# Performance work log

Measured on AMD Instinct MI355X. Metric: run time of the kernel, lower is better.

Reference implementation:

```python
"""One inference step of a hybrid decoder trunk (YOCO-style dual path), DEPTH layers.

Layers 0..N_A_LAYERS-1 (self path): x += ShortConv(RMSNorm(x)); x += SqReLU-MLP(RMSNorm(x)).
  ShortConv: [b, c, h] = x W_in ; u = c * h ; z = causal depthwise width-3 conv of u ; y = (b * z) W_out.
After the last short-conv layer (including its MLP) the residual stream is normed once and projected
once into K/V rows of the three NSA branches (compressed, selected, window). These rows are shared by
every later layer.
Layers N_A_LAYERS..DEPTH-1 (cross path): x += NSA(RMSNorm(x)); x += SqReLU-MLP(RMSNorm(x)).
  NSA: own combined query+gate projection, per-head RMS-normed queries (keys are RMS-normed on the
  shared side), three branches: attention over mean-pooled 32-row compressed blocks; attention over
  top-N_SEL gathered 64-row blocks chosen per token and per kv group from the compressed-branch
  probabilities; banded sliding-window attention; merged by per-head sigmoid gates; own output proj.
No positional encoding (NoPE); order comes from causality and the short convolutions.

Inputs
  x_prompt     (BATCH, SEQ, D_MODEL)                    positions 0..SEQ-1
  x_sample     (DEC_BATCH, DEC_SEQ, D_MODEL)            positions PAST_LEN..PAST_LEN+DEC_SEQ-1
  cache_cmp_kv (N_POOL, PAGE_SIZE, 2, N_KV, HEAD_DIM)   paged raw k / v rows, compressed branch
  cache_slc_kv (N_POOL, PAGE_SIZE, 2, N_KV, HEAD_DIM)   paged normed-k / v rows, selection branch
  cache_win_kv (DEC_BATCH, W_BUF, 2, N_KV, HEAD_DIM)    last W_BUF = min(WINDOW, PAST_LEN) window rows
  state_conv   (N_A_LAYERS, DEC_BATCH, 2, D_MODEL)      last 2 conv-input rows of each short-conv layer
  page_table   (DEC_BATCH, N_PAGES) int32, N_PAGES = PAST_LEN // PAGE_SIZE
  weights (see setup_inputs)
Returns (y_prompt, y_sample, p_cmp_rows, p_slc_rows, p_win_buf, p_conv, s_cmp_rows, s_slc_rows, s_win_buf, s_conv)
  y_prompt   (BATCH, SEQ, D_MODEL)          y_sample   (DEC_BATCH, DEC_SEQ, D_MODEL)
  p_cmp_rows (BATCH, SEQ, 2, N_KV, HEAD_DIM)   s_cmp_rows (DEC_BATCH, DEC_SEQ, 2, N_KV, HEAD_DIM)
  p_slc_rows (BATCH, SEQ, 2, N_KV, HEAD_DIM)   s_slc_rows (DEC_BATCH, DEC_SEQ, 2, N_KV, HEAD_DIM)
  p_win_buf  (BATCH, min(WINDOW, SEQ), 2, N_KV, HEAD_DIM)   s_win_buf (DEC_BATCH, W_BUF, 2, N_KV, HEAD_DIM)
  p_conv     (N_A_LAYERS, BATCH, 2, D_MODEL)   s_conv     (N_A_LAYERS, DEC_BATCH, 2, D_MODEL)
"""
import jax, jax.numpy as jnp
from jax import lax

D_MODEL = 1024
BATCH = 2
SEQ = 8192
DEPTH = 4
DEC_BATCH = 128
DEC_SEQ = 8
PAST_LEN = 2048
PAGE_SIZE = 128

N_A_LAYERS = DEPTH // 2
N_B_LAYERS = DEPTH - N_A_LAYERS
CONV_W = 3
D_FF = 4 * D_MODEL
N_HEADS = 16
N_KV = 4
HEAD_DIM = D_MODEL // N_HEADS
GROUP = N_HEADS // N_KV
N_BRANCH = 3
L_CMP = 32
L_SEL = 64
N_SEL = 8
WINDOW = 512
Q_BLOCK = 128
EPS = 1e-6
NEG = -1e30
FORCE = 1e4


def rmsnorm(x, g):
    xf = x.astype(jnp.float32)
    y = xf * lax.rsqrt(jnp.mean(xf * xf, axis=-1, keepdims=True) + EPS)
    return (y * g.astype(jnp.float32)).astype(x.dtype)


def masked_softmax(s, mask):
    p = jax.nn.softmax(jnp.where(mask, s.astype(jnp.float32), NEG), axis=-1)
    return jnp.where(mask, p, 0.0)


def sq_relu_mlp(h, w_up, w_down):
    return jnp.square(jax.nn.relu(h @ w_up)) @ w_down


def short_conv_mixer(h, prev, w_in, conv_w, w_out):
    bg, cg, xin = jnp.split(h @ w_in, 3, axis=-1)
    u = cg * xin
    T = u.shape[1]
    u_ext = jnp.concatenate([prev.astype(u.dtype), u], axis=1)
    z = conv_w[0] * u_ext[:, 0:T] + conv_w[1] * u_ext[:, 1:T + 1] + conv_w[2] * u_ext[:, 2:T + 2]
    return (bg * z) @ w_out, u_ext[:, -(CONV_W - 1):]


def shared_kv_rows(h, kv_norm, w_kv, ks_norm, kw_norm):
    B, T, _ = h.shape
    kv = (rmsnorm(h, kv_norm) @ w_kv).reshape(B, T, N_BRANCH, 2, N_KV, HEAD_DIM)
    cmp_rows = kv[:, :, 0]
    slc_rows = jnp.stack([rmsnorm(kv[:, :, 1, 0], ks_norm), kv[:, :, 1, 1]], axis=2)
    win_rows = jnp.stack([rmsnorm(kv[:, :, 2, 0], kw_norm), kv[:, :, 2, 1]], axis=2)
    return cmp_rows, slc_rows, win_rows


def compress(cmp_rows, kc_norm):
    B, T = cmp_rows.shape[:2]
    nbc = T // L_CMP
    blocks = cmp_rows[:, :nbc * L_CMP].reshape((B, nbc, L_CMP) + cmp_rows.shape[2:])
    blocks = blocks.astype(jnp.float32).mean(axis=2).astype(cmp_rows.dtype)
    return rmsnorm(blocks[:, :, 0], kc_norm), blocks[:, :, 1]


def nsa_attend(q, gates, kc, vc, slc_rows, win_rows, q_start, win_start):
    B, Tq = q.shape[:2]
    T = slc_rows.shape[1]
    nbc = kc.shape[1]
    nbs = -(-T // L_SEL)
    k_sel = min(N_SEL, nbs)
    n_key = k_sel * L_SEL
    qb = Q_BLOCK if Tq % Q_BLOCK == 0 else Tq
    n_chunks = Tq // qb
    scale = HEAD_DIM ** -0.5
    ks = slc_rows[:, :, 0].transpose(0, 2, 1, 3)
    vs = slc_rows[:, :, 1].transpose(0, 2, 1, 3)
    pad = jnp.zeros((B, WINDOW) + win_rows.shape[2:], win_rows.dtype)
    win_pad = jnp.concatenate([pad, win_rows], axis=1)
    cmp_end = (jnp.arange(nbc) + 1) * L_CMP - 1
    blk = jnp.arange(nbs)
    q6 = q.reshape(B, n_chunks, qb, N_KV, GROUP, HEAD_DIM).transpose(1, 0, 2, 3, 4, 5)
    g6 = gates.reshape(B, n_chunks, qb, N_KV, GROUP, N_BRANCH).transpose(1, 0, 2, 3, 4, 5)

    def chunk(args):
        qc, gc, c0 = args
        t = q_start + c0 + jnp.arange(qb)
        s_c = jnp.einsum('bqgrd,bngd->bqgrn', qc, kc) * scale
        m_c = (cmp_end[None, :] <= t[:, None])[None, :, None, None, :]
        p_c = masked_softmax(s_c, m_c)
        o_c = jnp.einsum('bqgrn,bngd->bqgrd', p_c.astype(vc.dtype), vc)
        imp = p_c.sum(axis=3)
        imp = jnp.pad(imp, ((0, 0), (0, 0), (0, 0), (0, 2 * nbs - nbc)))
        imp = imp.reshape(B, qb, N_KV, nbs, 2).sum(-1)
        cur = (t // L_SEL)[:, None]
        forced = (blk[None] == 0) | (blk[None] == cur) | (blk[None] == cur - 1)
        imp = jnp.where(forced[None, :, None, :], FORCE, imp)
        imp = jnp.where((blk[None] > cur)[None, :, None, :], NEG, imp)
        top_v, top_i = lax.top_k(imp, k_sel)
        pos5 = top_i[..., None] * L_SEL + jnp.arange(L_SEL)
        valid = (top_v > 0.5 * NEG)[..., None] & (pos5 <= t[None, :, None, None, None])
        m_s = valid.reshape(B, qb, N_KV, n_key)
        idx = jnp.minimum(pos5.reshape(B, qb, N_KV, n_key), T - 1)
        idx = idx.transpose(0, 2, 1, 3).reshape(B, N_KV, qb * n_key, 1)
        kg = jnp.take_along_axis(ks, idx, axis=2).reshape(B, N_KV, qb, n_key, HEAD_DIM)
        vg = jnp.take_along_axis(vs, idx, axis=2).reshape(B, N_KV, qb, n_key, HEAD_DIM)
        s_s = jnp.einsum('bqgrd,bgqkd->bqgrk', qc, kg) * scale
        p_s = masked_softmax(s_s, m_s[:, :, :, None, :])
        o_s = jnp.einsum('bqgrk,bgqkd->bqgrd', p_s.astype(vg.dtype), vg)
        start = q_start - win_start + c0
        wr = lax.dynamic_slice_in_dim(win_pad, start, qb + WINDOW, axis=1)
        wpos = q_start + c0 - WINDOW + jnp.arange(qb + WINDOW)
        dist = t[:, None] - wpos[None, :]
        m_w = ((wpos >= win_start)[None, :] & (dist >= 0) & (dist <= WINDOW))[None, :, None, None, :]
        s_w = jnp.einsum('bqgrd,bkgd->bqgrk', qc, wr[:, :, 0]) * scale
        p_w = masked_softmax(s_w, m_w)
        o_w = jnp.einsum('bqgrk,bkgd->bqgrd', p_w.astype(wr.dtype), wr[:, :, 1])
        return gc[..., 0:1] * o_c + gc[..., 1:2] * o_s + gc[..., 2:3] * o_w

    out = lax.map(chunk, (q6, g6, jnp.arange(n_chunks, dtype=jnp.int32) * qb))
    return out.transpose(1, 0, 2, 3, 4, 5).reshape(B, Tq, N_HEADS * HEAD_DIM)


def nsa_mixer(h, w_qg, q_norm, w_o, kc, vc, slc_rows, win_rows, q_start, win_start):
    B, T, _ = h.shape
    qg = h @ w_qg
    q = rmsnorm(qg[..., :N_HEADS * HEAD_DIM].reshape(B, T, N_HEADS, HEAD_DIM), q_norm)
    gates = jax.nn.sigmoid(qg[..., N_HEADS * HEAD_DIM:].reshape(B, T, N_HEADS, N_BRANCH))
    o = nsa_attend(q, gates, kc, vc, slc_rows, win_rows, q_start, win_start)
    return o @ w_o


def trunk(x, conv_prev, past_cmp, past_slc, past_win, win_keep,
          norm1, a_w_in, a_conv_w, a_w_out, kv_norm, w_kv, kc_norm, ks_norm, kw_norm,
          b_w_qg, b_q_norm, b_w_o, norm2, w_up, w_down):
    P = past_cmp.shape[1]
    win_start = P - past_win.shape[1]
    conv_new = []
    for l in range(DEPTH):
        h = rmsnorm(x, norm1[l])
        if l < N_A_LAYERS:
            y, st = short_conv_mixer(h, conv_prev[l], a_w_in[l], a_conv_w[l], a_w_out[l])
            conv_new.append(st)
        else:
            j = l - N_A_LAYERS
            y = nsa_mixer(h, b_w_qg[j], b_q_norm[j], b_w_o[j], kc, vc, slc_all, win_all, P, win_start)
        x = x + y
        x = x + sq_relu_mlp(rmsnorm(x, norm2[l]), w_up[l], w_down[l])
        if l == N_A_LAYERS - 1:
            cmp_new, slc_new, win_new = shared_kv_rows(x, kv_norm, w_kv, ks_norm, kw_norm)
            kc, vc = compress(jnp.concatenate([past_cmp, cmp_new], axis=1), kc_norm)
            slc_all = jnp.concatenate([past_slc, slc_new], axis=1)
            win_all = jnp.concatenate([past_win, win_new], axis=1)
    return x, cmp_new, slc_new, win_all[:, -win_keep:], jnp.stack(conv_new)


def setup_inputs(seed: int = 0) -> dict:
    key = jax.random.key(seed)
    ks = jax.random.split(key, 24)
    n_pages = PAST_LEN // PAGE_SIZE
    n_used = DEC_BATCH * n_pages
    n_pool = n_used + n_used // 4
    w_buf = min(WINDOW, PAST_LEN)
    row = (2, N_KV, HEAD_DIM)

    def w(k, shape, fan_in):
        return jax.random.normal(k, shape, jnp.float32) * fan_in ** -0.5

    def gain(k, shape):
        return 1.0 + 0.02 * jax.random.normal(k, shape, jnp.float32)

    page_table = jax.random.permutation(ks[0], n_pool)[:n_used].reshape(DEC_BATCH, n_pages).astype(jnp.int32)
    return {
        'x_prompt': jax.random.normal(ks[1], (BATCH, SEQ, D_MODEL), jnp.float32),
        'x_sample': jax.random.normal(ks[2], (DEC_BATCH, DEC_SEQ, D_MODEL), jnp.float32),
        'cache_cmp_kv': jax.random.normal(ks[3], (n_pool, PAGE_SIZE) + row, jnp.float32),
        'cache_slc_kv': jax.random.normal(ks[4], (n_pool, PAGE_SIZE) + row, jnp.float32),
        'cache_win_kv': jax.random.normal(ks[5], (DEC_BATCH, w_buf) + row, jnp.float32),
        'state_conv': jax.random.normal(ks[6], (N_A_LAYERS, DEC_BATCH, CONV_W - 1, D_MODEL), jnp.float32),
        'page_table': page_table,
        'norm1': gain(ks[7], (DEPTH, D_MODEL)),
        'a_w_in': w(ks[8], (N_A_LAYERS, D_MODEL, 3 * D_MODEL), D_MODEL),
        'a_conv_w': w(ks[9], (N_A_LAYERS, CONV_W, D_MODEL), CONV_W),
        'a_w_out': w(ks[10], (N_A_LAYERS, D_MODEL, D_MODEL), D_MODEL),
        'kv_norm': gain(ks[11], (D_MODEL,)),
        'w_kv': w(ks[12], (D_MODEL, N_BRANCH * 2 * N_KV * HEAD_DIM), D_MODEL),
        'kc_norm': gain(ks[13], (HEAD_DIM,)),
        'ks_norm': gain(ks[14], (HEAD_DIM,)),
        'kw_norm': gain(ks[15], (HEAD_DIM,)),
        'b_w_qg': w(ks[16], (N_B_LAYERS, D_MODEL, N_HEADS * HEAD_DIM + N_HEADS * N_BRANCH), D_MODEL),
        'b_q_norm': gain(ks[17], (N_B_LAYERS, HEAD_DIM)),
        'b_w_o': w(ks[18], (N_B_LAYERS, N_HEADS * HEAD_DIM, D_MODEL), N_HEADS * HEAD_DIM),
        'norm2': gain(ks[19], (DEPTH, D_MODEL)),
        'w_up': w(ks[20], (DEPTH, D_MODEL, D_FF), D_MODEL),
        'w_down': w(ks[21], (DEPTH, D_FF, D_MODEL), D_FF),
    }


def reference(x_prompt, x_sample, cache_cmp_kv, cache_slc_kv, cache_win_kv, state_conv, page_table,
              norm1, a_w_in, a_conv_w, a_w_out, kv_norm, w_kv, kc_norm, ks_norm, kw_norm,
              b_w_qg, b_q_norm, b_w_o, norm2, w_up, w_down):
    weights = (norm1, a_w_in, a_conv_w, a_w_out, kv_norm, w_kv, kc_norm, ks_norm, kw_norm,
               b_w_qg, b_q_norm, b_w_o, norm2, w_up, w_down)
    n_seq, n_pages = page_table.shape
    past_len = n_pages * PAGE_SIZE

    def gather_pages(pool):
        return pool[page_table].reshape((n_seq, past_len) + pool.shape[2:])

    b_p, t_p = x_prompt.shape[:2]
    empty = jnp.zeros((b_p, 0, 2, N_KV, HEAD_DIM), x_prompt.dtype)
    conv0 = jnp.zeros((N_A_LAYERS, b_p, CONV_W - 1, D_MODEL), x_prompt.dtype)
    y_prompt, p_cmp, p_slc, p_win, p_conv = trunk(
        x_prompt, conv0, empty, empty, empty, min(WINDOW, t_p), *weights)
    y_sample, s_cmp, s_slc, s_win, s_conv = trunk(
        x_sample, state_conv, gather_pages(cache_cmp_kv), gather_pages(cache_slc_kv),
        cache_win_kv, cache_win_kv.shape[1], *weights)
    return (y_prompt, y_sample, p_cmp, p_slc, p_win, p_conv, s_cmp, s_slc, s_win, s_conv)
```

## Files before the change

### kernel.hip

```cpp
#include <hip/hip_runtime.h>
#include <cstdio>
#include <cstdint>
#include <cmath>
namespace pg8 {
#define PG8_LAS __attribute__((address_space(3)))
typedef unsigned short bf16_t;
typedef short bf16x8 __attribute__((ext_vector_type(8)));
typedef float f32x4 __attribute__((ext_vector_type(4)));
typedef unsigned u32x4 __attribute__((ext_vector_type(4)));
constexpr int BM = 256, BK = 64, HALF = 128, HTB = HALF * BK * 2  , STAGE_BYTES = 8 * HTB, NXCD = 8, WGM = 8;

__host__ __device__ __forceinline__ int lds_byte(int r, int c) { const int st = (r >> 4) * 2 + (c >> 5), rr = r & 15, cc = c & 31, ob = rr * 64 + cc * 2; return st * 1024 + (ob ^ (((ob >> 9) & 1) << 5)); }
__host__ __device__ __forceinline__ void stage_rc(int b, int& R, int& C) { const int st = b / 1024, sb = b % 1024, swz = sb ^ (((sb >> 9) & 1) << 5); R = (st >> 1) * 16 + swz / 64; C = (st & 1) * 32 + (swz % 64) / 2; }
__host__ __device__ __forceinline__ int perm32(int rho) { const int n = rho >> 4, i = rho & 15; return 8 * (i >> 2) + 4 * n + (i & 3); }

struct Unit { int pm, pn, kt0, nkt, kind, slab, ri; };
struct Gemm { const bf16_t* A; const bf16_t* Bt; int M, N, K, lda, ldb; };

struct StaticOrder {
    int nM, nN, nwg, G, c, nK;
    __host__ __device__ void init(int M, int N, int G_, int c_, int K = 1024) { nM = M / BM; nN = N / BM; nwg = nM * nN; G = G_; c = c_; nK = K / BK; }
    template <class A> __device__ __forceinline__ void slab_store(const A&, const Unit&, int, int) const {}
    __device__ __forceinline__ void acc_init(f32x4 (&acc)[2][2][4][2], const Unit&, int, int) const {
#pragma unroll
        for (int a = 0; a < 2; ++a)
#pragma unroll
            for (int b = 0; b < 2; ++b)
#pragma unroll
                for (int m = 0; m < 4; ++m)
#pragma unroll
                    for (int n = 0; n < 2; ++n) acc[a][b][m][n] = (f32x4){0.f, 0.f, 0.f, 0.f}; }

    __host__ __device__ bool next(int i, Unit& u) const {
        const long L = (long)i * G + c; if (L >= nwg) return false;
        int wgid = (int)L; { const int q = nwg / NXCD, r = nwg % NXCD, xcd = wgid % NXCD, off = wgid / NXCD; wgid = (xcd < r ? xcd * (q + 1) : r * (q + 1) + (xcd - r) * q) + off; }
        const int nig = WGM * nN, gid = wgid / nig, fm = gid * WGM, gsz = (nM - fm) < WGM ? (nM - fm) : WGM;
        u.pm = fm + ((wgid % nig) % gsz); u.pn = (wgid % nig) / gsz; u.kt0 = 0; u.nkt = nK; u.kind = 0; u.slab = 0; u.ri = i; return true;
    }
    __device__ __forceinline__ void a_ready(const Unit&) const {}
    __device__ __forceinline__ void done(const Unit&) const {}
};

__device__ __forceinline__ unsigned cvt_pk_bf16(float lo, float hi) { unsigned r; asm volatile("v_cvt_pk_bf16_f32 %0, %1, %2" : "=v"(r) : "v"(lo), "v"(hi)); return r; }
typedef float f32x2 __attribute__((ext_vector_type(2)));
constexpr int MPROMPT = 16384, XBLD = 1024;
#define PG8_GAS __attribute__((address_space(1)))
__device__ __forceinline__ float pg8_sum4rows(float x) {
    auto a = __builtin_amdgcn_permlane16_swap(__float_as_uint(x), __float_as_uint(x), false, false); x = __uint_as_float(a[0]) + __uint_as_float(a[1]);
    auto b = __builtin_amdgcn_permlane32_swap(__float_as_uint(x), __float_as_uint(x), false, false); return __uint_as_float(b[0]) + __uint_as_float(b[1]);
}
template <int NR>
__device__ __forceinline__ void rstd_rows(const float* ssq, int row0, int q4, float (&rs)[NR]) {
    const PG8_GAS f32x4* base = (const PG8_GAS f32x4*)ssq + 2 * q4;
    f32x4 t[NR][2];
#pragma unroll
    for (int i = 0; i < NR; ++i) { const PG8_GAS f32x4* p = base + (size_t)(row0 + 16 * i) * 8; t[i][0] = p[0]; t[i][1] = p[1]; }
#pragma unroll
    for (int i = 0; i < NR; ++i) { const f32x4 u = t[i][0] + t[i][1]; const float s = pg8_sum4rows((u[0] + u[1]) + (u[2] + u[3])); rs[i] = 1.0f / sqrtf(s * (1.0f / 1024.0f) + 1e-6f); }
}
template <class Sched>
__device__ __forceinline__ void prep_rstd(PG8_LAS float* rl, const float* ssq, const Sched& S, int wave_id) {
    int lane; asm volatile("v_mbcnt_lo_u32_b32 %0, -1, 0\n\tv_mbcnt_hi_u32_b32 %0, -1, %0" : "=v"(lane));
    const int t = wave_id * 64 + lane; Unit u;
#pragma unroll 1
    for (int i = 0; S.next(i, u); ++i) {
        if (t < 256) { const PG8_GAS f32x4* p = (const PG8_GAS f32x4*)ssq + (size_t)(u.pm * BM + t) * 8;
            f32x4 a = (p[0] + p[1]) + (p[2] + p[3]); a += (p[4] + p[5]) + (p[6] + p[7]);
            rl[i * 256 + t] = 1.0f / sqrtf(((a[0] + a[1]) + (a[2] + a[3])) * (1.0f / 1024.0f) + 1e-6f); }
    }
    __syncthreads();
}
template <class Sched> struct PreRstd { PG8_LAS float* rl; const float* ssq; const Sched* S; int wave_id;
    __device__ __forceinline__ void operator()() const { prep_rstd(rl, ssq, *S, wave_id); } };
template <int ACT> struct EpiScaleBf16 {
    static constexpr bool PERM = true, AFTER_DRAIN = false;
    bf16_t* O; int ldc; const PG8_LAS float* rl;
    __device__ __forceinline__ void operator()(const f32x4 (&acc)[2][2][4][2], const Unit& u, int wr, int wc, int fr, int fq) const {
        const int row0 = u.pm * BM + wr * 64 + fr, col0 = u.pn * BM + wc * 32 + 8 * fq;
        const PG8_LAS float* rp = rl + u.ri * 256 + wr * 64 + fr;
#pragma unroll
        for (int ai = 0; ai < 2; ++ai)
#pragma unroll
            for (int m = 0; m < 4; ++m) { const int row = row0 + ai * HALF + m * 16; const float r = rp[ai * HALF + m * 16]; PG8_GAS bf16_t* rowp = (PG8_GAS bf16_t*)O + (size_t)row * ldc + col0;
#pragma unroll
                for (int bj = 0; bj < 2; ++bj) { f32x4 v0 = acc[ai][bj][m][0] * r, v1 = acc[ai][bj][m][1] * r;
                    if (ACT == 1) {
#pragma unroll
                        for (int e = 0; e < 4; ++e) { const float a0 = fmaxf(v0[e], 0.f), a1 = fmaxf(v1[e], 0.f); v0[e] = a0 * a0; v1[e] = a1 * a1; } }
                    u32x4 w; w.x = cvt_pk_bf16(v0[0], v0[1]); w.y = cvt_pk_bf16(v0[2], v0[3]); w.z = cvt_pk_bf16(v1[0], v1[1]); w.w = cvt_pk_bf16(v1[2], v1[3]);
                    *(PG8_GAS u32x4*)(rowp + bj * HALF) = w; } }
    }
};
struct EpiScaleF32 {
    static constexpr bool PERM = false, AFTER_DRAIN = false;
    float* O; int ldc; const PG8_LAS float* rl;
    __device__ __forceinline__ void operator()(const f32x4 (&acc)[2][2][4][2], const Unit& u, int wr, int wc, int fr, int fq) const {
        const int row0 = u.pm * BM + wr * 64 + fr, col0 = u.pn * BM + wc * 32 + 4 * fq;
        const PG8_LAS float* rp = rl + u.ri * 256 + wr * 64 + fr;
#pragma unroll
        for (int ai = 0; ai < 2; ++ai)
#pragma unroll
            for (int m = 0; m < 4; ++m) { const int row = row0 + ai * HALF + m * 16; const float r = rp[ai * HALF + m * 16]; PG8_GAS float* rowp = (PG8_GAS float*)O + (size_t)row * ldc + col0;
#pragma unroll
                for (int bj = 0; bj < 2; ++bj)
#pragma unroll
                    for (int n = 0; n < 2; ++n) *(PG8_GAS f32x4*)(rowp + bj * HALF + n * 16) = acc[ai][bj][m][n] * r; }
    }
};
struct EpiRes {
    static constexpr bool PERM = false, AFTER_DRAIN = false;
    const float* base32_p; const float* base32_s; bf16_t* xb; float* out32; float* ssq_out;
    __device__ __forceinline__ void operator()(const f32x4 (&acc)[2][2][4][2], const Unit& u, int wr, int wc, int fr, int fq) const {
        typedef unsigned u32x2v __attribute__((ext_vector_type(2)));
        const int row0 = u.pm * BM + wr * 64 + fr, col0 = u.pn * BM + wc * 32 + 4 * fq;
#pragma unroll
        for (int ai = 0; ai < 2; ++ai)
            {
                f32x4 rv[4][2][2];
#pragma unroll
                for (int q = 0; q < 4; ++q) { const int row = row0 + ai * HALF + q * 16;
                    if (base32_p) { const PG8_GAS float* b = (const PG8_GAS float*)(row < MPROMPT ? base32_p + (size_t)row * 1024 : base32_s + (size_t)(row - MPROMPT) * 1024) + col0;
#pragma unroll
                        for (int bj = 0; bj < 2; ++bj)
#pragma unroll
                            for (int n = 0; n < 2; ++n) rv[q][bj][n] = *(const PG8_GAS f32x4*)(b + bj * HALF + n * 16);
                    } else { const PG8_GAS bf16_t* b = (const PG8_GAS bf16_t*)xb + (size_t)row * XBLD + col0;
#pragma unroll
                        for (int bj = 0; bj < 2; ++bj)
#pragma unroll
                            for (int n = 0; n < 2; ++n) { const u32x2v w = *(const PG8_GAS u32x2v*)(b + bj * HALF + n * 16);
                                rv[q][bj][n] = (f32x4){__uint_as_float(w.x << 16), __uint_as_float(w.x & 0xffff0000u), __uint_as_float(w.y << 16), __uint_as_float(w.y & 0xffff0000u)}; } } }
#pragma unroll
                for (int q = 0; q < 4; ++q) { const int m = q, row = row0 + ai * HALF + m * 16;
                    PG8_GAS bf16_t* xo = (PG8_GAS bf16_t*)xb + (size_t)row * XBLD + col0;
#pragma unroll
                    for (int bj = 0; bj < 2; ++bj) { float ss = 0.f;
#pragma unroll
                        for (int n = 0; n < 2; ++n) { const f32x4 x = rv[q][bj][n] + acc[ai][bj][m][n];
                            if (out32) *(PG8_GAS f32x4*)((PG8_GAS float*)out32 + (size_t)row * 1024 + col0 + bj * HALF + n * 16) = x;
                            else { ss += (x[0] * x[0] + x[1] * x[1]) + (x[2] * x[2] + x[3] * x[3]);
                                u32x2v w; w.x = cvt_pk_bf16(x[0], x[1]); w.y = cvt_pk_bf16(x[2], x[3]); *(PG8_GAS u32x2v*)(xo + bj * HALF + n * 16) = w; } }
                        if (!out32) { ss = pg8_sum4rows(ss);
                            if (fq == 0) ((PG8_GAS float*)ssq_out)[(size_t)row * 32 + u.pn * 8 + bj * 4 + wc] = ss; } } }
                asm volatile("" ::: "memory"); }
    }
};
struct StreamOrder {
    int nM, nN, nwg, np, lo, hi, u0, G, v, nstat, base;
    float* slab; unsigned* flags; unsigned* tmo; unsigned epoch;
    __device__ __forceinline__ int bound(int c) const { long b = (long)c * ((long)(nwg - base) * np) / G; const int r = (int)(b % np); if (r == 1) b -= 1; else if (r == np - 1) b += 1; return (int)b; }
    __device__ __forceinline__ void init(int M, int N, int K, int G_, int v_, float* slab_, unsigned* flags_, unsigned* tmo_, unsigned epoch_) {
        nM = M / BM; nN = N / BM; nwg = nM * nN; np = K / (2 * BK); G = G_; v = v_; nstat = nwg / G - 1; if (nstat < 0) nstat = 0; base = nstat * G;
        lo = bound(v); hi = bound(v + 1); u0 = lo / np; slab = slab_; flags = flags_; tmo = tmo_; epoch = epoch_; }
    __device__ __forceinline__ void unit_of(int L, Unit& u) const {
        const int nig = WGM * nN, gid = L / nig, fm = gid * WGM, gsz = (nM - fm) < WGM ? (nM - fm) : WGM;
        const int rem = L - gid * nig, gsh = gsz == WGM ? 3 : (gsz == 4 ? 2 : (gsz == 2 ? 1 : 0));
        u.pm = fm + (rem & (gsz - 1)); u.pn = rem >> gsh; }
    __device__ __forceinline__ bool next(int i, Unit& u) const {
        if (i < nstat) { unit_of(i * G + v, u); u.kt0 = 0; u.nkt = 2 * np; u.kind = 0; u.slab = 0; u.ri = i; return true; }
        const int Lr = u0 + (i - nstat), s0 = Lr * np, L = base + Lr; if (L >= nwg) return false;
        const int p0 = (lo > s0 ? lo : s0) - s0, p1 = (hi < s0 + np ? hi : s0 + np) - s0; if (p1 <= p0) return false;
        unit_of(L, u); u.kt0 = 2 * p0; u.nkt = 2 * (p1 - p0);
        u.kind = p0 > 0 ? 1 : (p1 < np ? 2 : 0); u.slab = p0 > 0 ? v : v + 1; u.ri = i; return true;
    }
    __device__ __forceinline__ void a_ready(const Unit&) const {}
    __device__ __forceinline__ void done(const Unit&) const {}
    __device__ __forceinline__ void slab_store(const f32x4 (&acc)[2][2][4][2], const Unit& u, int wid, int lane) const {
        const __amdgpu_buffer_rsrc_t rs = __builtin_amdgcn_make_buffer_rsrc(slab, 0, G * 8 * 32 * 1024, 0x00020000);
        const unsigned so = (unsigned)((u.slab * 8 + wid) * 32) * 1024u, vo = (unsigned)lane * 16u;
#pragma unroll
        for (int a = 0; a < 2; ++a)
#pragma unroll
            for (int b = 0; b < 2; ++b)
#pragma unroll
                for (int m = 0; m < 4; ++m)
#pragma unroll
                    for (int n = 0; n < 2; ++n) __builtin_amdgcn_raw_buffer_store_b128(__builtin_bit_cast(u32x4, acc[a][b][m][n]), rs, vo + (unsigned)(((a * 2 + b) * 4 + m) * 2 + n) * 1024u, so,   16);
        asm volatile("s_waitcnt vmcnt(0)" ::: "memory");
        if (lane == 0) __hip_atomic_store(flags + 64 * u.slab + wid, epoch, __ATOMIC_RELAXED, __HIP_MEMORY_SCOPE_AGENT);
    }
    __device__ __forceinline__ void acc_init(f32x4 (&acc)[2][2][4][2], const Unit& u, int wid, int lane) const {
#pragma unroll
        for (int a = 0; a < 2; ++a)
#pragma unroll
            for (int b = 0; b < 2; ++b)
#pragma unroll
                for (int m = 0; m < 4; ++m)
#pragma unroll
                    for (int n = 0; n < 2; ++n) acc[a][b][m][n] = (f32x4){0.f, 0.f, 0.f, 0.f};
        if (u.kind != 2) return;
        unsigned* fw = flags + 64 * u.slab + wid; unsigned sp = 0;
        while ((unsigned)__builtin_amdgcn_readfirstlane(__hip_atomic_load(fw, __ATOMIC_RELAXED, __HIP_MEMORY_SCOPE_AGENT)) < epoch) {
            __builtin_amdgcn_s_sleep(2);
            if ((++sp & 255u) == 0u) { if (__hip_atomic_load(tmo, __ATOMIC_RELAXED, __HIP_MEMORY_SCOPE_AGENT) != 0u) break; if (sp > (1u << 20)) { if (lane == 0) __hip_atomic_store(tmo, 1u, __ATOMIC_RELAXED, __HIP_MEMORY_SCOPE_AGENT); break; } }
        }
        __builtin_amdgcn_fence(__ATOMIC_ACQUIRE, "agent");
        asm volatile("s_waitcnt vmcnt(0)" ::: "memory");
        const __amdgpu_buffer_rsrc_t rs = __builtin_amdgcn_make_buffer_rsrc(slab, 0, G * 8 * 32 * 1024, 0x00020000);
        const unsigned so = (unsigned)((u.slab * 8 + wid) * 32) * 1024u, vo = (unsigned)lane * 16u;
#pragma unroll
        for (int a = 0; a < 2; ++a)
#pragma unroll
            for (int b = 0; b < 2; ++b)
#pragma unroll
                for (int m = 0; m < 4; ++m)
#pragma unroll
                    for (int n = 0; n < 2; ++n) acc[a][b][m][n] = __builtin_bit_cast(f32x4, __builtin_amdgcn_raw_buffer_load_b128(rs, vo, so + (unsigned)(((a * 2 + b) * 4 + m) * 2 + n) * 1024u, 0));
    }
};
struct SEpiScaleBf16 { bf16_t* O; int ldc; const float* ssq; int act;
    __device__ __forceinline__ void operator()(const f32x4 (&acc)[2][2], int row0, int col0, int lane) const {
        typedef unsigned u32x2v __attribute__((ext_vector_type(2)));
        float rs[2]; rstd_rows<2>(ssq, row0 + (lane & 15), lane >> 4, rs);
#pragma unroll
        for (int mi = 0; mi < 2; ++mi) { const int row = row0 + 16 * mi + (lane & 15);
#pragma unroll
            for (int ni = 0; ni < 2; ++ni) { f32x4 v = acc[mi][ni] * rs[mi];
                if (act) {
#pragma unroll
                    for (int e = 0; e < 4; ++e) { const float a = fmaxf(v[e], 0.f); v[e] = a * a; } }
                u32x2v w; w.x = cvt_pk_bf16(v[0], v[1]); w.y = cvt_pk_bf16(v[2], v[3]); *(PG8_GAS u32x2v*)((PG8_GAS bf16_t*)O + (size_t)row * ldc + col0 + 16 * ni + 4 * (lane >> 4)) = w; } }
    }
};
struct SEpiScaleF32 { float* O; int ldc; const float* ssq;
    __device__ __forceinline__ void operator()(const f32x4 (&acc)[2][2], int row0, int col0, int lane) const {
        float rs[2]; rstd_rows<2>(ssq, row0 + (lane & 15), lane >> 4, rs);
#pragma unroll
        for (int mi = 0; mi < 2; ++mi) { const int row = row0 + 16 * mi + (lane & 15);
#pragma unroll
            for (int ni = 0; ni < 2; ++ni) *(PG8_GAS f32x4*)((PG8_GAS float*)O + (size_t)row * ldc + col0 + 16 * ni + 4 * (lane >> 4)) = acc[mi][ni] * rs[mi]; }
    }
};
struct SEpiRes { const float* base32; bf16_t* xb; float* out32; float* ssq_out;
    __device__ __forceinline__ void operator()(const f32x4 (&acc)[2][2], int row0, int col0, int lane) const {
        typedef unsigned u32x2v __attribute__((ext_vector_type(2)));
        f32x4 rv[2][2];
#pragma unroll
        for (int mi = 0; mi < 2; ++mi)
#pragma unroll
            for (int ni = 0; ni < 2; ++ni) { const int row = row0 + 16 * mi + (lane & 15), col = col0 + 16 * ni + 4 * (lane >> 4);
                if (base32) rv[mi][ni] = *(const PG8_GAS f32x4*)((const PG8_GAS float*)base32 + (size_t)row * 1024 + col);
                else { const u32x2v w = *(const PG8_GAS u32x2v*)((const PG8_GAS bf16_t*)xb + (size_t)row * XBLD + col);
                    rv[mi][ni] = (f32x4){__uint_as_float(w.x << 16), __uint_as_float(w.x & 0xffff0000u), __uint_as_float(w.y << 16), __uint_as_float(w.y & 0xffff0000u)}; } }
#pragma unroll
        for (int mi = 0; mi < 2; ++mi) { const int row = row0 + 16 * mi + (lane & 15); float ss = 0.f;
#pragma unroll
            for (int ni = 0; ni < 2; ++ni) { const int col = col0 + 16 * ni + 4 * (lane >> 4);
                const f32x4 x = rv[mi][ni] + acc[mi][ni];
                if (out32) *(PG8_GAS f32x4*)((PG8_GAS float*)out32 + (size_t)row * 1024 + col) = x;
                else { ss += (x[0] * x[0] + x[1] * x[1]) + (x[2] * x[2] + x[3] * x[3]);
                    u32x2v w; w.x = cvt_pk_bf16(x[0], x[1]); w.y = cvt_pk_bf16(x[2], x[3]); *(PG8_GAS u32x2v*)((PG8_GAS bf16_t*)xb + (size_t)row * XBLD + col) = w; } }
            if (!out32) { ss = pg8_sum4rows(ss);
                if ((lane >> 4) == 0) ((PG8_GAS float*)ssq_out)[(size_t)row * 32 + (col0 >> 5)] = ss; } }
    }
};
template <class Epi>
__device__ __forceinline__ void sgemm_phase(PG8_LAS unsigned char* lds, const bf16_t* A, int lda, const bf16_t* Bt, int ldb, int K, int N, int row_base, int nrows, const Epi& E, int wave_id, int vcu, int G) {
    int lane; asm volatile("v_mbcnt_lo_u32_b32 %0, -1, 0\n\tv_mbcnt_hi_u32_b32 %0, -1, %0" : "=v"(lane));
    const int tid = wave_id * 64 + lane;
    const int wr = wave_id & 1, wc = (wave_id >> 1) & 1, wk = wave_id >> 2, m16 = lane & 15, kq = lane >> 4;
    const int tm = nrows / 64, ntile = tm * (N / 64), nch = K / 128;
    constexpr int PITCH = 272, MATB = 64 * PITCH, BUFB = 2 * MATB;
    PG8_LAS f32x4* red = (PG8_LAS f32x4*)(lds + 2 * BUFB) + (wave_id & 3) * 256 + lane;
    const int lr = tid >> 4, lc = tid & 15;
    const unsigned wofs = (unsigned)(lr * PITCH + lc * 16);
    const unsigned aofs = (unsigned)((32 * wr + m16) * PITCH + wk * 128 + kq * 16), bofs = (unsigned)(MATB + (32 * wc + m16) * PITCH + wk * 128 + kq * 16);
#pragma unroll 1
    for (int t = vcu; t < ntile; t += G) {
        const int rm = t % tm, cn = t / tm, trow = row_base + rm * 64, tcol = cn * 64;
        const PG8_GAS bf16_t* ag = (const PG8_GAS bf16_t*)A + (size_t)(trow + lr) * lda + lc * 8;
        const PG8_GAS bf16_t* bg = (const PG8_GAS bf16_t*)Bt + (size_t)(tcol + lr) * ldb + lc * 8;
        const size_t r32a = (size_t)32 * lda, r32b = (size_t)32 * ldb;
        f32x4 acc[2][2];
#pragma unroll
        for (int mi = 0; mi < 2; ++mi)
#pragma unroll
            for (int ni = 0; ni < 2; ++ni) acc[mi][ni] = (f32x4){0.f, 0.f, 0.f, 0.f};
        u32x4 ring[4][4];
#define SG_ISSUE(slot, c) do { ring[slot][0] = *(const PG8_GAS u32x4*)(ag + (c) * 128); ring[slot][1] = *(const PG8_GAS u32x4*)(ag + r32a + (c) * 128); \
                               ring[slot][2] = *(const PG8_GAS u32x4*)(bg + (c) * 128); ring[slot][3] = *(const PG8_GAS u32x4*)(bg + r32b + (c) * 128); } while (0)
        SG_ISSUE(0, 0); SG_ISSUE(1, 1); SG_ISSUE(2, 2);
#pragma unroll 1
        for (int c0 = 0; c0 < nch; c0 += 4) {
#pragma unroll
            for (int j = 0; j < 4; ++j) { const int c = c0 + j;
                if (c + 3 < nch) SG_ISSUE((j + 3) & 3, c + 3);
                PG8_LAS unsigned char* buf = lds + (j & 1) * BUFB;
                *(PG8_LAS u32x4*)(buf + wofs) = ring[j][0]; *(PG8_LAS u32x4*)(buf + wofs + 32 * PITCH) = ring[j][1];
                *(PG8_LAS u32x4*)(buf + MATB + wofs) = ring[j][2]; *(PG8_LAS u32x4*)(buf + MATB + wofs + 32 * PITCH) = ring[j][3];
                __syncthreads();
                bf16x8 af[2][2], bf[2][2];
#pragma unroll
                for (int ks = 0; ks < 2; ++ks)
#pragma unroll
                    for (int h = 0; h < 2; ++h) { af[ks][h] = *(const PG8_LAS bf16x8*)(buf + aofs + h * 16 * PITCH + ks * 64); bf[ks][h] = *(const PG8_LAS bf16x8*)(buf + bofs + h * 16 * PITCH + ks * 64); }
#pragma unroll
                for (int ks = 0; ks < 2; ++ks)
#pragma unroll
                    for (int mi = 0; mi < 2; ++mi)
#pragma unroll
                        for (int ni = 0; ni < 2; ++ni) acc[mi][ni] = __builtin_amdgcn_mfma_f32_16x16x32_bf16(bf[ks][ni], af[ks][mi], acc[mi][ni], 0, 0, 0);
            }
        }
#undef SG_ISSUE
        if (wk == 1) {
#pragma unroll
            for (int mi = 0; mi < 2; ++mi)
#pragma unroll
                for (int ni = 0; ni < 2; ++ni) red[(mi * 2 + ni) * 64] = acc[mi][ni]; }
        __syncthreads();
        if (wk == 0) {
#pragma unroll
            for (int mi = 0; mi < 2; ++mi)
#pragma unroll
                for (int ni = 0; ni < 2; ++ni) acc[mi][ni] += red[(mi * 2 + ni) * 64];
            E(acc, trow + 32 * wr, tcol + 32 * wc, lane); }
        __syncthreads();
    }
}
struct NoSide { __device__ __forceinline__ void operator()(int, int, int) const {} };
struct NoPre { __device__ __forceinline__ void operator()() const {} };
template <class Epi, class Sched, bool ALIGN_EPI = false, bool SP2 = false, class Side = NoSide, class Pre = NoPre>
__device__ __forceinline__ void gemm_phase(PG8_LAS unsigned char* lds, const Gemm g, const Sched& S, const Epi& E, int wave_id, const Side& W = Side(), const Pre& P = Pre()) {
    int tid_; asm volatile("v_mbcnt_lo_u32_b32 %0, -1, 0\n\tv_mbcnt_hi_u32_b32 %0, -1, %0" : "=v"(tid_)); tid_ += wave_id * 64;
    const int tid = tid_, wid = __builtin_amdgcn_readfirstlane(tid >> 6), lane = tid & 63, wr = wid >> 2, wc = wid & 3, fr = lane & 15, fq = lane >> 4;
    const int K = g.K; int nt;
    unsigned voffA[2], voffB[2];
#pragma unroll
    for (int i = 0; i < 2; ++i) { int R, C; stage_rc(tid * 16 + i * 8192, R, C); const int Rb = Epi::PERM ? ((R & ~31) + perm32(R & 31)) : R;
        voffA[i] = (unsigned)(R * g.lda + C) * 2u; voffB[i] = (unsigned)(Rb * g.ldb + C) * 2u; }
    const size_t kstep = (size_t)(BK * 2);
    const size_t hstepA = (size_t)HALF * g.lda * 2, hstepB = (size_t)HALF * g.ldb * 2;
    const size_t tstepA = 2 * hstepA, tstepB = 2 * hstepB;
    const unsigned ldsw = (unsigned)wid * 1024u;
    const int aoff = lds_byte(wr * 64 + fr, fq * 8), boff = lds_byte(wc * 32 + fr, fq * 8);
#define PG8_SA(b, h) (((b) * 2 + (h)) * HTB)
#define PG8_SB(b, h) ((4 + (b) * 2 + (h)) * HTB)
#define PG8_STAGE(bufoff, gbase, voff) do { _Pragma("unroll") for (int _i = 0; _i < 2; ++_i) \
        __builtin_amdgcn_global_load_lds((const unsigned*)((const char*)(gbase) + (voff)[_i]), (PG8_LAS unsigned*)(lds + (bufoff) + ldsw + _i * 8192), 16, 0, 0); } while (0)
#define PG8_LDA(dst, b, h) do { _Pragma("unroll") for (int m = 0; m < 4; ++m) _Pragma("unroll") for (int k = 0; k < 2; ++k) dst[m][k] = *(const PG8_LAS bf16x8*)(lds + PG8_SA(b, h) + aoff + m * 2048 + k * 1024); } while (0)
#define PG8_LDB(dst, b, h) do { _Pragma("unroll") for (int n = 0; n < 2; ++n) _Pragma("unroll") for (int k = 0; k < 2; ++k) dst[n][k] = *(const PG8_LAS bf16x8*)(lds + PG8_SB(b, h) + boff + n * 2048 + k * 1024); } while (0)
#define PG8_MMA(ai, bj, At, Bt) do { __builtin_amdgcn_s_setprio(1); _Pragma("unroll") for (int m = 0; m < 4; ++m) _Pragma("unroll") for (int n = 0; n < 2; ++n) _Pragma("unroll") for (int k = 0; k < 2; ++k) \
        acc[ai][bj][m][n] = __builtin_amdgcn_mfma_f32_16x16x32_bf16(Bt[n][k], At[m][k], acc[ai][bj][m][n], 0, 0, 0); __builtin_amdgcn_s_setprio(0); } while (0)
#define PG8_WAIT_V(n) asm volatile("s_waitcnt vmcnt(" #n ")" ::: "memory")
#define PG8_WAIT_L(n) asm volatile("s_waitcnt lgkmcnt(" #n ")" ::: "memory")
#define PG8_BAR __builtin_amdgcn_s_barrier()
#define PG8_SCHED __builtin_amdgcn_sched_barrier(0)
    Unit cur, nxt; int ui = 0;
    if (!S.next(0, cur)) return;
    nt = cur.nkt;
    f32x4 acc[2][2][4][2];
    S.acc_init(acc, cur, wid, lane);
    bf16x8 At[4][2], B0[2][2], B1[2][2];
    const char* cA = (const char*)g.A + (size_t)cur.pm * tstepA + (size_t)cur.kt0 * kstep; const char* cB = (const char*)g.Bt + (size_t)cur.pn * tstepB + (size_t)cur.kt0 * kstep;
    S.a_ready(cur);
    if constexpr (SP2) {
        PG8_STAGE(PG8_SB(0, 0), cB, voffB); PG8_STAGE(PG8_SB(0, 1), cB + hstepB, voffB); PG8_STAGE(PG8_SA(0, 0), cA, voffA); PG8_STAGE(PG8_SA(0, 1), cA + hstepA, voffA);
        P();
        if (wr == 1) PG8_BAR;
        PG8_WAIT_V(2); PG8_BAR;
        PG8_STAGE(PG8_SB(1, 0), cB + kstep, voffB); PG8_STAGE(PG8_SA(1, 0), cA + kstep, voffA); PG8_STAGE(PG8_SB(1, 1), cB + hstepB + kstep, voffB);
        PG8_WAIT_V(6); PG8_BAR;
    } else {
        PG8_STAGE(PG8_SB(0, 0), cB, voffB); PG8_STAGE(PG8_SA(0, 0), cA, voffA); PG8_STAGE(PG8_SB(0, 1), cB + hstepB, voffB); PG8_STAGE(PG8_SA(0, 1), cA + hstepA, voffA);
        P();
        if (wr == 1) PG8_BAR;
        PG8_WAIT_V(4); PG8_BAR;
        PG8_STAGE(PG8_SB(1, 0), cB + kstep, voffB); PG8_STAGE(PG8_SA(1, 0), cA + kstep, voffA); PG8_STAGE(PG8_SB(1, 1), cB + hstepB + kstep, voffB);
        PG8_WAIT_V(6); PG8_BAR;
    }
    for (;;) {
        const bool has_next = S.next(ui + 1, nxt);
        const char* nA = has_next ? (const char*)g.A + (size_t)nxt.pm * tstepA + (size_t)nxt.kt0 * kstep : cA; const char* nB = has_next ? (const char*)g.Bt + (size_t)nxt.pn * tstepB + (size_t)nxt.kt0 * kstep : cB;
        for (int t = 0; t < nt; t += 2) {
            const bool last = (t == nt - 2);
            const char* a1 = cA + (size_t)(t + 1) * kstep;
            const char* a2 = last ? nA : cA + (size_t)(t + 2) * kstep; const char* b2 = last ? nB : cB + (size_t)(t + 2) * kstep;
            const char* a3 = a2 + kstep; const char* b3 = b2 + kstep;
            if (last && has_next) S.a_ready(nxt);
            if constexpr (SP2) {
            PG8_LDB(B0, 0, 0); PG8_LDB(B1, 0, 1); PG8_SCHED; PG8_LDA(At, 0, 0); PG8_STAGE(PG8_SA(1, 1), a1 + hstepA, voffA);
            PG8_WAIT_V(8); PG8_WAIT_L(0); PG8_BAR; PG8_MMA(0, 0, At, B0); PG8_MMA(0, 1, At, B1); PG8_BAR; PG8_SCHED;
            PG8_LDA(At, 0, 1); PG8_STAGE(PG8_SB(0, 0), b2, voffB); PG8_STAGE(PG8_SB(0, 1), b2 + hstepB, voffB); PG8_STAGE(PG8_SA(0, 0), a2, voffA);
            PG8_WAIT_V(8); PG8_WAIT_L(0); PG8_BAR; PG8_MMA(1, 0, At, B0); PG8_MMA(1, 1, At, B1); PG8_BAR; PG8_SCHED;
            PG8_LDB(B0, 1, 0); PG8_LDB(B1, 1, 1); PG8_SCHED; PG8_LDA(At, 1, 0); PG8_STAGE(PG8_SA(0, 1), a2 + hstepA, voffA);
            PG8_WAIT_V(8); PG8_WAIT_L(0); PG8_BAR; PG8_MMA(0, 0, At, B0); PG8_MMA(0, 1, At, B1); PG8_BAR; PG8_SCHED;
            PG8_LDA(At, 1, 1); PG8_STAGE(PG8_SB(1, 0), b3, voffB); PG8_STAGE(PG8_SB(1, 1), b3 + hstepB, voffB); PG8_STAGE(PG8_SA(1, 0), a3, voffA);
            PG8_WAIT_V(8); PG8_WAIT_L(0); PG8_BAR; PG8_MMA(1, 0, At, B0); PG8_MMA(1, 1, At, B1); PG8_BAR; PG8_SCHED;
            } else {
            PG8_LDB(B0, 0, 0); PG8_SCHED; PG8_LDA(At, 0, 0); PG8_STAGE(PG8_SA(1, 1), a1 + hstepA, voffA);
            PG8_WAIT_L(8); PG8_BAR; PG8_WAIT_L(0); PG8_MMA(0, 0, At, B0); PG8_BAR; PG8_SCHED;
            PG8_LDB(B1, 0, 1); PG8_STAGE(PG8_SB(0, 0), b2, voffB);
            PG8_BAR; PG8_WAIT_L(0); PG8_MMA(0, 1, At, B1); PG8_BAR;
            PG8_LDA(At, 0, 1); PG8_STAGE(PG8_SA(0, 0), a2, voffA);
            PG8_BAR; PG8_WAIT_L(0); PG8_MMA(1, 0, At, B0); PG8_BAR; PG8_SCHED;
            PG8_STAGE(PG8_SB(0, 1), b2 + hstepB, voffB);
            PG8_WAIT_V(6); PG8_BAR; PG8_MMA(1, 1, At, B1); PG8_BAR;
            PG8_LDB(B0, 1, 0); PG8_SCHED; PG8_LDA(At, 1, 0); PG8_STAGE(PG8_SA(0, 1), a2 + hstepA, voffA);
            PG8_WAIT_L(8); PG8_BAR; PG8_WAIT_L(0); PG8_MMA(0, 0, At, B0); PG8_BAR; PG8_SCHED;
            PG8_LDB(B1, 1, 1); PG8_STAGE(PG8_SB(1, 0), b3, voffB);
            PG8_BAR; PG8_WAIT_L(0); PG8_MMA(0, 1, At, B1); PG8_BAR;
            PG8_LDA(At, 1, 1); PG8_STAGE(PG8_SA(1, 0), a3, voffA);
            PG8_BAR; PG8_WAIT_L(0); PG8_MMA(1, 0, At, B0); PG8_BAR; PG8_SCHED;
            PG8_STAGE(PG8_SB(1, 1), b3 + hstepB, voffB);
            PG8_WAIT_V(6); PG8_BAR; PG8_MMA(1, 1, At, B1); PG8_BAR;
            }
        }
        if constexpr (ALIGN_EPI) { if (wr == 0) PG8_BAR; }
        if constexpr (!Epi::AFTER_DRAIN) {
            if (cur.kind == 1) S.slab_store(acc, cur, wid, lane);
            else E(acc, cur, wr, wc, fr, fq);
#ifdef PROBE_EPI2
            if constexpr (Epi::PERM || sizeof(Epi) == 16) { asm volatile("" ::: "memory"); E(acc, cur, wr, wc, fr, fq); }
#endif
            S.done(cur); W(ui, wid, lane); }
        if (!has_next) break;
        S.acc_init(acc, nxt, wid, lane);
        cur = nxt; cA = nA; cB = nB; ++ui; nt = cur.nkt;
        if constexpr (ALIGN_EPI) { if (wr == 1) PG8_BAR; }
    }
    PG8_WAIT_V(0);
    if constexpr (!ALIGN_EPI) { if (wr == 0) PG8_BAR; }
    PG8_BAR;
    if constexpr (Epi::AFTER_DRAIN) { E.fused(acc, cur, wr, wc, fr, fq, lds, wid, lane); S.done(cur); }
#undef PG8_SA
#undef PG8_SB
#undef PG8_STAGE
#undef PG8_LDA
#undef PG8_LDB
#undef PG8_MMA
#undef PG8_WAIT_V
#undef PG8_WAIT_L
#undef PG8_BAR
#undef PG8_SCHED
}
}
constexpr int NWAVES = 8;
constexpr int GRID = 256;
constexpr int D = 1024, FF = 4096, MP = 16384, MS = 1024, M = MP + MS;
constexpr int SEQ = 8192, NSEQ_S = 128, PAST = 2048;
constexpr int XBLD = pg8::XBLD, A1LD = 1024, HLD = 4096, KVRLD = 1536, QGLD = 1280, WLD1 = 1024, WLD4 = 4096;
constexpr int BCXLD = 3072;
constexpr int NQG = 1280;
constexpr float EPS = 1e-6f;
constexpr size_t MiB = 1u << 20;
constexpr int FRAGB = 16384;

constexpr size_t WS_CTL = 0, CTL_ZERO_BYTES = 1 * MiB;
constexpr size_t WS_WIN = 2 * MiB;
constexpr size_t WS_WOUT = WS_WIN + 13 * MiB;
constexpr size_t WS_WKV = WS_WOUT + 5 * MiB;
constexpr size_t WS_WQG = WS_WKV + 4 * MiB;
constexpr size_t WS_WO = WS_WQG + 6 * MiB;
constexpr size_t WS_WUP = WS_WO + 5 * MiB;
constexpr size_t WS_WDN = WS_WUP + 35 * MiB;
constexpr size_t WS_XB = WS_WDN + 34 * MiB;
constexpr size_t WS_SSQ = WS_XB + 37 * MiB;
constexpr size_t WS_ACT1 = WS_SSQ + 6 * MiB;
constexpr size_t WS_QG = WS_ACT1 + 37 * MiB;
constexpr size_t WS_BIG = WS_QG + 46 * MiB;
constexpr size_t WS_SLCP = WS_BIG + 140 * MiB;
constexpr size_t WS_WINP = WS_SLCP + 16 * MiB;
constexpr size_t WS_CMPP = WS_WINP + 16 * MiB;
constexpr size_t WS_CMPS = WS_CMPP + 1 * MiB;
constexpr size_t WS_WINS = WS_CMPS + 8 * MiB;
constexpr size_t WS_SLCS = WS_WINS + 72 * MiB;
constexpr size_t WS_SLAB = WS_SLCS + 264 * MiB;
constexpr size_t WS_LIST = WS_SLAB + 128 * MiB;
constexpr size_t WS_PARTO = WS_LIST + 32 * MiB;
constexpr size_t WS_PARTML = WS_PARTO + 192 * MiB;
constexpr size_t WS_END = WS_PARTML + 12 * MiB;
constexpr int CW_BAR = 4096, CW_TMO = 64, CW_SLABF = 8192, CW_CNT = 65536, CW_DQ = 36864, CNT_PAD = 16;

constexpr size_t O_Y = 0, O_PCMP = 17825792, O_PSLC = 26214400, O_PWIN = 34603008, O_PCONV = 35127296, O_SCMP = 35135488, O_SSLC = 35659776, O_SWIN = 36184064, O_SCONV = 69738496, O_END = 70262784;

constexpr int RING_BYTES = 131072;
constexpr int WLDS_BYTES = 18432;
constexpr int LDSCTL_OFF = 147456, MISC_OFF = LDSCTL_OFF + 320;
constexpr int LDS_BYTES = 147456 + 1024;

#define GAS __attribute__((address_space(1)))
#define LAS __attribute__((address_space(3)))
typedef unsigned short bf16;
typedef unsigned v4u __attribute__((ext_vector_type(4)));
typedef unsigned v2u __attribute__((ext_vector_type(2)));
typedef float f32x4 __attribute__((ext_vector_type(4)));
typedef short bf16x8 __attribute__((ext_vector_type(8)));
typedef GAS unsigned gu32;
#define RLX_AGENT __ATOMIC_RELAXED, __HIP_MEMORY_SCOPE_AGENT
#define LDS_WAIT() asm volatile("s_waitcnt lgkmcnt(0)" ::: "memory")
#define VM_WAIT() asm volatile("s_waitcnt vmcnt(0)" ::: "memory")
__device__ __forceinline__ unsigned pk2(float lo, float hi) { return pg8::cvt_pk_bf16(lo, hi); }
__device__ __forceinline__ float bf2f(unsigned short h) { return __uint_as_float((unsigned)h << 16); }
__device__ __forceinline__ float bflo(unsigned w) { return __uint_as_float(w << 16); }
__device__ __forceinline__ float bfhi(unsigned w) { return __uint_as_float(w & 0xffff0000u); }


#define DPP_F(x, ctrl) __int_as_float(__builtin_amdgcn_mov_dpp(__float_as_int(x), (ctrl), 0xF, 0xF, true))
#define DPP_I(x, ctrl) __builtin_amdgcn_mov_dpp((x), (ctrl), 0xF, 0xF, true)
#define DPP_XOR1 0xB1
#define DPP_XOR2 0x4E
#define DPP_HMIRROR 0x141
#define DPP_MIRROR 0x140
__device__ __forceinline__ float sum_x16_x32(float x) {
    auto a = __builtin_amdgcn_permlane16_swap(__float_as_uint(x), __float_as_uint(x), false, false); x = __uint_as_float(a[0]) + __uint_as_float(a[1]);
    auto b = __builtin_amdgcn_permlane32_swap(__float_as_uint(x), __float_as_uint(x), false, false); return __uint_as_float(b[0]) + __uint_as_float(b[1]);
}
__device__ __forceinline__ float max_x16_x32(float x) {
    auto a = __builtin_amdgcn_permlane16_swap(__float_as_uint(x), __float_as_uint(x), false, false); x = fmaxf(__uint_as_float(a[0]), __uint_as_float(a[1]));
    auto b = __builtin_amdgcn_permlane32_swap(__float_as_uint(x), __float_as_uint(x), false, false); return fmaxf(__uint_as_float(b[0]), __uint_as_float(b[1]));
}
__device__ __forceinline__ float sum8(float x) { x += DPP_F(x, DPP_XOR1); x += DPP_F(x, DPP_XOR2); x += DPP_F(x, DPP_HMIRROR); return x; }
__device__ __forceinline__ float sum4(float x) { x += DPP_F(x, DPP_XOR1); x += DPP_F(x, DPP_XOR2); return x; }

#define XB_TMO      128
#define XB_XCNT(j)  (256  + 64 * (j))
#define XB_XSUB(j)  (1280 + 64 * (j))
#define XB_XGEN(j)  (2304 + 64 * (j))
#define XB_TOP      3328
#define XB_TOPGEN   3392
#define XCD_BAR_WORDS 3456
#define XB_SPIN_CAP (1u << 18)

__device__ __forceinline__ unsigned xb_ld(unsigned* p)              { return __hip_atomic_load(p, __ATOMIC_RELAXED, __HIP_MEMORY_SCOPE_AGENT); }
__device__ __forceinline__ unsigned xb_add(unsigned* p, unsigned v) { return __hip_atomic_fetch_add(p, v, __ATOMIC_RELAXED, __HIP_MEMORY_SCOPE_AGENT); }
__device__ __forceinline__ unsigned xb_xcc_id() { return (unsigned)__builtin_amdgcn_s_getreg((3 << 11) | 20) & 0xFu; }
#define XB_SPIN(cond, bar) do { unsigned _sp = 0; while (cond) { __builtin_amdgcn_s_sleep(1); \
    if ((++_sp & 255u) == 0u) { if (xb_ld(&(bar)[XB_TMO])) break; if (_sp > XB_SPIN_CAP) { atomicAdd(&(bar)[XB_TMO], 1u); break; } } } } while (0)

struct XcdBarrier {
    unsigned* bar; unsigned x;
    volatile LAS unsigned* st;
};

__device__ __forceinline__ XcdBarrier xcd_barrier_post(unsigned* bar, volatile LAS unsigned* st) {
    XcdBarrier b; b.bar = bar; b.x = xb_xcc_id(); b.st = st;
    if (threadIdx.x == 0) (void)xb_add(&bar[XB_XCNT(b.x)], 1u);
    return b;
}
__device__ __forceinline__ void xcd_barrier_complete(unsigned* bar, unsigned x, unsigned& nloc, unsigned& nx) {
    const unsigned G = gridDim.x * gridDim.y * gridDim.z;
    unsigned sum, cnt, mine, sp = 0u;
    for (;;) {
        sum = 0u; cnt = 0u; mine = 0u;
#pragma unroll
        for (unsigned j = 0; j < 16; ++j) { const unsigned c = xb_ld(&bar[XB_XCNT(j)]); sum += c; cnt += (c > 0u) ? 1u : 0u; mine = (j == x) ? c : mine; }
        if (sum == G) break;
        __builtin_amdgcn_s_sleep(1);
        if ((++sp & 255u) == 0u) { if (xb_ld(&bar[XB_TMO])) break; if (sp > XB_SPIN_CAP) { atomicAdd(&bar[XB_TMO], 1u); break; } }
    }
    nloc = mine > 0u ? mine : 1u; nx = cnt > 0u ? cnt : 1u;
}

__device__ __forceinline__ void xcd_barrier(const XcdBarrier& b) {
    asm volatile("s_waitcnt vmcnt(0)" ::: "memory");
    __syncthreads();
    if (threadIdx.x == 0) {
        unsigned* bar = b.bar;
        __builtin_amdgcn_s_waitcnt(0);
        unsigned nloc = b.st[0], nx = b.st[1];
        if (nloc == 0u) { xcd_barrier_complete(bar, b.x, nloc, nx); b.st[0] = nloc; b.st[1] = nx; }
        const unsigned old = xb_add(&bar[XB_XSUB(b.x)], 1u);
        const unsigned gen = old / nloc;
        if (old + 1u == (gen + 1u) * nloc) {
            __builtin_amdgcn_fence(__ATOMIC_RELEASE, "agent");
            asm volatile("s_waitcnt vmcnt(0)" ::: "memory");
            const unsigned og = xb_add(&bar[XB_TOP], 1u);
            const unsigned tg = og / nx;
            if (og + 1u == (tg + 1u) * nx) xb_add(&bar[XB_TOPGEN], 1u);
            else XB_SPIN(xb_ld(&bar[XB_TOPGEN]) == tg, bar);
            __builtin_amdgcn_fence(__ATOMIC_ACQUIRE, "agent");
            xb_add(&bar[XB_XGEN(b.x)], 1u);
            asm volatile("s_waitcnt vmcnt(0)" ::: "memory");
        } else {
            XB_SPIN(xb_ld(&bar[XB_XGEN(b.x)]) == gen, bar);
            __builtin_amdgcn_fence(__ATOMIC_ACQUIRE, "agent");
            asm volatile("s_waitcnt vmcnt(0)" ::: "memory");
        }
    }
    __syncthreads();
}

struct Frame {
    LAS unsigned char* lds;
    volatile LAS unsigned* MISC;
    gu32* ctl;
    int wave, vcu; static constexpr int G = GRID;
};

constexpr int ARGS_OFF = LDSCTL_OFF + 512;
__device__ __forceinline__ void* argp(const Frame& F, int i) { unsigned a = (unsigned)(ARGS_OFF + 8 * i); asm volatile("" : "+v"(a));
    const LAS unsigned* p = (const LAS unsigned*)(F.lds + a);
    const unsigned lo = __builtin_amdgcn_readfirstlane(p[0]), hi = __builtin_amdgcn_readfirstlane(p[1]); return (void*)(((unsigned long long)hi << 32) | lo); }
__device__ __forceinline__ int lane_id() { int l; asm volatile("v_mbcnt_lo_u32_b32 %0, -1, 0\n\tv_mbcnt_hi_u32_b32 %0, -1, %0" : "=v"(l)); return l; }
#define AIN(k) ((const float*)argp(F, (k)))
#define AOUT ((float*)argp(F, 23))
#define AWS ((unsigned char*)argp(F, 24))

__device__ __forceinline__ float wave_sum(float v) { v = sum8(v); v += DPP_F(v, DPP_MIRROR); return sum_x16_x32(v); }

__device__ __forceinline__ void p0_transpose_item(const float* W, const float* gain, int K, int N, int Npad, bf16* WT, int ldw, LAS float* scr, int item, int lane) {
    const int nblk = Npad / 64, kb = item / nblk, nb = item % nblk, k0 = 64 * kb, n0 = 64 * nb;
    const int n4 = lane & 15, kr = lane >> 4; const bool nok = n0 + 4 * n4 + 3 < N;
    f32x4 v[16];
#pragma unroll
    for (int i = 0; i < 16; ++i) { v[i] = (f32x4){0.f, 0.f, 0.f, 0.f}; if (nok) v[i] = *(const GAS f32x4*)((const GAS float*)W + (size_t)(k0 + 4 * i + kr) * N + n0 + 4 * n4); }
#pragma unroll
    for (int i = 0; i < 16; ++i) { const int kk = 4 * i + kr; const float gv = gain ? ((const GAS float*)gain)[k0 + kk] : 1.f; LAS float* d = scr + kk * 65 + 4 * n4;
        d[0] = v[i][0] * gv; d[1] = v[i][1] * gv; d[2] = v[i][2] * gv; d[3] = v[i][3] * gv; }
    LDS_WAIT(); asm volatile("" ::: "memory");
    const int c = lane & 7;
#pragma unroll
    for (int j = 0; j < 8; ++j) { const int n = (lane >> 3) + 8 * j; const LAS float* s = scr + (8 * c) * 65 + n;
        v4u o; o.x = pk2(s[0 * 65], s[1 * 65]); o.y = pk2(s[2 * 65], s[3 * 65]); o.z = pk2(s[4 * 65], s[5 * 65]); o.w = pk2(s[6 * 65], s[7 * 65]);
        *(GAS v4u*)(WT + (size_t)(n0 + n) * ldw + k0 + 8 * c) = o; }
    LDS_WAIT(); asm volatile("" ::: "memory");
}
__device__ __forceinline__ void x_rows4_to_bf16(const float* xrow, bf16* orow, int ldo, float* ssqrow, int lane) {
    const GAS f32x4* xr = (const GAS f32x4*)xrow + lane;
    f32x4 v[4][4];
#pragma unroll
    for (int r = 0; r < 4; ++r)
#pragma unroll
        for (int j = 0; j < 4; ++j) v[r][j] = xr[r * 256 + 64 * j];
#pragma unroll
    for (int r = 0; r < 4; ++r) { float s = 0.f;
#pragma unroll
        for (int j = 0; j < 4; ++j) s += (v[r][j].x * v[r][j].x + v[r][j].y * v[r][j].y) + (v[r][j].z * v[r][j].z + v[r][j].w * v[r][j].w);
        s = wave_sum(s);
        GAS unsigned long long* o8 = (GAS unsigned long long*)(orow + (size_t)r * ldo) + lane;
#pragma unroll
        for (int j = 0; j < 4; ++j) o8[64 * j] = (unsigned long long)pk2(v[r][j].x, v[r][j].y) | ((unsigned long long)pk2(v[r][j].z, v[r][j].w) << 32);
        if (lane < 32) ssqrow[r * 32 + lane] = lane == 0 ? s : 0.f; }
}

__device__ __forceinline__ int koff(int key, int c) { return ((((key >> 4) * 2 + (c >> 2)) * 4 + (c & 3)) * 16 + (key & 15)) * 16; }
__device__ __forceinline__ int voff(int d, int s, int kq) { return 8192 + (((s * 4 + (d >> 4)) * 4 + kq) * 16 + (d & 15)) * 16; }

__device__ __forceinline__ void rows32_to_frags(const float* src, size_t stride, int nvalid, const float* gain, unsigned char* frag, size_t gstride, int s, float* out, int out_lo,
                                                LAS unsigned char* tile, int lane) {
    const int kv = lane >> 5, g = (lane >> 3) & 3, c = lane & 7;
    f32x4 ga = {1.f, 1.f, 1.f, 1.f}, gb = {1.f, 1.f, 1.f, 1.f};
    if (gain) { ga = *(const f32x4*)(gain + 8 * c); gb = *(const f32x4*)(gain + 8 * c + 4); }
    LAS bf16* T = (LAS bf16*)tile;
#pragma unroll 1
    for (int r0 = 0; r0 < 32; r0 += 16) {
        f32x4 ra[16], rb[16];
#pragma unroll
        for (int q = 0; q < 16; ++q) { ra[q] = (f32x4){0.f, 0.f, 0.f, 0.f}; rb[q] = (f32x4){0.f, 0.f, 0.f, 0.f};
            if (r0 + q < nvalid) { const GAS f32x4* p = (const GAS f32x4*)(src + (size_t)(r0 + q) * stride + lane * 8); ra[q] = p[0]; rb[q] = p[1]; } }
#pragma unroll
        for (int q = 0; q < 16; ++q) { const int r = r0 + q; f32x4 a = ra[q], b = rb[q];
            float ss = (a[0] * a[0] + a[1] * a[1]) + (a[2] * a[2] + a[3] * a[3]) + (b[0] * b[0] + b[1] * b[1]) + (b[2] * b[2] + b[3] * b[3]);
            ss = sum8(ss);
            if (gain && kv == 0) { const float rs = 1.0f / sqrtf(ss * (1.0f / 64.0f) + EPS); a = a * rs * ga; b = b * rs * gb; }
            if (out && r >= out_lo && r < nvalid) { GAS f32x4* o = (GAS f32x4*)(out + (size_t)r * 512 + lane * 8); o[0] = a; o[1] = b; }
            v4u w; w.x = pk2(a[0], a[1]); w.y = pk2(a[2], a[3]); w.z = pk2(b[0], b[1]); w.w = pk2(b[2], b[3]);
            if (kv == 0) *(GAS v4u*)(frag + (size_t)g * gstride + koff(32 * s + r, c)) = w;
            else *(LAS v4u*)(T + (g * 32 + r) * 72 + 8 * c) = w; }
    }
    LDS_WAIT(); asm volatile("" ::: "memory");
#pragma unroll 2
    for (int it = 0; it < 16; ++it) {
        const int idx = it * 64 + lane, gg = idx >> 8, rem = idx & 255, dg = rem >> 6, kq = (rem >> 4) & 3, d16 = rem & 15, d = dg * 16 + d16;
        const LAS bf16* tp = T + (gg * 32 + 4 * kq) * 72 + d;
        const unsigned e0 = tp[0], e1 = tp[72], e2 = tp[144], e3 = tp[216], e4 = tp[16 * 72], e5 = tp[17 * 72], e6 = tp[18 * 72], e7 = tp[19 * 72];
        v4u w; w.x = e0 | (e1 << 16); w.y = e2 | (e3 << 16); w.z = e4 | (e5 << 16); w.w = e6 | (e7 << 16);
        *(GAS v4u*)(frag + (size_t)gg * gstride + voff(d, s, kq)) = w;
    }
    LDS_WAIT(); asm volatile("" ::: "memory");
}
__device__ __forceinline__ void rows32_compress(const float* src, size_t stride, const float* gain, unsigned char* frag, size_t gstride, int n, float* out, int lane) {
    const int kv = lane >> 5, g = (lane >> 3) & 3, c = lane & 7;
    f32x4 a = {0.f, 0.f, 0.f, 0.f}, b = {0.f, 0.f, 0.f, 0.f};
#pragma unroll 1
    for (int r0 = 0; r0 < 32; r0 += 16) {
        f32x4 rx[16], ry[16];
#pragma unroll
        for (int q = 0; q < 16; ++q) { const GAS f32x4* p = (const GAS f32x4*)(src + (size_t)(r0 + q) * stride + lane * 8); rx[q] = p[0]; ry[q] = p[1]; }
#pragma unroll
        for (int q = 0; q < 16; ++q) { a += rx[q]; b += ry[q]; if (out) { GAS f32x4* o = (GAS f32x4*)(out + (size_t)(r0 + q) * 512 + lane * 8); o[0] = rx[q]; o[1] = ry[q]; } }
    }
    a = a * (1.0f / 32.0f); b = b * (1.0f / 32.0f);
    float ss = (a[0] * a[0] + a[1] * a[1]) + (a[2] * a[2] + a[3] * a[3]) + (b[0] * b[0] + b[1] * b[1]) + (b[2] * b[2] + b[3] * b[3]);
    ss = sum8(ss);
    unsigned char* fb = frag + (size_t)g * gstride;
    if (kv == 0) { const float rs = 1.0f / sqrtf(ss * (1.0f / 64.0f) + EPS); const f32x4 ga = *(const f32x4*)(gain + 8 * c), gb = *(const f32x4*)(gain + 8 * c + 4); a = a * rs * ga; b = b * rs * gb;
        v4u w; w.x = pk2(a[0], a[1]); w.y = pk2(a[2], a[3]); w.z = pk2(b[0], b[1]); w.w = pk2(b[2], b[3]);
        *(GAS v4u*)(fb + koff(n & 63, c)) = w;
    } else {
        const int kk = n & 31, s = (n >> 5) & 1, kq = (kk & 15) >> 2, pos = (kk >> 4) * 4 + (kk & 3);
        const unsigned w0 = pk2(a[0], a[1]), w1 = pk2(a[2], a[3]), w2 = pk2(b[0], b[1]), w3 = pk2(b[2], b[3]);
        GAS bf16* vp = (GAS bf16*)(fb + voff(8 * c, s, kq)) + pos;
        vp[0] = (bf16)(w0 & 0xffff); vp[8] = (bf16)(w0 >> 16); vp[16] = (bf16)(w1 & 0xffff); vp[24] = (bf16)(w1 >> 16);
        vp[32] = (bf16)(w2 & 0xffff); vp[40] = (bf16)(w2 >> 16); vp[48] = (bf16)(w3 & 0xffff); vp[56] = (bf16)(w3 >> 16);
    }
}
struct Args { const float* in[22]; const int* page_table; float* out; unsigned char* ws; int ph_lo, ph_hi; };

#if defined(PROBE_P0)
#define P0REP(k) ((k) == PROBE_P0 ? 2 : 1)
#else
#define P0REP(k) 1
#endif
__device__ __forceinline__ void p0_prologue(Frame& F) {
    unsigned char* ws = AWS; float* aout = AOUT;
    LAS float* scr = (LAS float*)(F.lds + F.wave * WLDS_BYTES);
    LAS unsigned char* tile = F.lds + F.wave * WLDS_BYTES;
    const int lane = lane_id();
    const int gw = F.vcu * NWAVES + F.wave, NGW = F.G * NWAVES;
    const float* norm1 = AIN(7); const float* norm2 = AIN(19);
    constexpr int I_IN = 16 * 48, I_SQ = 16 * 16, I_KV = 16 * 24, I_QG = 16 * 20, I_UP = 16 * 64, I_DN = 64 * 16;
    constexpr int NITEMS = 2 * I_IN + 2 * I_SQ + I_KV + 2 * I_QG + 2 * I_SQ + 4 * I_UP + 4 * I_DN;
    for (int prep_ = 0; prep_ < P0REP(1); ++prep_)
    for (int it = gw; it < NITEMS; it += NGW) {
        int r = it;
        if (r < 2 * I_IN) { const int l = r / I_IN; p0_transpose_item(AIN(8) + (size_t)l * D * 3072, norm1 + l * D, D, 3072, 3072, (bf16*)(ws + WS_WIN) + (size_t)l * 3072 * WLD1, WLD1, scr, r % I_IN, lane); continue; } r -= 2 * I_IN;
        if (r < 2 * I_SQ) { const int l = r / I_SQ; p0_transpose_item(AIN(10) + (size_t)l * D * D, nullptr, D, D, D, (bf16*)(ws + WS_WOUT) + (size_t)l * D * WLD1, WLD1, scr, r % I_SQ, lane); continue; } r -= 2 * I_SQ;
        if (r < I_KV) { p0_transpose_item(AIN(12), AIN(11), D, 1536, 1536, (bf16*)(ws + WS_WKV), WLD1, scr, r, lane); continue; } r -= I_KV;
        if (r < 2 * I_QG) { const int l = r / I_QG; p0_transpose_item(AIN(16) + (size_t)l * D * 1072, norm1 + (2 + l) * D, D, 1072, NQG, (bf16*)(ws + WS_WQG) + (size_t)l * NQG * WLD1, WLD1, scr, r % I_QG, lane); continue; } r -= 2 * I_QG;
        if (r < 2 * I_SQ) { const int l = r / I_SQ; p0_transpose_item(AIN(18) + (size_t)l * D * D, nullptr, D, D, D, (bf16*)(ws + WS_WO) + (size_t)l * D * WLD1, WLD1, scr, r % I_SQ, lane); continue; } r -= 2 * I_SQ;
        if (r < 4 * I_UP) { const int l = r / I_UP; p0_transpose_item(AIN(20) + (size_t)l * D * FF, norm2 + l * D, D, FF, FF, (bf16*)(ws + WS_WUP) + (size_t)l * FF * WLD1, WLD1, scr, r % I_UP, lane); continue; } r -= 4 * I_UP;
        { const int l = r / I_DN; p0_transpose_item(AIN(21) + (size_t)l * FF * D, nullptr, FF, D, D, (bf16*)(ws + WS_WDN) + (size_t)l * D * WLD4, WLD4, scr, r % I_DN, lane); }
    }
    for (int prep_ = 0; prep_ < P0REP(2); ++prep_)
    for (int m = gw * 4; m < M; m += NGW * 4) {
        const float* xr = m < MP ? AIN(0) + (size_t)m * D : AIN(1) + (size_t)(m - MP) * D;
        x_rows4_to_bf16(xr, (bf16*)(ws + WS_XB) + (size_t)m * XBLD, XBLD, (float*)(ws + WS_SSQ) + (size_t)m * 32, lane);
    }
    const int* pt = (const int*)argp(F, 22);
    for (int prep_ = 0; prep_ < P0REP(3); ++prep_)
    for (int it = gw; it < NSEQ_S * 64; it += NGW) { const int seq = it >> 6, n = it & 63; const int page = pt[seq * 16 + (n >> 2)];
        rows32_compress(AIN(2) + ((size_t)page * 128 + (n & 3) * 32) * 512, 512, AIN(13), ws + WS_CMPS + (size_t)seq * 4 * FRAGB, FRAGB, n, nullptr, lane); }
    for (int prep_ = 0; prep_ < P0REP(4); ++prep_)
    for (int it = gw; it < NSEQ_S * 64; it += NGW) { const int seq = it >> 6, blk = (it >> 1) & 31, s = it & 1; const int page = pt[seq * 16 + (blk >> 1)];
        rows32_to_frags(AIN(3) + ((size_t)page * 128 + (blk & 1) * 64 + s * 32) * 512, 512, 32, nullptr, ws + WS_SLCS + ((size_t)seq * 4 * 33 + blk) * FRAGB, (size_t)33 * FRAGB, s, nullptr, 0, tile, lane); }
    for (int prep_ = 0; prep_ < P0REP(5); ++prep_)
    for (int it = gw; it < NSEQ_S * 16; it += NGW) { const int seq = it >> 4, blk = (it >> 1) & 7, s = it & 1, r0 = blk * 64 + s * 32;
        rows32_to_frags(AIN(4) + ((size_t)seq * 512 + r0) * 512, 512, 32, nullptr, ws + WS_WINS + ((size_t)seq * 4 * 9 + blk) * FRAGB, (size_t)9 * FRAGB, s,
                        aout + O_SWIN + ((long)seq * 512 + r0 - 8) * 512, r0 == 0 ? 8 : 0, tile, lane); }
}

__device__ __forceinline__ void conv_phase(Frame& F, int l) {
    unsigned char* aws = AWS; float* aout = AOUT;
    const bf16* BCX = (const bf16*)(aws + WS_BIG); bf16* V = (bf16*)(aws + WS_ACT1);
    const float* cw = AIN(9) + (size_t)l * 3 * D; const float* st = AIN(5);
    const int lane = lane_id();
    const int gw = F.vcu * NWAVES + F.wave, NGW = F.G * NWAVES;
    for (int it = gw; it < (M / 8) * 2; it += NGW) {
        const int rc = it >> 1, ch = (it & 1) * 512 + lane * 8, row0 = rc * 8;
        float u1[8], u2[8], w0[8], w1[8], w2[8];
#pragma unroll
        for (int j = 0; j < 8; ++j) { w0[j] = cw[ch + j]; w1[j] = cw[D + ch + j]; w2[j] = cw[2 * D + ch + j]; u1[j] = 0.f; u2[j] = 0.f; }
        const bool samp = rc >= MP / 8; const int t0 = row0 & (SEQ - 1);
        if (samp) { const int seq = rc - MP / 8; const float* sp = st + ((size_t)(l * NSEQ_S + seq) * 2) * D + ch;
#pragma unroll
            for (int j = 0; j < 8; ++j) { u2[j] = sp[j]; u1[j] = sp[D + j]; }
        } else if (t0 != 0) {
#pragma unroll
            for (int h = 1; h <= 2; ++h) { const GAS bf16* rp = (const GAS bf16*)BCX + (size_t)(row0 - h) * BCXLD + ch; const v4u c4 = *(const GAS v4u*)(rp + 1024), x4 = *(const GAS v4u*)(rp + 2048);
#pragma unroll
                for (int q = 0; q < 4; ++q) { const float a0 = bflo(c4[q]) * bflo(x4[q]), a1 = bfhi(c4[q]) * bfhi(x4[q]); if (h == 1) { u1[2 * q] = a0; u1[2 * q + 1] = a1; } else { u2[2 * q] = a0; u2[2 * q + 1] = a1; } } }
        }
        v4u rb4[8], rc4[8], rx4[8];
#pragma unroll
        for (int r = 0; r < 8; ++r) { const GAS bf16* rp = (const GAS bf16*)BCX + (size_t)(row0 + r) * BCXLD + ch; rb4[r] = *(const GAS v4u*)rp; rc4[r] = *(const GAS v4u*)(rp + 1024); rx4[r] = *(const GAS v4u*)(rp + 2048); }
#pragma unroll
        for (int r = 0; r < 8; ++r) { const v4u b4 = rb4[r], c4 = rc4[r], x4 = rx4[r];
            float u[8], v[8];
#pragma unroll
            for (int q = 0; q < 4; ++q) { u[2 * q] = bflo(c4[q]) * bflo(x4[q]); u[2 * q + 1] = bfhi(c4[q]) * bfhi(x4[q]); }
#pragma unroll
            for (int j = 0; j < 8; ++j) { const float z = w0[j] * u2[j] + w1[j] * u1[j] + w2[j] * u[j]; const float bgv = (j & 1) ? bfhi(b4[j >> 1]) : bflo(b4[j >> 1]); v[j] = bgv * z; }
            v4u o; o.x = pk2(v[0], v[1]); o.y = pk2(v[2], v[3]); o.z = pk2(v[4], v[5]); o.w = pk2(v[6], v[7]);
            *(GAS v4u*)((GAS bf16*)V + (size_t)(row0 + r) * A1LD + ch) = o;
            if (r >= 6) {
                float* op = nullptr;
                if (samp) op = aout + O_SCONV + ((size_t)(l * NSEQ_S + (rc - MP / 8)) * 2 + (r - 6)) * D + ch;
                else if (t0 == SEQ - 8) op = aout + O_PCONV + ((size_t)(l * 2 + row0 / SEQ) * 2 + (r - 6)) * D + ch;
                if (op) { *(GAS f32x4*)op = (f32x4){u[0], u[1], u[2], u[3]}; *(GAS f32x4*)(op + 4) = (f32x4){u[4], u[5], u[6], u[7]}; }
            }
#pragma unroll
            for (int j = 0; j < 8; ++j) { u2[j] = u1[j]; u1[j] = u[j]; }
        }
    }
}

__device__ __forceinline__ void kvfin_phase(Frame& F) {
    unsigned char* ws = AWS; float* aout = AOUT; const float* KVR = (const float*)(ws + WS_BIG);
    LAS unsigned char* tile = F.lds + F.wave * WLDS_BYTES;
    const int lane = lane_id();
    const int gw = F.vcu * NWAVES + F.wave, NGW = F.G * NWAVES;
    constexpr int N_PC = 512, N_SC = 32, N_PS = 512, N_SS = 256, N_PW = 512, N_SW = 256, NIT = N_PC + N_SC + N_PS + N_SS + N_PW + N_SW;
    for (int it = gw; it < NIT; it += NGW) {
        int r = it;
        if (r < N_PC) { const int b = r >> 8, n = r & 255; const size_t row = (size_t)b * SEQ + 32 * n;
            rows32_compress(KVR + row * KVRLD, KVRLD, AIN(13), ws + WS_CMPP + ((size_t)b * 4 * 4 + (n >> 6)) * FRAGB, (size_t)4 * FRAGB, n, aout + O_PCMP + row * 512, lane); continue; } r -= N_PC;
        if (r < N_SC) {
            for (int q = 0; q < 32; ++q) { const size_t row = (size_t)r * 32 + q; const GAS f32x4* p = (const GAS f32x4*)(KVR + (MP + row) * KVRLD + lane * 8); GAS f32x4* o = (GAS f32x4*)(aout + O_SCMP + row * 512 + lane * 8); o[0] = p[0]; o[1] = p[1]; }
            continue; } r -= N_SC;
        if (r < N_PS) { const int b = r >> 8, blk = (r >> 1) & 127, s = r & 1; const size_t row = (size_t)b * SEQ + blk * 64 + s * 32;
            rows32_to_frags(KVR + row * KVRLD + 512, KVRLD, 32, AIN(14), ws + WS_SLCP + ((size_t)b * 4 * 128 + blk) * FRAGB, (size_t)128 * FRAGB, s, aout + O_PSLC + row * 512, 0, tile, lane); continue; } r -= N_PS;
        if (r < N_SS) { const int seq = r >> 1, s = r & 1; const size_t row = (size_t)seq * 8;
            rows32_to_frags(KVR + (MP + row) * KVRLD + 512, KVRLD, s == 0 ? 8 : 0, AIN(14), ws + WS_SLCS + ((size_t)seq * 4 * 33 + 32) * FRAGB, (size_t)33 * FRAGB, s, aout + O_SSLC + row * 512, 0, tile, lane); continue; } r -= N_SS;
        if (r < N_PW) { const int b = r >> 8, blk = (r >> 1) & 127, s = r & 1; const int t = blk * 64 + s * 32; const size_t row = (size_t)b * SEQ + t;
            float* o = t >= SEQ - 512 ? aout + O_PWIN + ((size_t)b * 512 + (t - (SEQ - 512))) * 512 : nullptr;
            rows32_to_frags(KVR + row * KVRLD + 1024, KVRLD, 32, AIN(15), ws + WS_WINP + ((size_t)b * 4 * 128 + blk) * FRAGB, (size_t)128 * FRAGB, s, o, 0, tile, lane); continue; } r -= N_PW;
        { const int seq = r >> 1, s = r & 1; const size_t row = (size_t)seq * 8;
            rows32_to_frags(KVR + (MP + row) * KVRLD + 1024, KVRLD, s == 0 ? 8 : 0, AIN(15), ws + WS_WINS + ((size_t)seq * 4 * 9 + 8) * FRAGB, (size_t)9 * FRAGB, s, aout + O_SWIN + ((size_t)seq * 512 + 504) * 512, 0, tile, lane); }
    }
}
#define MFMA16(a, b, c) __builtin_amdgcn_mfma_f32_16x16x32_bf16((a), (b), (c), 0, 0, 0)
struct AttState { float m[2], l[2]; f32x4 o[4][2]; };
__device__ __forceinline__ void att_init(AttState& st) {
#pragma unroll
    for (int cg = 0; cg < 2; ++cg) { st.m[cg] = -1e30f; st.l[cg] = 0.f;
#pragma unroll
        for (int dg = 0; dg < 4; ++dg) st.o[dg][cg] = (f32x4){0.f, 0.f, 0.f, 0.f}; }
}
__device__ __forceinline__ bf16x8 pack_p(const f32x4& a, const f32x4& b) {
    v4u w; w.x = pk2(a[0], a[1]); w.y = pk2(a[2], a[3]); w.z = pk2(b[0], b[1]); w.w = pk2(b[2], b[3]); return __builtin_bit_cast(bf16x8, w);
}
typedef __amdgpu_buffer_rsrc_t rsrc_t;
__device__ __forceinline__ rsrc_t mk_rsrc(const void* p) { return __builtin_amdgcn_make_buffer_rsrc((void*)p, 0, 0x7fffff00, 0x00020000); }
__device__ __forceinline__ bf16x8 frag_ld(rsrc_t rs, int boff, int k, int lane) { return __builtin_bit_cast(bf16x8, __builtin_amdgcn_raw_buffer_load_b128(rs, lane * 16, boff + k * 1024, 0)); }
__device__ __forceinline__ void load_k(bf16x8 (&kf)[3][2], rsrc_t rs, int boff, int lane) {
#pragma unroll
    for (int kg = 0; kg < 3; ++kg)
#pragma unroll
        for (int dh = 0; dh < 2; ++dh) kf[kg][dh] = frag_ld(rs, boff, kg * 2 + dh, lane);
}
__device__ __forceinline__ void load_q_raw(const bf16* QG, int row, int hfull, int rq, v4u& r0, v4u& r1) {
    const GAS bf16* qp = (const GAS bf16*)QG + (size_t)row * QGLD + hfull * 64 + rq * 8; r0 = *(const GAS v4u*)qp; r1 = *(const GAS v4u*)(qp + 32);
}
__device__ __forceinline__ void norm_q(const v4u r0, const v4u r1, const float* qn, int rq, bf16x8 (&qf)[2]) {
    float x0[8], x1[8]; float ss = 0.f;
#pragma unroll
    for (int q = 0; q < 4; ++q) { x0[2 * q] = bflo(r0[q]); x0[2 * q + 1] = bfhi(r0[q]); x1[2 * q] = bflo(r1[q]); x1[2 * q + 1] = bfhi(r1[q]); }
#pragma unroll
    for (int j = 0; j < 8; ++j) ss += x0[j] * x0[j] + x1[j] * x1[j];
    ss = sum_x16_x32(ss);
    const float rs = (1.0f / sqrtf(ss * (1.0f / 64.0f) + EPS)) * (0.125f * 1.4426950408889634f);
    const GAS f32x4* gq = (const GAS f32x4*)(qn + rq * 8); const f32x4 g0 = gq[0], g1 = gq[1], g2 = gq[8], g3 = gq[9];
#pragma unroll
    for (int j = 0; j < 4; ++j) { x0[j] *= rs * g0[j]; x0[4 + j] *= rs * g1[j]; x1[j] *= rs * g2[j]; x1[4 + j] *= rs * g3[j]; }
    v4u w0, w1; w0.x = pk2(x0[0], x0[1]); w0.y = pk2(x0[2], x0[3]); w0.z = pk2(x0[4], x0[5]); w0.w = pk2(x0[6], x0[7]);
    w1.x = pk2(x1[0], x1[1]); w1.y = pk2(x1[2], x1[3]); w1.z = pk2(x1[4], x1[5]); w1.w = pk2(x1[6], x1[7]);
    qf[0] = __builtin_bit_cast(bf16x8, w0); qf[1] = __builtin_bit_cast(bf16x8, w1);
}
__device__ __forceinline__ void load_q(const bf16* QG, const float* qn, int row, int hfull, int rq, bf16x8 (&qf)[2]) { v4u r0, r1; load_q_raw(QG, row, hfull, rq, r0, r1); norm_q(r0, r1, qn, rq, qf); }
__device__ __forceinline__ float gate_ld(const bf16* QG, int row4, int g, int br, int lane) {
    int l2 = lane; asm volatile("" : "+v"(l2));
    const int c16 = l2 & 15; const unsigned off = (unsigned)(row4 + (c16 >> 2)) * (unsigned)QGLD + 1024u + (unsigned)((g * 4 + (c16 & 3)) * 3 + br);
    return 1.0f / (1.0f + __expf(-bf2f(((const GAS bf16*)QG)[off])));
}
__device__ __forceinline__ void stg_put(LAS unsigned char* stg, int col, int dg, int rq, v2u w) {
    *(LAS v2u*)(stg + col * 128 + (((2 * dg + (rq >> 1)) ^ (col & 7)) * 16) + (rq & 1) * 8) = w;
}
__device__ __forceinline__ v4u stg_get(const LAS unsigned char* stg, int lane, int k) { const int col = lane >> 1, ch = (lane & 1) * 4 + k;
    return *(const LAS v4u*)(stg + col * 128 + ((ch ^ (col & 7)) * 16)); }
struct SeqDesc { int qrow0, P, win_blk0, ncb; const unsigned char* slc; const unsigned char* win; const unsigned char* cmp;
    unsigned* cnt; unsigned* list; bf16* parto; float* partml; };

__device__ __forceinline__ void attn_sparse_phase(Frame& F, int j) {
    unsigned char* ws = AWS; const bf16* QG = (const bf16*)(ws + WS_QG); const float* qn = AIN(17) + j * 64;
    const GAS unsigned* cnt = (const GAS unsigned*)((unsigned*)F.ctl + CW_CNT + j * 1024 * CNT_PAD);
    const GAS unsigned* list = (const GAS unsigned*)(ws + WS_LIST);
    GAS bf16* parto = (GAS bf16*)(ws + WS_PARTO); GAS float* partml = (GAS float*)(ws + WS_PARTML);
    LAS int* P = (LAS int*)(F.lds + F.wave * WLDS_BYTES);
    const int lane = lane_id(), col16 = lane & 15, rq = lane >> 4, head = col16 & 3, tk4 = col16 >> 2;
    const int xc = F.vcu >> 5;
    unsigned* dq = (unsigned*)F.ctl + CW_DQ + 64 * (8 * j + xc);
    {
        int nch[16]; int tot = 0;
#pragma unroll
        for (int q = 0; q < 16; ++q) { const unsigned c1 = cnt[(16 * lane + q) * CNT_PAD]; nch[q] = (int)((c1 + 63u) >> 6); tot += nch[q]; }
        P[1088 + lane] = tot; LDS_WAIT(); asm volatile("" ::: "memory");
        int base = 0;
#pragma unroll 1
        for (int i = 0; i < 64; ++i) { const int v = P[1088 + i]; base += i < lane ? v : 0; }
#pragma unroll
        for (int k = 0; k < 16; ++k) { P[16 * lane + k] = base; base += nch[k]; }
        if (lane == 63) P[1024] = base;
        LDS_WAIT(); asm volatile("" ::: "memory");
    }
    const int ibase = P[128 * xc], total = P[128 * xc + 128] - ibase;
#pragma unroll 1
    for (;;) {
        unsigned it_ = 0; if (lane == 0) it_ = __hip_atomic_fetch_add(dq, 1u, __ATOMIC_RELAXED, __HIP_MEMORY_SCOPE_AGENT);
        const int itl = __builtin_amdgcn_readfirstlane(it_); if (itl >= total) break; const int item = ibase + itl;
        int lo_ = 0, hi_ = 1024;
#pragma unroll 1
        while (hi_ - lo_ > 1) { const int mid = (lo_ + hi_) >> 1; if (P[mid] <= item) lo_ = mid; else hi_ = mid; }
        const int L = __builtin_amdgcn_readfirstlane(lo_), chunk = item - __builtin_amdgcn_readfirstlane(P[lo_]);
        const int n = (int)cnt[L * CNT_PAD], e0 = chunk * 64, e1 = n < e0 + 64 ? n : e0 + 64;
        const int bg = L >> 7, g = bg & 3, b = bg >> 2;
        const GAS unsigned char* kb = (const GAS unsigned char*)(ws + WS_SLCP) + (size_t)L * FRAGB + lane * 16;
        bf16x8 kf[4][2], vf[2][4];
#pragma unroll
        for (int kg = 0; kg < 4; ++kg)
#pragma unroll
            for (int dh = 0; dh < 2; ++dh) kf[kg][dh] = *(const GAS bf16x8*)(kb + (kg * 2 + dh) * 1024);
#pragma unroll
        for (int sl = 0; sl < 2; ++sl)
#pragma unroll
            for (int dg = 0; dg < 4; ++dg) vf[sl][dg] = *(const GAS bf16x8*)(kb + 8192 + (sl * 4 + dg) * 1024);
        const GAS unsigned* le = list + (size_t)L * 8192;
        LAS unsigned* entL = (LAS unsigned*)(F.lds + F.wave * WLDS_BYTES + 8192);
        LAS unsigned char* stg = F.lds + F.wave * WLDS_BYTES + 12288;
        { const int e = e0 + lane; entL[lane] = le[e < e1 ? e : e0]; LDS_WAIT(); asm volatile("" ::: "memory"); }
        v4u raw[2][2], rawn[2][2];
#pragma unroll
        for (int cg = 0; cg < 2; ++cg) { const unsigned ent = entL[4 * cg + tk4]; load_q_raw(QG, (int)((size_t)b * SEQ + (ent & 0xffffu)), g * 4 + head, rq, raw[cg][0], raw[cg][1]); }
#pragma unroll 1
        for (int eb = e0; eb < e1; eb += 8) {
            { const int nb = eb + 8 < e1 ? eb + 8 - e0 : eb - e0;
#pragma unroll
              for (int cg = 0; cg < 2; ++cg) { const unsigned ent = entL[nb + 4 * cg + tk4]; load_q_raw(QG, (int)((size_t)b * SEQ + (ent & 0xffffu)), g * 4 + head, rq, rawn[cg][0], rawn[cg][1]); } }
            __builtin_amdgcn_sched_barrier(0);
#pragma unroll
            for (int cg = 0; cg < 2; ++cg) {
                const int e = eb + 4 * cg + tk4; const bool valid = e < e1; const unsigned ent = entL[eb - e0 + 4 * cg + tk4];
                const size_t row = (size_t)b * SEQ + (ent & 0xffffu); const int r = (int)(ent >> 16);
                bf16x8 qf[2]; norm_q(raw[cg][0], raw[cg][1], qn, rq, qf);
                f32x4 s[4];
#pragma unroll
                for (int kg = 0; kg < 4; ++kg) { s[kg] = (f32x4){0.f, 0.f, 0.f, 0.f}; s[kg] = MFMA16(kf[kg][0], qf[0], s[kg]); s[kg] = MFMA16(kf[kg][1], qf[1], s[kg]); }
                float mx = -1e30f;
#pragma unroll
                for (int kg = 0; kg < 4; ++kg)
#pragma unroll
                    for (int i = 0; i < 4; ++i) mx = fmaxf(mx, s[kg][i]);
                mx = max_x16_x32(mx);
                float ls = 0.f;
#pragma unroll
                for (int kg = 0; kg < 4; ++kg)
#pragma unroll
                    for (int i = 0; i < 4; ++i) { const float p = __builtin_amdgcn_exp2f(s[kg][i] - mx); s[kg][i] = p; ls += p; }
                ls = sum_x16_x32(ls);
                f32x4 o[4];
#pragma unroll
                for (int dg = 0; dg < 4; ++dg) o[dg] = (f32x4){0.f, 0.f, 0.f, 0.f};
#pragma unroll
                for (int sl = 0; sl < 2; ++sl) { const bf16x8 pf = pack_p(s[2 * sl], s[2 * sl + 1]);
#pragma unroll
                    for (int dg = 0; dg < 4; ++dg) o[dg] = MFMA16(vf[sl][dg], pf, o[dg]); }
                if (valid && rq == 0) { const size_t pi = ((row * 6 + r) * 16 + g * 4 + head); partml[pi * 2] = mx; partml[pi * 2 + 1] = ls; }
#pragma unroll
                for (int dg = 0; dg < 4; ++dg) { v2u w; w.x = pk2(o[dg][0], o[dg][1]); w.y = pk2(o[dg][2], o[dg][3]); stg_put(stg, cg * 16 + col16, dg, rq, w); }
            }
            LDS_WAIT(); asm volatile("" ::: "memory");
            { const int c_ = lane >> 1, e_ = eb + (c_ >> 2), hd_ = c_ & 3;
              if (e_ < e1) { const unsigned ent = entL[e_ - e0]; const size_t pi = (((size_t)b * SEQ + (ent & 0xffffu)) * 6 + (ent >> 16)) * 16 + g * 4 + hd_; GAS bf16* pp = parto + pi * 64 + (lane & 1) * 32;
#pragma unroll
                  for (int k = 0; k < 4; ++k) *(GAS v4u*)(pp + 8 * k) = stg_get(stg, lane, k); } }
            LDS_WAIT(); asm volatile("" ::: "memory");
#pragma unroll
            for (int cg = 0; cg < 2; ++cg) { raw[cg][0] = rawn[cg][0]; raw[cg][1] = rawn[cg][1]; }
        }
    }
}
__device__ __forceinline__ void attn_combine_phase(Frame& F, int j, bool dummy = false) {
    unsigned char* ws = AWS; const GAS bf16* QG = (const GAS bf16*)(ws + WS_QG); GAS bf16* O = (GAS bf16*)(ws + WS_ACT1); GAS bf16* Od = dummy ? (GAS bf16*)(ws + WS_BIG) : O;
    const GAS bf16* parto = (const GAS bf16*)(ws + WS_PARTO); const GAS float* partml = (const GAS float*)(ws + WS_PARTML);
    const int lane = lane_id(), hfull = lane >> 2, q = lane & 3;
    const int gw = F.vcu * NWAVES + F.wave, NGW = F.G * NWAVES;
#pragma unroll 1
    for (int row0 = gw; row0 < MP; row0 += 2 * NGW) {
        float m[2][6], l[2][6]; v4u pa[2][6], pb[2][6], b0[2], b1[2]; float gl[2];
#pragma unroll
        for (int u = 0; u < 2; ++u) { const int row = row0 + u * NGW;
#pragma unroll
            for (int sl = 0; sl < 6; ++sl) { const GAS float* p = partml + (((size_t)row * 6 + sl) * 16 + hfull) * 2; m[u][sl] = p[0]; l[u][sl] = p[1];
                const GAS v4u* op = (const GAS v4u*)(parto + (((size_t)row * 6 + sl) * 16 + hfull) * 64 + q * 16); pa[u][sl] = op[0]; pb[u][sl] = op[1]; }
            gl[u] = bf2f(QG[(size_t)row * QGLD + 1024 + hfull * 3 + 1]);
            const GAS v4u* dsr = (const GAS v4u*)(O + (size_t)row * A1LD + hfull * 64 + q * 16); b0[u] = dsr[0]; b1[u] = dsr[1]; }
#pragma unroll
        for (int u = 0; u < 2; ++u) { const int row = row0 + u * NGW;
            float M = -1e30f;
#pragma unroll
            for (int sl = 0; sl < 6; ++sl) M = fmaxf(M, l[u][sl] > 0.f ? m[u][sl] : -1e30f);
            float acc[16]; float Lt = 0.f;
#pragma unroll
            for (int e = 0; e < 16; ++e) acc[e] = 0.f;
#pragma unroll
            for (int sl = 0; sl < 6; ++sl) { const v4u a = pa[u][sl], b = pb[u][sl];
                const float w = l[u][sl] > 0.f ? __builtin_amdgcn_exp2f(m[u][sl] - M) : 0.f; Lt += w * l[u][sl];
                if (l[u][sl] > 0.f) {
#pragma unroll
                    for (int e = 0; e < 4; ++e) { acc[2 * e] += w * bflo(a[e]); acc[2 * e + 1] += w * bfhi(a[e]); acc[8 + 2 * e] += w * bflo(b[e]); acc[8 + 2 * e + 1] += w * bfhi(b[e]); } } }
            const float f = (1.0f / (1.0f + __expf(-gl[u]))) / Lt;
            v4u r0, r1; GAS v4u* dst = (GAS v4u*)(Od + (size_t)row * A1LD + hfull * 64 + q * 16);
#pragma unroll
            for (int e = 0; e < 4; ++e) { r0[e] = pk2(bflo(b0[u][e]) + acc[2 * e] * f, bfhi(b0[u][e]) + acc[2 * e + 1] * f); r1[e] = pk2(bflo(b1[u][e]) + acc[8 + 2 * e] * f, bfhi(b1[u][e]) + acc[8 + 2 * e + 1] * f); }
            dst[0] = r0; dst[1] = r1; }
    }
}
template <int MODE>
__device__ __forceinline__ void att_block_h(bf16x8 (&kf)[3][2], rsrc_t rs, int boff, int noff, const bf16x8 (&qf)[2][2], int pos0, const int (&lo)[2], const int (&hi)[2], const bool (&on)[2], AttState& st, int lane) {
    const int rq = lane >> 4;
    bf16x8 vf[2][4];
#pragma unroll
    for (int sl = 0; sl < 2; ++sl)
#pragma unroll
        for (int dg = 0; dg < 4; ++dg) vf[sl][dg] = frag_ld(rs, boff, 8 + sl * 4 + dg, lane);
    bf16x8 k3[2]; k3[0] = frag_ld(rs, boff, 6, lane); k3[1] = frag_ld(rs, boff, 7, lane);
    __builtin_amdgcn_sched_barrier(0);
    f32x4 s[2][4];
#pragma unroll
    for (int cg = 0; cg < 2; ++cg) { const float nm = -st.m[cg];
#pragma unroll
        for (int kg = 0; kg < 3; ++kg) { s[cg][kg] = (f32x4){nm, nm, nm, nm}; s[cg][kg] = MFMA16(kf[kg][0], qf[cg][0], s[cg][kg]); s[cg][kg] = MFMA16(kf[kg][1], qf[cg][1], s[cg][kg]); }
        s[cg][3] = (f32x4){nm, nm, nm, nm}; s[cg][3] = MFMA16(k3[0], qf[cg][0], s[cg][3]); s[cg][3] = MFMA16(k3[1], qf[cg][1], s[cg][3]); }
    __builtin_amdgcn_sched_barrier(0);
    load_k(kf, rs, noff, lane);
    __builtin_amdgcn_sched_barrier(0);
#pragma unroll
    for (int cg = 0; cg < 2; ++cg) {
        if (MODE == 1) { const int rlo = lo[cg] - pos0 - 4 * rq, rhi = hi[cg] - pos0 - 4 * rq;
#pragma unroll
            for (int kg = 0; kg < 4; ++kg)
#pragma unroll
                for (int i = 0; i < 4; ++i) { const bool ok = (16 * kg + i) >= rlo && (16 * kg + i) <= rhi; s[cg][kg][i] = ok ? s[cg][kg][i] : -INFINITY; } }
        if (MODE == 2) {
#pragma unroll
            for (int kg = 0; kg < 4; ++kg)
#pragma unroll
                for (int i = 0; i < 4; ++i) s[cg][kg][i] = on[cg] ? s[cg][kg][i] : -INFINITY; }
        float mx = fmaxf(fmaxf(s[cg][0][0], s[cg][0][1]), fmaxf(s[cg][0][2], s[cg][0][3]));
#pragma unroll
        for (int kg = 1; kg < 4; ++kg) mx = fmaxf(fmaxf(mx, fmaxf(s[cg][kg][0], s[cg][kg][1])), fmaxf(s[cg][kg][2], s[cg][kg][3]));
        if (__any(mx > 8.0f || (mx < -32.0f && mx > -INFINITY))) { mx = max_x16_x32(mx); const float lc = sum_x16_x32(st.l[cg]); const float dl = lc > 0.f ? fmaxf(mx, 0.f) : (mx > -INFINITY ? mx : 0.f), alpha = __builtin_amdgcn_exp2f(-dl); st.m[cg] += dl; st.l[cg] *= alpha;
#pragma unroll
            for (int kg = 0; kg < 4; ++kg) s[cg][kg] = s[cg][kg] - dl;
#pragma unroll
            for (int dg = 0; dg < 4; ++dg) st.o[dg][cg] = st.o[dg][cg] * alpha; }
        float ls = 0.f;
#pragma unroll
        for (int kg = 0; kg < 4; ++kg)
#pragma unroll
            for (int i = 0; i < 4; ++i) { const float p = __builtin_amdgcn_exp2f(s[cg][kg][i]); s[cg][kg][i] = p; ls += p; }
        st.l[cg] += ls;
#pragma unroll
        for (int sl = 0; sl < 2; ++sl) { const bf16x8 pf = pack_p(s[cg][2 * sl], s[cg][2 * sl + 1]);
#pragma unroll
            for (int dg = 0; dg < 4; ++dg) st.o[dg][cg] = MFMA16(vf[sl][dg], pf, st.o[dg][cg]); }
    }
}
__device__ __forceinline__ void att_init0h(AttState& st) {
#pragma unroll
    for (int cg = 0; cg < 2; ++cg) { st.m[cg] = 0.f; st.l[cg] = 0.f;
#pragma unroll
        for (int dg = 0; dg < 4; ++dg) st.o[dg][cg] = (f32x4){0.f, 0.f, 0.f, 0.f}; }
}
__device__ __forceinline__ void attn_full_task(const bf16* QG, const float* qn, bf16* O, const SeqDesc sd, int g, LAS unsigned char* wl, int lane) {
    const int col16 = lane & 15, rq = lane >> 4, head = col16 & 3, tk4 = col16 >> 2;
    const int t0 = sd.P, cur = t0 >> 6, qrow = sd.qrow0;
    LAS float* impL = (LAS float*)wl;
    LAS int* selL = (LAS int*)(wl + 4096);
    LAS int* prog = (LAS int*)(wl + 4352);
    LAS f32x4* oL = (LAS f32x4*)(wl + 4608) + lane;
    bf16x8 qf[2][2]; int tcol[2]; float glg[2][3];
#pragma unroll
    for (int cg = 0; cg < 2; ++cg) { tcol[cg] = t0 + 4 * cg + tk4; load_q(QG, qn, qrow + 4 * cg + tk4, g * 4 + head, rq, qf[cg]);
        const GAS bf16* gp = (const GAS bf16*)QG + (size_t)(qrow + 4 * cg + tk4) * QGLD + 1024 + (g * 4 + head) * 3;
#pragma unroll
        for (int br = 0; br < 3; ++br) glg[cg][br] = bf2f(gp[br]); }
    {
        int hic[2]; hic[0] = ((tcol[0] + 1) >> 5) - 1; hic[1] = ((tcol[1] + 1) >> 5) - 1;
        int cbmax = (2 * cur + 1) >> 6; if (cbmax > sd.ncb - 1) cbmax = sd.ncb - 1;
        float m[2] = {0.f, 0.f}, l[2] = {0.f, 0.f};
#pragma unroll 1
        for (int cb = 0; cb <= cbmax; ++cb) {
            const GAS unsigned char* kb = (const GAS unsigned char*)sd.cmp + (size_t)cb * FRAGB + lane * 16;
            bf16x8 kf[4][2];
#pragma unroll
            for (int kg = 0; kg < 4; ++kg) { kf[kg][0] = *(const GAS bf16x8*)(kb + (kg * 2) * 1024); kf[kg][1] = *(const GAS bf16x8*)(kb + (kg * 2 + 1) * 1024); }
#pragma unroll
            for (int cg = 0; cg < 2; ++cg) {
                f32x4 sc[4]; const float nm = -m[cg]; float mx = -INFINITY;
#pragma unroll
                for (int kg = 0; kg < 4; ++kg) { sc[kg] = (f32x4){nm, nm, nm, nm}; sc[kg] = MFMA16(kf[kg][0], qf[cg][0], sc[kg]); sc[kg] = MFMA16(kf[kg][1], qf[cg][1], sc[kg]); }
#pragma unroll
                for (int kg = 0; kg < 4; ++kg)
#pragma unroll
                    for (int i = 0; i < 4; ++i) { sc[kg][i] = (16 * kg + i) <= hic[cg] - 64 * cb - 4 * rq ? sc[kg][i] : -INFINITY; mx = fmaxf(mx, sc[kg][i]); }
                if (__any(mx > 8.0f || (mx < -32.0f && mx > -INFINITY))) { mx = max_x16_x32(mx); const float lc = sum_x16_x32(l[cg]); const float dl = lc > 0.f ? fmaxf(mx, 0.f) : (mx > -INFINITY ? mx : 0.f); m[cg] += dl; l[cg] *= __builtin_amdgcn_exp2f(-dl);
#pragma unroll
                    for (int kg = 0; kg < 4; ++kg) sc[kg] = sc[kg] - dl; }
#pragma unroll
                for (int kg = 0; kg < 4; ++kg)
#pragma unroll
                    for (int i = 0; i < 4; ++i) l[cg] += __builtin_amdgcn_exp2f(sc[kg][i]);
            }
        }
        float linv[2];
#pragma unroll
        for (int cg = 0; cg < 2; ++cg) { const float lt = sum_x16_x32(l[cg]); linv[cg] = lt > 0.f ? 1.0f / lt : 0.f; }
        f32x4 oc4[4][2];
#pragma unroll
        for (int dg = 0; dg < 4; ++dg) { oc4[dg][0] = (f32x4){0.f, 0.f, 0.f, 0.f}; oc4[dg][1] = (f32x4){0.f, 0.f, 0.f, 0.f}; }
#pragma unroll 1
        for (int cb = 0; cb <= cbmax; ++cb) {
            const GAS unsigned char* kb = (const GAS unsigned char*)sd.cmp + (size_t)cb * FRAGB + lane * 16;
            bf16x8 kf[4][2], vf[2][4];
#pragma unroll
            for (int kg = 0; kg < 4; ++kg) { kf[kg][0] = *(const GAS bf16x8*)(kb + (kg * 2) * 1024); kf[kg][1] = *(const GAS bf16x8*)(kb + (kg * 2 + 1) * 1024); }
#pragma unroll
            for (int sl = 0; sl < 2; ++sl)
#pragma unroll
                for (int dg = 0; dg < 4; ++dg) vf[sl][dg] = *(const GAS bf16x8*)(kb + 8192 + (sl * 4 + dg) * 1024);
#pragma unroll
            for (int cg = 0; cg < 2; ++cg) {
                f32x4 sc[4]; const float nm = -m[cg];
#pragma unroll
                for (int kg = 0; kg < 4; ++kg) { sc[kg] = (f32x4){nm, nm, nm, nm}; sc[kg] = MFMA16(kf[kg][0], qf[cg][0], sc[kg]); sc[kg] = MFMA16(kf[kg][1], qf[cg][1], sc[kg]); }
#pragma unroll
                for (int kg = 0; kg < 4; ++kg) {
#pragma unroll
                    for (int i = 0; i < 4; ++i) sc[kg][i] = (16 * kg + i) <= hic[cg] - 64 * cb - 4 * rq ? __builtin_amdgcn_exp2f(sc[kg][i]) * linv[cg] : 0.f;
                    float e0 = sc[kg][0] + sc[kg][1], e1 = sc[kg][2] + sc[kg][3];
                    e0 = sum4(e0); e1 = sum4(e1);
                    if (head == 0) { LAS float* ip = impL + (4 * cg + tk4) * 128 + 32 * cb + 8 * kg + 2 * rq; ip[0] = e0; ip[1] = e1; }
                }
#pragma unroll
                for (int sl = 0; sl < 2; ++sl) { const bf16x8 pf = pack_p(sc[2 * sl], sc[2 * sl + 1]);
#pragma unroll
                    for (int dg = 0; dg < 4; ++dg) oc4[dg][cg] = MFMA16(vf[sl][dg], pf, oc4[dg][cg]); }
            }
        }
#pragma unroll
        for (int cg = 0; cg < 2; ++cg) { const float gt = 1.0f / (1.0f + __expf(-glg[cg][0]));
#pragma unroll
            for (int dg = 0; dg < 4; ++dg) oL[(dg * 2 + cg) * 64] = oc4[dg][cg] * gt; }
    }
    LDS_WAIT(); asm volatile("" ::: "memory");
    {
        const int tok = lane >> 3, j8 = lane & 7; float v[16];
#pragma unroll
        for (int k = 0; k < 16; ++k) { const int bb = 16 * j8 + k; const float x = impL[tok * 128 + bb]; v[k] = (bb >= 1 && bb <= cur - 2) ? x : -1.f; }
#pragma unroll
        for (int r = 0; r < 5; ++r) {
            float best = v[0]; int bi = 0;
#pragma unroll
            for (int k = 1; k < 16; ++k) if (v[k] > best) { best = v[k]; bi = k; }
            int gi = 16 * j8 + bi;
#pragma unroll
            for (int st_ = 0; st_ < 3; ++st_) { const float ov = st_ == 0 ? DPP_F(best, DPP_XOR1) : st_ == 1 ? DPP_F(best, DPP_XOR2) : DPP_F(best, DPP_HMIRROR);
                const int oi = st_ == 0 ? DPP_I(gi, DPP_XOR1) : st_ == 1 ? DPP_I(gi, DPP_XOR2) : DPP_I(gi, DPP_HMIRROR); if (ov > best || (ov == best && oi < gi)) { best = ov; gi = oi; } }
            if (j8 == 0) selL[tok * 8 + r] = best >= 0.f ? gi : -1;
            if ((gi >> 4) == j8) {
#pragma unroll
                for (int k = 0; k < 16; ++k) if ((gi & 15) == k) v[k] = -1.f; }
        }
    }
    LDS_WAIT(); asm volatile("" ::: "memory");
    {
        AttState st; att_init0h(st);
        int lo[2] = {0, 0}, hi[2] = {tcol[0], tcol[1]};
        int nprog;
        {
            int fm = 1 << 16; asm volatile("" : "+s"(fm));
            if (lane == 0) { int n = 0; prog[n++] = 0 | fm; if (cur >= 2) prog[n++] = (cur - 1) | fm; if (cur >= 1) prog[n++] = cur | fm; prog[63] = n; }
            LDS_WAIT(); asm volatile("" ::: "memory");
            int n = __builtin_amdgcn_readfirstlane(prog[63]);
#pragma unroll 1
            for (int half = 0; half < 2; ++half) { const int b = lane + 64 * half; int tm = 0;
#pragma unroll 1
                for (int tok = 0; tok < 8; ++tok)
#pragma unroll
                    for (int r = 0; r < 5; ++r) tm |= (selL[tok * 8 + r] == b) ? (1 << tok) : 0;
                const unsigned long long bal = __ballot(tm != 0); const int pre = __popcll(bal & ((1ull << lane) - 1ull));
                if (tm != 0) prog[n + pre] = b | (tm << 8);
                n += __popcll(bal); }
            if (lane == 0) { prog[n] = prog[n - 1]; prog[63] = n; }
            LDS_WAIT(); asm volatile("" ::: "memory"); nprog = __builtin_amdgcn_readfirstlane(prog[63]); }
        const rsrc_t rs = mk_rsrc(sd.slc);
        bf16x8 kf[3][2]; load_k(kf, rs, 0, lane);
#pragma unroll 1
        for (int i = 0; i < nprog; ++i) {
            const int e = __builtin_amdgcn_readfirstlane(prog[i]), en = __builtin_amdgcn_readfirstlane(prog[i + 1]);
            const int b = e & 255, tm = (e >> 8) & 255, bp = b * FRAGB, np = (en & 255) * FRAGB;
            bool on[2]; on[0] = (tm >> tk4) & 1; on[1] = (tm >> (4 + tk4)) & 1;
            if (e >> 16) { if (b == cur) att_block_h<1>(kf, rs, bp, np, qf, 64 * b, lo, hi, on, st, lane); else att_block_h<0>(kf, rs, bp, np, qf, 64 * b, lo, hi, on, st, lane); }
            else att_block_h<2>(kf, rs, bp, np, qf, 64 * b, lo, hi, on, st, lane);
        }
#pragma unroll
        for (int cg = 0; cg < 2; ++cg) { const float lt = sum_x16_x32(st.l[cg]), f = (1.0f / (1.0f + __expf(-glg[cg][1]))) / lt;
#pragma unroll
            for (int dg = 0; dg < 4; ++dg) oL[(dg * 2 + cg) * 64] = oL[(dg * 2 + cg) * 64] + st.o[dg][cg] * f; }
    }
    asm volatile("" ::: "memory");
    {
        AttState st; att_init0h(st);
        int lo[2] = {tcol[0] - 512, tcol[1] - 512}, hi[2] = {tcol[0], tcol[1]}; bool on[2] = {true, true};
        int b0 = cur - 8; if (b0 < sd.win_blk0) b0 = sd.win_blk0;
        const rsrc_t rs = mk_rsrc(sd.win);
        bf16x8 kf[3][2]; load_k(kf, rs, (b0 - sd.win_blk0) * FRAGB, lane);
#pragma unroll 1
        for (int b = b0; b <= cur; ++b) { const int bn = b < cur ? b + 1 : b; const bool edge = b == cur || b == cur - 8;
            if (edge) att_block_h<1>(kf, rs, (b - sd.win_blk0) * FRAGB, (bn - sd.win_blk0) * FRAGB, qf, 64 * b, lo, hi, on, st, lane);
            else att_block_h<0>(kf, rs, (b - sd.win_blk0) * FRAGB, (bn - sd.win_blk0) * FRAGB, qf, 64 * b, lo, hi, on, st, lane); }
#pragma unroll
        for (int cg = 0; cg < 2; ++cg) { const float lt = sum_x16_x32(st.l[cg]), f = (1.0f / (1.0f + __expf(-glg[cg][2]))) / lt;
            int l3 = lane; asm volatile("" : "+v"(l3)); const unsigned ooff = (unsigned)(qrow + 4 * cg + ((l3 & 15) >> 2)) * (unsigned)A1LD + (unsigned)((g * 4 + (l3 & 3)) * 64 + 4 * (l3 >> 4)); GAS bf16* op = (GAS bf16*)O + ooff;
#pragma unroll
            for (int dg = 0; dg < 4; ++dg) { const f32x4 ov = oL[(dg * 2 + cg) * 64] + st.o[dg][cg] * f; v2u w; w.x = pk2(ov[0], ov[1]); w.y = pk2(ov[2], ov[3]); *(GAS v2u*)(op + 16 * dg) = w; } }
    }
    LDS_WAIT(); asm volatile("" ::: "memory");
}
__device__ __forceinline__ void attn_sample_part(Frame& F, int j) {
    unsigned char* ws = AWS; const bf16* QG = (const bf16*)(ws + WS_QG); const float* qn = AIN(17) + j * 64;
    LAS unsigned* ctr2 = (LAS unsigned*)(F.lds + LDSCTL_OFF + 128) + 2 + j; unsigned si = 0; const int l0 = lane_id();
    if (l0 == 0) si = __hip_atomic_fetch_add(ctr2, 1u, __ATOMIC_RELAXED, __HIP_MEMORY_SCOPE_WORKGROUP);
    const int sidx = __builtin_amdgcn_readfirstlane(si);
    if (sidx < 2) { const int t = F.vcu * 2 + sidx, seq = t >> 2; SeqDesc sd;
        sd.qrow0 = MP + seq * 8; sd.P = PAST; sd.win_blk0 = 24; sd.ncb = 1;
        sd.slc = ws + WS_SLCS + (size_t)t * 33 * FRAGB; sd.win = ws + WS_WINS + (size_t)t * 9 * FRAGB; sd.cmp = ws + WS_CMPS + (size_t)t * FRAGB;
        sd.cnt = nullptr; sd.list = nullptr; sd.parto = nullptr; sd.partml = nullptr;
        attn_full_task(QG, qn, (bf16*)(ws + WS_ACT1), sd, t & 3, F.lds + F.wave * WLDS_BYTES, lane_id());
#if defined(PROBE_SAMP2)
        attn_full_task(QG, qn, (bf16*)(ws + WS_ACT1), sd, t & 3, F.lds + F.wave * WLDS_BYTES, lane_id());
#endif
    }
}
__device__ __forceinline__ void glds16(const void* gsrc, unsigned lds_dst) { unsigned keep;
    asm volatile("s_mov_b32 %0, m0\n\ts_mov_b32 m0, %2\n\ts_nop 0\n\tglobal_load_lds_dwordx4 %1, off\n\ts_mov_b32 m0, %0" : "=&s"(keep) : "v"(gsrc), "s"(lds_dst) : "memory"); }
__device__ __forceinline__ bf16x8 lfrag(const LAS unsigned char* buf, int k, int lane) { return *(const LAS bf16x8*)(buf + k * 1024 + lane * 16); }
template <int MODE>
__device__ __forceinline__ void att_block_lds(const LAS unsigned char* buf, const bf16x8 (&qf)[2][2], int pos0, const int (&lo)[2], const int (&hi)[2], AttState& st, int lane) {
    const int rq = lane >> 4; constexpr float THR = 8.0f;
    typedef float f32x2v __attribute__((ext_vector_type(2)));
    f32x4 s[2][4];
    {
        bf16x8 kf[4][2];
#pragma unroll
        for (int kg = 0; kg < 4; ++kg) { kf[kg][0] = lfrag(buf, kg * 2, lane); kf[kg][1] = lfrag(buf, kg * 2 + 1, lane); }
        if (__all(st.m[0] == 0.f && st.m[1] == 0.f)) {
#pragma unroll
            for (int cg = 0; cg < 2; ++cg)
#pragma unroll
                for (int kg = 0; kg < 4; ++kg) { s[cg][kg] = MFMA16(kf[kg][0], qf[cg][0], ((f32x4){0.f, 0.f, 0.f, 0.f})); s[cg][kg] = MFMA16(kf[kg][1], qf[cg][1], s[cg][kg]); }
        } else {
#pragma unroll
            for (int cg = 0; cg < 2; ++cg) { const float nm = -st.m[cg];
#pragma unroll
                for (int kg = 0; kg < 4; ++kg) { s[cg][kg] = (f32x4){nm, nm, nm, nm}; s[cg][kg] = MFMA16(kf[kg][0], qf[cg][0], s[cg][kg]); s[cg][kg] = MFMA16(kf[kg][1], qf[cg][1], s[cg][kg]); } }
        }
    }
    bf16x8 vf[2][4];
#pragma unroll
    for (int sl = 0; sl < 2; ++sl)
#pragma unroll
        for (int dg = 0; dg < 4; ++dg) vf[sl][dg] = lfrag(buf, 8 + sl * 4 + dg, lane);
#pragma unroll
    for (int cg = 0; cg < 2; ++cg) {
        const int rb = (MODE == 2 ? lo[cg] : hi[cg]) - pos0 - 4 * rq;
        const bool has = MODE == 0 ? true : MODE == 1 ? rb >= 0 : rb <= 51;
        float ls;
        {
            f32x2v a2 = (f32x2v){0.f, 0.f};
#pragma unroll
            for (int kg = 0; kg < 4; ++kg) { f32x4 pv;
#pragma unroll
                for (int i = 0; i < 4; ++i) { pv[i] = __builtin_amdgcn_exp2f(s[cg][kg][i]);
                    if (MODE == 1) pv[i] = (16 * kg + i) <= rb ? pv[i] : 0.f;
                    if (MODE == 2) pv[i] = (16 * kg + i) >= rb ? pv[i] : 0.f; }
                a2 += (f32x2v){pv[0], pv[1]}; a2 += (f32x2v){pv[2], pv[3]}; s[cg][kg] = pv; }
            ls = a2.x + a2.y;
        }
#if defined(PROBE_RARE)
        if (__any(ls >= 0.f)) {
#else
        if (__any(!(ls <= 4096.0f) || (has && ls < 0x1p-30f))) {
#endif
            const float nm = -st.m[cg];
#pragma unroll
            for (int kg = 0; kg < 4; ++kg) { const bf16x8 k0 = lfrag(buf, kg * 2, lane), k1 = lfrag(buf, kg * 2 + 1, lane); s[cg][kg] = (f32x4){nm, nm, nm, nm}; s[cg][kg] = MFMA16(k0, qf[cg][0], s[cg][kg]); s[cg][kg] = MFMA16(k1, qf[cg][1], s[cg][kg]); }
            if (MODE != 0) {
#pragma unroll
                for (int kg = 0; kg < 4; ++kg)
#pragma unroll
                    for (int i = 0; i < 4; ++i) { const bool ok = MODE == 1 ? (16 * kg + i) <= rb : (16 * kg + i) >= rb; s[cg][kg][i] = ok ? s[cg][kg][i] : -INFINITY; } }
            float mx = fmaxf(fmaxf(s[cg][0][0], s[cg][0][1]), fmaxf(s[cg][0][2], s[cg][0][3]));
#pragma unroll
            for (int kg = 1; kg < 4; ++kg) mx = fmaxf(fmaxf(mx, fmaxf(s[cg][kg][0], s[cg][kg][1])), fmaxf(s[cg][kg][2], s[cg][kg][3]));
            if (__any(mx > THR || (mx < -32.0f && mx > -INFINITY))) {
                mx = max_x16_x32(mx); const float lc = sum_x16_x32(st.l[cg]); const float dl = lc > 0.f ? fmaxf(mx, 0.f) : (mx > -INFINITY ? mx : 0.f), alpha = __builtin_amdgcn_exp2f(-dl); st.m[cg] += dl; st.l[cg] *= alpha;
#pragma unroll
                for (int kg = 0; kg < 4; ++kg) s[cg][kg] = s[cg][kg] - dl;
#pragma unroll
                for (int dg = 0; dg < 4; ++dg) st.o[dg][cg] = st.o[dg][cg] * alpha;
            }
            ls = 0.f;
#pragma unroll
            for (int kg = 0; kg < 4; ++kg)
#pragma unroll
                for (int i = 0; i < 4; ++i) { const float p = __builtin_amdgcn_exp2f(s[cg][kg][i]); s[cg][kg][i] = p; ls += p; }
        }
        st.l[cg] += ls;
#pragma unroll
        for (int sl = 0; sl < 2; ++sl) { const bf16x8 pf = pack_p(s[cg][2 * sl], s[cg][2 * sl + 1]);
#pragma unroll
            for (int dg = 0; dg < 4; ++dg) st.o[dg][cg] = MFMA16(vf[sl][dg], pf, st.o[dg][cg]); }
    }
}
__device__ __forceinline__ void att_init0(AttState& st) {
#pragma unroll
    for (int cg = 0; cg < 2; ++cg) { st.m[cg] = 0.f; st.l[cg] = 0.f;
#pragma unroll
        for (int dg = 0; dg < 4; ++dg) st.o[dg][cg] = (f32x4){0.f, 0.f, 0.f, 0.f}; }
}

__device__ __forceinline__ void attn_tile_phase(Frame& F, int j) {
    unsigned char* ws = AWS; const bf16* QG = (const bf16*)(ws + WS_QG); bf16* O = (bf16*)(ws + WS_ACT1); const float* qn = AIN(17) + j * 64;
    const int w = F.wave, bg = F.vcu >> 5, c5 = F.vcu & 31, b = bg >> 2, g = bg & 3;
    const unsigned char* cmpb = ws + WS_CMPP + (size_t)bg * 4 * FRAGB; const unsigned char* slcb = ws + WS_SLCP + (size_t)bg * 128 * FRAGB; const unsigned char* winb = ws + WS_WINP + (size_t)bg * 128 * FRAGB;
    unsigned* cnt = (unsigned*)F.ctl + CW_CNT + (j * 1024 + bg * 128) * CNT_PAD; GAS unsigned* list = (GAS unsigned*)(ws + WS_LIST) + (size_t)bg * 128 * 8192;
    GAS bf16* parto = (GAS bf16*)(ws + WS_PARTO); GAS float* partml = (GAS float*)(ws + WS_PARTML);
    const LAS unsigned char* ring = F.lds; const unsigned lds0 = (unsigned)(unsigned long long)(const LAS void*)F.lds;
    LAS unsigned char* wl = F.lds + 65536 + w * 8448; LAS float* impL = (LAS float*)wl; LAS int* selL = (LAS int*)(wl + 4096);
    int pend_b = -1; unsigned pend_idx = 0u, pend_val = 0u;
#pragma unroll 1
    for (int tile = 0; tile < 4; ++tile) {
        const int lane = lane_id(), col16 = lane & 15, rq = lane >> 4, head = col16 & 3, tk4 = col16 >> 2;
        const int cur = tile == 0 ? c5 : tile == 1 ? 63 - c5 : tile == 2 ? 64 + c5 : 127 - c5;
        const int oc = 8 * cur + w, t0 = 8 * oc, qrow = b * SEQ + t0;
        const int n1 = ((2 * cur + 1) >> 6) + 1, nf = cur >= 2 ? 3 : cur + 1, wb0 = cur > 8 ? cur - 8 : 0, nw = cur - wb0 + 1, nsteps = 2 * n1 + nf + nw;
#define STEP_PTR(s_) ((s_) < 2 * n1 ? cmpb + (size_t)((s_) < n1 ? (s_) : (s_) - n1) * FRAGB : (s_) < 2 * n1 + nf ? slcb + (size_t)((s_) == 2 * n1 ? 0 : ((s_) == 2 * n1 + nf - 1 ? cur : cur - 1)) * FRAGB : winb + (size_t)(wb0 + (s_) - 2 * n1 - nf) * FRAGB)
#define ISSUE(s_) do { const unsigned char* gp_ = STEP_PTR(s_) + (size_t)(2 * w) * 1024 + lane * 16; const unsigned ld_ = lds0 + (unsigned)(((s_) & 3) * 16384 + 2 * w * 1024); glds16(gp_, ld_); glds16(gp_ + 1024, ld_ + 1024); } while (0)
        bf16x8 qf[2][2]; int tcol[2];
        v4u qr[2][2];
#pragma unroll
        for (int cg = 0; cg < 2; ++cg) { tcol[cg] = t0 + 4 * cg + tk4; load_q_raw(QG, qrow + 4 * cg + tk4, g * 4 + head, rq, qr[cg][0], qr[cg][1]); }
        float gl[2][3];
#pragma unroll
        for (int cg = 0; cg < 2; ++cg) { const GAS bf16* gp = (const GAS bf16*)QG + (size_t)(qrow + 4 * cg + tk4) * QGLD + 1024 + (g * 4 + head) * 3;
#pragma unroll
            for (int br = 0; br < 3; ++br) gl[cg][br] = bf2f(gp[br]); }
#pragma unroll
        for (int cg = 0; cg < 2; ++cg) norm_q(qr[cg][0], qr[cg][1], qn, rq, qf[cg]);
        asm volatile("s_waitcnt vmcnt(0) lgkmcnt(0)\n\ts_barrier" ::: "memory");
        if (pend_b >= 0) list[(size_t)pend_b * 8192 + pend_idx] = pend_val;
        ISSUE(0); if (1 < nsteps) ISSUE(1); if (2 < nsteps) ISSUE(2);
        int hic[2]; hic[0] = ((tcol[0] + 1) >> 5) - 1; hic[1] = ((tcol[1] + 1) >> 5) - 1;
        float m[2] = {0.f, 0.f}, l[2] = {0.f, 0.f}, linv[2] = {0.f, 0.f};
        const int hmin = ((t0 + 1) >> 5) - 1;
        bool atom_out = false;
        LAS v2u* oLp = (LAS v2u*)(wl + 4352) + lane;
#if defined(PROBE_V0)
#define STEP_HEAD(s_) do { asm volatile("s_waitcnt vmcnt(0)\n\ts_barrier" ::: "memory"); if ((s_) + 3 < nsteps) ISSUE((s_) + 3); } while (0)
#else
#define STEP_HEAD(s_) do { if ((s_) + 2 < nsteps) asm volatile("s_waitcnt vmcnt(4)\n\ts_barrier" ::: "memory"); \
            else if ((s_) + 1 < nsteps) asm volatile("s_waitcnt vmcnt(2)\n\ts_barrier" ::: "memory"); \
            else if (atom_out) asm volatile("s_waitcnt vmcnt(1)\n\ts_barrier" ::: "memory"); else asm volatile("s_waitcnt vmcnt(0)\n\ts_barrier" ::: "memory"); \
            if ((s_) + 3 < nsteps) ISSUE((s_) + 3); } while (0)
#endif
#if defined(PROBE_SK)
        { for (int s2 = 0; s2 < nsteps; ++s2) { STEP_HEAD(s2); }
          asm volatile("s_waitcnt vmcnt(0) lgkmcnt(0)\n\ts_barrier" ::: "memory"); ISSUE(0); if (1 < nsteps) ISSUE(1); if (2 < nsteps) ISSUE(2); }
#endif
        int s = 0;
#pragma unroll 1
        for (; s < n1; ++s) {
            STEP_HEAD(s); const LAS unsigned char* buf = ring + (s & 3) * 16384;
            const int cb = s; bf16x8 kf[4][2];
#pragma unroll
            for (int kg = 0; kg < 4; ++kg) { kf[kg][0] = lfrag(buf, kg * 2, lane); kf[kg][1] = lfrag(buf, kg * 2 + 1, lane); }
            const bool full = 64 * cb + 63 <= hmin;
            const bool mz = __all(m[0] == 0.f && m[1] == 0.f);
#pragma unroll
            for (int cg = 0; cg < 2; ++cg) {
                typedef float f32x2v __attribute__((ext_vector_type(2)));
                f32x4 sc[4]; const float nm = -m[cg];
                if (mz) {
#pragma unroll
                    for (int kg = 0; kg < 4; ++kg) { sc[kg] = MFMA16(kf[kg][0], qf[cg][0], ((f32x4){0.f, 0.f, 0.f, 0.f})); sc[kg] = MFMA16(kf[kg][1], qf[cg][1], sc[kg]); }
                } else {
#pragma unroll
                    for (int kg = 0; kg < 4; ++kg) { sc[kg] = (f32x4){nm, nm, nm, nm}; sc[kg] = MFMA16(kf[kg][0], qf[cg][0], sc[kg]); sc[kg] = MFMA16(kf[kg][1], qf[cg][1], sc[kg]); } }
                const int rb = hic[cg] - 64 * cb - 4 * rq; const bool has = full || rb >= 0;
                f32x2v a2 = (f32x2v){0.f, 0.f};
                if (full) {
#pragma unroll
                    for (int kg = 0; kg < 4; ++kg) { f32x4 pv;
#pragma unroll
                        for (int i = 0; i < 4; ++i) pv[i] = __builtin_amdgcn_exp2f(sc[kg][i]);
                        a2 += (f32x2v){pv[0], pv[1]}; a2 += (f32x2v){pv[2], pv[3]}; }
                } else {
#pragma unroll
                    for (int kg = 0; kg < 4; ++kg) { f32x4 pv;
#pragma unroll
                        for (int i = 0; i < 4; ++i) { pv[i] = __builtin_amdgcn_exp2f(sc[kg][i]); pv[i] = (16 * kg + i) <= rb ? pv[i] : 0.f; }
                        a2 += (f32x2v){pv[0], pv[1]}; a2 += (f32x2v){pv[2], pv[3]}; } }
                float ls = a2.x + a2.y;
#if defined(PROBE_RARE)
                if (__any(ls >= 0.f)) {
#else
                if (__any(!(ls <= 4096.0f) || (has && ls < 0x1p-30f))) {
#endif
#pragma unroll
                    for (int kg = 0; kg < 4; ++kg) { sc[kg] = (f32x4){nm, nm, nm, nm}; sc[kg] = MFMA16(kf[kg][0], qf[cg][0], sc[kg]); sc[kg] = MFMA16(kf[kg][1], qf[cg][1], sc[kg]); }
#pragma unroll
                    for (int kg = 0; kg < 4; ++kg)
#pragma unroll
                        for (int i = 0; i < 4; ++i) sc[kg][i] = (16 * kg + i) <= rb ? sc[kg][i] : -INFINITY;
                    float mx = fmaxf(fmaxf(sc[0][0], sc[0][1]), fmaxf(sc[0][2], sc[0][3]));
#pragma unroll
                    for (int kg = 1; kg < 4; ++kg) mx = fmaxf(fmaxf(mx, fmaxf(sc[kg][0], sc[kg][1])), fmaxf(sc[kg][2], sc[kg][3]));
                    if (__any(mx > 8.0f || (mx < -32.0f && mx > -INFINITY))) { mx = max_x16_x32(mx); const float lc = sum_x16_x32(l[cg]); const float dl = lc > 0.f ? fmaxf(mx, 0.f) : (mx > -INFINITY ? mx : 0.f); m[cg] += dl; l[cg] *= __builtin_amdgcn_exp2f(-dl);
#pragma unroll
                        for (int kg = 0; kg < 4; ++kg) sc[kg] = sc[kg] - dl; }
                    ls = 0.f;
#pragma unroll
                    for (int kg = 0; kg < 4; ++kg)
#pragma unroll
                        for (int i = 0; i < 4; ++i) ls += __builtin_amdgcn_exp2f(sc[kg][i]);
                }
                l[cg] += ls;
            }
        }
#pragma unroll
        for (int cg = 0; cg < 2; ++cg) { float lt = l[cg]; lt = sum_x16_x32(lt); linv[cg] = lt > 0.f ? 1.0f / lt : 0.f; }
        {
            f32x4 outv[4][2];
#pragma unroll
            for (int dg = 0; dg < 4; ++dg) { outv[dg][0] = (f32x4){0.f, 0.f, 0.f, 0.f}; outv[dg][1] = (f32x4){0.f, 0.f, 0.f, 0.f}; }
#pragma unroll 1
            for (; s < 2 * n1; ++s) {
                STEP_HEAD(s); const LAS unsigned char* buf = ring + (s & 3) * 16384;
                const int cb = s - n1; bf16x8 kf[4][2], vf[2][4];
                const bool mz2 = __all(m[0] == 0.f && m[1] == 0.f);
#pragma unroll
                for (int kg = 0; kg < 4; ++kg) { kf[kg][0] = lfrag(buf, kg * 2, lane); kf[kg][1] = lfrag(buf, kg * 2 + 1, lane); }
#pragma unroll
                for (int sl = 0; sl < 2; ++sl)
#pragma unroll
                    for (int dg = 0; dg < 4; ++dg) vf[sl][dg] = lfrag(buf, 8 + sl * 4 + dg, lane);
#pragma unroll
                for (int cg = 0; cg < 2; ++cg) {
                    f32x4 sc[4];
#pragma unroll
                    for (int kg = 0; kg < 4; ++kg) { const float nm = -m[cg];
                        if (mz2) sc[kg] = MFMA16(kf[kg][0], qf[cg][0], ((f32x4){0.f, 0.f, 0.f, 0.f})); else { sc[kg] = (f32x4){nm, nm, nm, nm}; sc[kg] = MFMA16(kf[kg][0], qf[cg][0], sc[kg]); }
                        sc[kg] = MFMA16(kf[kg][1], qf[cg][1], sc[kg]); }
                    if (64 * cb + 63 > hmin) {
#pragma unroll
                        for (int kg = 0; kg < 4; ++kg)
#pragma unroll
                            for (int i = 0; i < 4; ++i) sc[kg][i] = (16 * kg + i) <= hic[cg] - 64 * cb - 4 * rq ? sc[kg][i] : -INFINITY; }
#pragma unroll
                    for (int kg = 0; kg < 4; ++kg) {
#pragma unroll
                        for (int i = 0; i < 4; ++i) sc[kg][i] = __builtin_amdgcn_exp2f(sc[kg][i]) * linv[cg];
                        float e0 = sc[kg][0] + sc[kg][1], e1 = sc[kg][2] + sc[kg][3];
                        e0 = sum4(e0); e1 = sum4(e1);
                        if (head == 0) { LAS float* ip = impL + (4 * cg + tk4) * 128 + 32 * cb + 8 * kg + 2 * rq; ip[0] = e0; ip[1] = e1; }
                    }
#pragma unroll
                    for (int sl = 0; sl < 2; ++sl) { const bf16x8 pf = pack_p(sc[2 * sl], sc[2 * sl + 1]);
#pragma unroll
                        for (int dg = 0; dg < 4; ++dg) outv[dg][cg] = MFMA16(vf[sl][dg], pf, outv[dg][cg]); }
                }
            }
#pragma unroll
            for (int cg = 0; cg < 2; ++cg) { const float gt = 1.0f / (1.0f + __expf(-gl[cg][0]));
#pragma unroll
                for (int dg = 0; dg < 4; ++dg) { const f32x4 ov = outv[dg][cg] * gt; v2u wv; wv.x = pk2(ov[0], ov[1]); wv.y = pk2(ov[2], ov[3]); oLp[(dg * 2 + cg) * 64] = wv; } }
        }
        LDS_WAIT(); asm volatile("" ::: "memory");
#if defined(PROBE_TK)
        for (int rep_ = 0; rep_ < 3; ++rep_)
#endif
        {
            const int tok = lane >> 3, j8 = lane & 7; float v[16];
#pragma unroll
            for (int k = 0; k < 16; ++k) { const int bb = 16 * j8 + k; const float x = impL[tok * 128 + bb]; v[k] = (bb >= 1 && bb <= cur - 2) ? x : -1.f; }
#pragma unroll
            for (int r = 0; r < 5; ++r) {
                float best = v[0]; int bi = 0;
#pragma unroll
                for (int k = 1; k < 16; ++k) if (v[k] > best) { best = v[k]; bi = k; }
                int gi = 16 * j8 + bi;
#pragma unroll
                for (int st_ = 0; st_ < 3; ++st_) { const float ov = st_ == 0 ? DPP_F(best, DPP_XOR1) : st_ == 1 ? DPP_F(best, DPP_XOR2) : DPP_F(best, DPP_HMIRROR);
                    const int oi = st_ == 0 ? DPP_I(gi, DPP_XOR1) : st_ == 1 ? DPP_I(gi, DPP_XOR2) : DPP_I(gi, DPP_HMIRROR); if (ov > best || (ov == best && oi < gi)) { best = ov; gi = oi; } }
                if (j8 == 0) selL[tok * 8 + r] = best >= 0.f ? gi : -1;
                if ((gi >> 4) == j8) {
#pragma unroll
                    for (int k = 0; k < 16; ++k) if ((gi & 15) == k) v[k] = -1.f; }
            }
        }
        LDS_WAIT(); asm volatile("" ::: "memory");
        int ent_b = -1; unsigned ent_idx = 0u, ent_val = 0u;
        if (lane < 40) { const int tok = lane / 5, r = lane - tok * 5, bb = selL[tok * 8 + r]; const size_t row = (size_t)(qrow + tok);
            if (bb >= 0) { ent_b = bb; ent_val = (unsigned)(t0 + tok) | ((unsigned)r << 16); }
            else {
#pragma unroll
                for (int h = 0; h < 4; ++h) { GAS float* mlp = partml + ((row * 6 + r) * 16 + g * 4 + h) * 2; mlp[0] = -1e30f; mlp[1] = 0.f; } } }
        {
            AttState st; att_init0(st);
            int lo[2] = {0, 0}, hi[2] = {tcol[0], tcol[1]};
            const int sw = 2 * n1 + nf;
            const int sa = nsteps - 3 > 2 * n1 ? nsteps - 3 : 2 * n1;
            const bool anyv = __any(ent_b >= 0);
#pragma unroll 1
            for (; s < nsteps; ++s) {
                if (s == sw) {
#pragma unroll
                    for (int cg = 0; cg < 2; ++cg) { float lt = st.l[cg]; lt = sum_x16_x32(lt); const size_t pi = ((size_t)(qrow + 4 * cg + tk4) * 6 + 5) * 16 + g * 4 + head;
                        if (rq == 0) { GAS float* mlp = partml + pi * 2; mlp[0] = st.m[cg]; mlp[1] = lt; }
#pragma unroll
                        for (int dg = 0; dg < 4; ++dg) { v2u wv; wv.x = pk2(st.o[dg][cg][0], st.o[dg][cg][1]); wv.y = pk2(st.o[dg][cg][2], st.o[dg][cg][3]); stg_put(wl, cg * 16 + col16, dg, rq, wv); } }
                    LDS_WAIT(); asm volatile("" ::: "memory");
                    { const int c_ = lane >> 1, tk_ = 4 * (c_ >> 4) + ((c_ & 15) >> 2), hd_ = c_ & 3; GAS bf16* pp = parto + ((((size_t)(qrow + tk_) * 6 + 5) * 16 + g * 4 + hd_) * 64) + (lane & 1) * 32;
#pragma unroll
                      for (int k = 0; k < 4; ++k) *(GAS v4u*)(pp + 8 * k) = stg_get(wl, lane, k); }
                    LDS_WAIT(); asm volatile("" ::: "memory");
                    att_init0(st); lo[0] = tcol[0] - 512; lo[1] = tcol[1] - 512;
                }
                STEP_HEAD(s); const LAS unsigned char* buf = ring + (s & 3) * 16384;
                if (s == sa && anyv) { if (ent_b >= 0) ent_idx = atomicAdd(cnt + ent_b * CNT_PAD, 1u); atom_out = true; }
                int blk, mode;
                if (s < sw) { const int fs = s - 2 * n1; blk = fs == 0 ? 0 : (fs == nf - 1 ? cur : cur - 1); mode = (blk == cur || blk == 0) ? 1 : 0; }
                else { blk = wb0 + (s - sw); mode = blk == cur ? 1 : (cur >= 8 && blk == wb0) ? 2 : 0; }
                if (mode == 1) att_block_lds<1>(buf, qf, 64 * blk, lo, hi, st, lane); else if (mode == 2) att_block_lds<2>(buf, qf, 64 * blk, lo, hi, st, lane); else att_block_lds<0>(buf, qf, 64 * blk, lo, hi, st, lane);
            }
            v2u ow[2][4];
#pragma unroll
            for (int cg = 0; cg < 2; ++cg) { float lt = st.l[cg]; lt = sum_x16_x32(lt); const float f = (1.0f / (1.0f + __expf(-gl[cg][2]))) / lt;
#pragma unroll
                for (int dg = 0; dg < 4; ++dg) { const v2u pv = oLp[(dg * 2 + cg) * 64]; const f32x4 ov = (f32x4){bflo(pv.x), bfhi(pv.x), bflo(pv.y), bfhi(pv.y)} + st.o[dg][cg] * f;
                    ow[cg][dg].x = pk2(ov[0], ov[1]); ow[cg][dg].y = pk2(ov[2], ov[3]); } }
            LDS_WAIT(); asm volatile("" ::: "memory");
#pragma unroll
            for (int cg = 0; cg < 2; ++cg)
#pragma unroll
                for (int dg = 0; dg < 4; ++dg) stg_put(wl, cg * 16 + col16, dg, rq, ow[cg][dg]);
            LDS_WAIT(); asm volatile("" ::: "memory");
            { const int c_ = lane >> 1, tk_ = 4 * (c_ >> 4) + ((c_ & 15) >> 2), hd_ = c_ & 3; GAS bf16* op = (GAS bf16*)O + (size_t)(qrow + tk_) * A1LD + (g * 4 + hd_) * 64 + (lane & 1) * 32;
#pragma unroll
              for (int k = 0; k < 4; ++k) *(GAS v4u*)(op + 8 * k) = stg_get(wl, lane, k); }
            LDS_WAIT(); asm volatile("" ::: "memory");
        }
        pend_b = ent_b; pend_idx = ent_idx; pend_val = ent_val;
#undef STEP_HEAD
#undef STEP_PTR
#undef ISSUE
    }
    if (pend_b >= 0) list[(size_t)pend_b * 8192 + pend_idx] = pend_val;
    asm volatile("s_waitcnt vmcnt(0) lgkmcnt(0)\n\ts_barrier" ::: "memory");
}
#ifndef MK_FUSED
#define MK_FUSED 1
#endif
constexpr int NPHASE = 26;
#ifndef MK_STREAMK
#define MK_STREAMK 0
#endif
#if MK_STREAMK
#define ORDER_T pg8::StreamOrder
#define ORDER_INIT(M_, N_, K_, G_, v_, slab_, fl_, tmo_, ep_) S.init(M_, N_, K_, G_, v_, slab_, fl_, tmo_, ep_)
#else
#define ORDER_T pg8::StaticOrder
#define ORDER_INIT(M_, N_, K_, G_, v_, slab_, fl_, tmo_, ep_) S.init(M_, N_, G_, (int)blockIdx.x, K_)
#endif
__global__ void __launch_bounds__(NWAVES * 64, 2) yoco_fwd(Args args) {
    extern __shared__ __attribute__((aligned(16))) unsigned char lds[];
    Frame F;
    F.lds = (LAS unsigned char*)lds;
    F.MISC = (volatile LAS unsigned*)(F.lds + MISC_OFF);
    const int tid0 = threadIdx.x; F.wave = __builtin_amdgcn_readfirstlane(tid0 >> 6);
    { const int bx = blockIdx.x; F.vcu = (bx % 8) * (GRID / 8) + bx / 8; }

    if (tid0 < 25) { const unsigned long long* ka = (const unsigned long long*)__builtin_amdgcn_kernarg_segment_ptr();
        *(LAS unsigned long long*)(F.lds + ARGS_OFF + 8 * tid0) = ka[tid0]; }
    if (tid0 < 128) ((LAS unsigned*)(F.lds + LDSCTL_OFF))[tid0] = 0u;
    __syncthreads();
    F.ctl = (gu32*)(AWS + WS_CTL);
    XcdBarrier bar; bar.bar = (unsigned*)(F.ctl + CW_BAR); bar.x = 0; bar.st = nullptr;
    if (MK_FUSED) bar = xcd_barrier_post((unsigned*)(F.ctl + CW_BAR), F.MISC + 8);
#if MK_FUSED
    constexpr int lo = 0, hi = NPHASE;
#else
    const int lo = args.ph_lo, hi = args.ph_hi;
#endif
#if MK_FUSED && !defined(MK_PHMASK)
#define IN(k) ((k) < NPHASE)
#else
#ifndef MK_PHMASK
#define MK_PHMASK 0x3ffffff
#endif
#define IN(k) (((MK_PHMASK >> ((k) < NPHASE ? (k) : 0)) & 1) && lo <= (k) && (k) < hi)
#endif
#ifndef PROBE_REP
#define PROBE_REP -1
#endif
#define NREP(k) ((k) == PROBE_REP ? 2 : 1)
#define NREP_S(k) ((k) + 100 == PROBE_REP ? 4 : 1)
#define SEAM(k) do { if (IN(k) && IN((k) + 1)) { XcdBarrier b2_ = bar; asm volatile("" : "+s"(b2_.bar), "+s"(b2_.x)); xcd_barrier(b2_); } } while (0)
#define PHASE_PTRS unsigned char* ws = AWS; float* Y = AOUT; \
    bf16* XB = (bf16*)(ws + WS_XB); float* SSQ0 = (float*)(ws + WS_SSQ); float* SSQ1 = SSQ0 + (size_t)M * 32; \
    bf16* ACT1 = (bf16*)(ws + WS_ACT1); bf16* BIG16 = (bf16*)(ws + WS_BIG); bf16* QGB = (bf16*)(ws + WS_QG); \
    (void)XB; (void)SSQ0; (void)SSQ1; (void)ACT1; (void)BIG16; (void)QGB; (void)Y;
    typedef pg8::EpiScaleBf16<0> EpiS0; typedef pg8::EpiScaleBf16<1> EpiS1;

    if (IN(0)) { for (int rep = 0; rep < NREP(0); ++rep) { p0_prologue(F); __syncthreads(); } } SEAM(0);

    for (int l = 0; l < 2; ++l) {
        const int pb = 1 + 5 * l;
        if (IN(pb)) { PHASE_PTRS const int EPOCH = 2 * (pb) + 1;
            pg8::Gemm g{XB, (const bf16*)(ws + WS_WIN) + (size_t)l * 3072 * WLD1, MP, 3072, D, XBLD, WLD1}; ORDER_T S; ORDER_INIT(MP, 3072, D, F.G, F.vcu, (float*)(ws + WS_SLAB + (size_t)(EPOCH & 1) * 64 * MiB), (unsigned*)F.ctl + CW_SLABF, (unsigned*)F.ctl + CW_TMO, (unsigned)(EPOCH));
            pg8::PreRstd<ORDER_T> PR{(LAS float*)(F.lds + RING_BYTES), SSQ0, &S, F.wave}; EpiS0 E{BIG16, BCXLD, (const LAS float*)(F.lds + RING_BYTES)};
            for (int rep = 0; rep < NREP(pb); ++rep) pg8::gemm_phase<EpiS0, ORDER_T, true, true, pg8::NoSide, pg8::PreRstd<ORDER_T>>(F.lds, g, S, E, F.wave, pg8::NoSide(), PR);
            { pg8::SEpiScaleBf16 SE{BIG16, BCXLD, SSQ0, 0}; pg8::sgemm_phase(F.lds, g.A, g.lda, g.Bt, g.ldb, D, 3072, MP, MS, SE, F.wave, F.vcu, F.G); }
        } SEAM(pb);
        if (IN(pb + 1)) { for (int rep = 0; rep < NREP(pb + 1); ++rep) conv_phase(F, l); } SEAM(pb + 1);
        if (IN(pb + 2)) { PHASE_PTRS const int EPOCH = 2 * (pb + 2) + 1;
            pg8::Gemm g{ACT1, (const bf16*)(ws + WS_WOUT) + (size_t)l * D * WLD1, MP, D, D, A1LD, WLD1}; ORDER_T S; ORDER_INIT(MP, D, D, F.G, F.vcu, (float*)(ws + WS_SLAB + (size_t)(EPOCH & 1) * 64 * MiB), (unsigned*)F.ctl + CW_SLABF, (unsigned*)F.ctl + CW_TMO, (unsigned)(EPOCH));
            pg8::EpiRes E{l == 0 ? AIN(0) : nullptr, l == 0 ? AIN(1) : nullptr, XB, nullptr, SSQ1};
            pg8::gemm_phase<pg8::EpiRes, ORDER_T, true, true>(F.lds, g, S, E, F.wave);
            { pg8::SEpiRes SE{l == 0 ? AIN(1) - (size_t)MP * D : nullptr, XB, nullptr, SSQ1}; pg8::sgemm_phase(F.lds, g.A, g.lda, g.Bt, g.ldb, D, D, MP, MS, SE, F.wave, F.vcu, F.G); }
        } SEAM(pb + 2);
        if (IN(pb + 3)) { PHASE_PTRS const int EPOCH = 2 * (pb + 3) + 1;
            pg8::Gemm g{XB, (const bf16*)(ws + WS_WUP) + (size_t)l * FF * WLD1, MP, FF, D, XBLD, WLD1}; ORDER_T S; ORDER_INIT(MP, FF, D, F.G, F.vcu, (float*)(ws + WS_SLAB + (size_t)(EPOCH & 1) * 64 * MiB), (unsigned*)F.ctl + CW_SLABF, (unsigned*)F.ctl + CW_TMO, (unsigned)(EPOCH));
            pg8::PreRstd<ORDER_T> PR{(LAS float*)(F.lds + RING_BYTES), SSQ1, &S, F.wave}; EpiS1 E{BIG16, HLD, (const LAS float*)(F.lds + RING_BYTES)};
            for (int rep = 0; rep < NREP(pb + 3); ++rep) pg8::gemm_phase<EpiS1, ORDER_T, true, true, pg8::NoSide, pg8::PreRstd<ORDER_T>>(F.lds, g, S, E, F.wave, pg8::NoSide(), PR);
            { pg8::SEpiScaleBf16 SE{BIG16, HLD, SSQ1, 1}; for (int rep = 0; rep < NREP_S(pb + 3); ++rep) pg8::sgemm_phase(F.lds, g.A, g.lda, g.Bt, g.ldb, D, FF, MP, MS, SE, F.wave, F.vcu, F.G); }
        } SEAM(pb + 3);
        if (IN(pb + 4)) { PHASE_PTRS const int EPOCH = 2 * (pb + 4) + 1;
            pg8::Gemm g{BIG16, (const bf16*)(ws + WS_WDN) + (size_t)l * D * WLD4, MP, D, FF, HLD, WLD4}; ORDER_T S; ORDER_INIT(MP, D, FF, F.G, F.vcu, (float*)(ws + WS_SLAB + (size_t)(EPOCH & 1) * 64 * MiB), (unsigned*)F.ctl + CW_SLABF, (unsigned*)F.ctl + CW_TMO, (unsigned)(EPOCH));
            pg8::EpiRes E{nullptr, nullptr, XB, nullptr, SSQ0};
            pg8::gemm_phase<pg8::EpiRes, ORDER_T, true, true>(F.lds, g, S, E, F.wave);
            { pg8::SEpiRes SE{nullptr, XB, nullptr, SSQ0}; pg8::sgemm_phase(F.lds, g.A, g.lda, g.Bt, g.ldb, FF, D, MP, MS, SE, F.wave, F.vcu, F.G); }
        } SEAM(pb + 4);
    }
    if (IN(11)) { PHASE_PTRS
        const int sv = (int)blockIdx.x >= 128 ? (int)blockIdx.x - 128 : (1 << 28), sG = 128;
        { const int EPOCH = 23; pg8::Gemm g{XB, (const bf16*)(ws + WS_WKV), MP, 1536, D, XBLD, WLD1}; ORDER_T S; ORDER_INIT(MP, 1536, D, F.G, F.vcu, (float*)(ws + WS_SLAB + (size_t)(EPOCH & 1) * 64 * MiB), (unsigned*)F.ctl + CW_SLABF, (unsigned*)F.ctl + CW_TMO, (unsigned)(EPOCH));
          pg8::PreRstd<ORDER_T> PR{(LAS float*)(F.lds + RING_BYTES), SSQ0, &S, F.wave}; pg8::EpiScaleF32 E{(float*)(ws + WS_BIG), KVRLD, (const LAS float*)(F.lds + RING_BYTES)};
          pg8::gemm_phase<pg8::EpiScaleF32, ORDER_T, true, true, pg8::NoSide, pg8::PreRstd<ORDER_T>>(F.lds, g, S, E, F.wave, pg8::NoSide(), PR);
          pg8::SEpiScaleF32 SE{(float*)(ws + WS_BIG), KVRLD, SSQ0}; pg8::sgemm_phase(F.lds, g.A, g.lda, g.Bt, g.ldb, D, 1536, MP, MS, SE, F.wave, sv, sG); }
        { const int EPOCH = 24; pg8::Gemm g{XB, (const bf16*)(ws + WS_WQG), MP, D, D, XBLD, WLD1}; ORDER_T S; ORDER_INIT(MP, D, D, F.G, F.vcu, (float*)(ws + WS_SLAB + (size_t)(EPOCH & 1) * 64 * MiB), (unsigned*)F.ctl + CW_SLABF, (unsigned*)F.ctl + CW_TMO, (unsigned)(EPOCH));
          pg8::PreRstd<ORDER_T> PR{(LAS float*)(F.lds + RING_BYTES), SSQ0, &S, F.wave}; EpiS0 E{QGB, QGLD, (const LAS float*)(F.lds + RING_BYTES)};
          pg8::gemm_phase<EpiS0, ORDER_T, true, true, pg8::NoSide, pg8::PreRstd<ORDER_T>>(F.lds, g, S, E, F.wave, pg8::NoSide(), PR);
          pg8::SEpiScaleBf16 SE{QGB, QGLD, SSQ0, 0}; pg8::sgemm_phase(F.lds, g.A, g.lda, g.Bt, g.ldb, D, D, MP, MS, SE, F.wave, sv, sG);
          pg8::SEpiScaleBf16 SG{QGB + 1024, QGLD, SSQ0, 0}; pg8::sgemm_phase(F.lds, g.A, g.lda, g.Bt + (size_t)1024 * WLD1, g.ldb, D, 64, 0, M, SG, F.wave, sv, sG); }
    } SEAM(11);
    if (IN(12)) { for (int rep = 0; rep < NREP(12); ++rep) kvfin_phase(F); } SEAM(12);
    for (int j = 0; j < 2; ++j) {
        const int pb = 13 + 7 * j;
        if (j == 1) {
            if (IN(19)) { PHASE_PTRS const int EPOCH = 2 * (19) + 1; pg8::Gemm g{XB, (const bf16*)(ws + WS_WQG) + (size_t)NQG * WLD1, MP, D, D, XBLD, WLD1}; ORDER_T S; ORDER_INIT(MP, D, D, F.G, F.vcu, (float*)(ws + WS_SLAB + (size_t)(EPOCH & 1) * 64 * MiB), (unsigned*)F.ctl + CW_SLABF, (unsigned*)F.ctl + CW_TMO, (unsigned)(EPOCH));
                pg8::PreRstd<ORDER_T> PR{(LAS float*)(F.lds + RING_BYTES), SSQ0, &S, F.wave}; EpiS0 E{QGB, QGLD, (const LAS float*)(F.lds + RING_BYTES)};
                pg8::gemm_phase<EpiS0, ORDER_T, true, true, pg8::NoSide, pg8::PreRstd<ORDER_T>>(F.lds, g, S, E, F.wave, pg8::NoSide(), PR);
                pg8::SEpiScaleBf16 SE{QGB, QGLD, SSQ0, 0}; pg8::sgemm_phase(F.lds, g.A, g.lda, g.Bt, g.ldb, D, D, MP, MS, SE, F.wave, F.vcu, F.G);
          pg8::SEpiScaleBf16 SG{QGB + 1024, QGLD, SSQ0, 0}; pg8::sgemm_phase(F.lds, g.A, g.lda, g.Bt + (size_t)1024 * WLD1, g.ldb, D, 64, 0, M, SG, F.wave, F.vcu, F.G); }
            SEAM(19);
        }
        const int pa = pb;
        if (IN(pa)) {
#if defined(PROBE_A1)
            attn_tile_phase(F, j);
            { XcdBarrier b2_ = bar; asm volatile("" : "+s"(b2_.bar), "+s"(b2_.x)); xcd_barrier(b2_); }
            { const int t_ = (int)blockIdx.x * 512 + F.wave * 64 + lane_id(); if (t_ < 1024) ((unsigned*)F.ctl + CW_CNT + j * 1024 * CNT_PAD)[t_ * CNT_PAD] = 0u; }
            { XcdBarrier b2_ = bar; asm volatile("" : "+s"(b2_.bar), "+s"(b2_.x)); xcd_barrier(b2_); }
#endif
            attn_tile_phase(F, j); } SEAM(pa);
        if (IN(pa + 1)) {
#if defined(PROBE_A2)
#if PROBE_A2 == 2
            attn_sparse_phase(F, j);
#else
            attn_sample_part(F, j); attn_sparse_phase(F, j);
#endif
            { XcdBarrier b2_ = bar; asm volatile("" : "+s"(b2_.bar), "+s"(b2_.x)); xcd_barrier(b2_); }
            { const int t_ = F.wave * 64 + lane_id(); if (blockIdx.x == 0 && t_ < 8) ((unsigned*)F.ctl + CW_DQ)[64 * (8 * j + t_)] = 0u; if (t_ == 0) ((LAS unsigned*)(F.lds + LDSCTL_OFF + 128))[2 + j] = 0u; }
            { XcdBarrier b2_ = bar; asm volatile("" : "+s"(b2_.bar), "+s"(b2_.x)); xcd_barrier(b2_); }
#endif
            attn_sample_part(F, j); attn_sparse_phase(F, j); } SEAM(pa + 1);
        if (IN(pa + 2)) {
#if defined(PROBE_ATT) && PROBE_ATT == 2
            attn_combine_phase(F, j, true);
#endif
            attn_combine_phase(F, j); } SEAM(pa + 2);
        const int l = 2 + j;
        if (IN(pa + 3)) { PHASE_PTRS const int EPOCH = 2 * (pa + 3) + 1;
            pg8::Gemm g{ACT1, (const bf16*)(ws + WS_WO) + (size_t)j * D * WLD1, MP, D, D, A1LD, WLD1}; ORDER_T S; ORDER_INIT(MP, D, D, F.G, F.vcu, (float*)(ws + WS_SLAB + (size_t)(EPOCH & 1) * 64 * MiB), (unsigned*)F.ctl + CW_SLABF, (unsigned*)F.ctl + CW_TMO, (unsigned)(EPOCH));
            pg8::EpiRes E{nullptr, nullptr, XB, nullptr, SSQ1};
            pg8::gemm_phase<pg8::EpiRes, ORDER_T, true, true>(F.lds, g, S, E, F.wave);
            { pg8::SEpiRes SE{nullptr, XB, nullptr, SSQ1}; pg8::sgemm_phase(F.lds, g.A, g.lda, g.Bt, g.ldb, D, D, MP, MS, SE, F.wave, F.vcu, F.G); }
        } SEAM(pa + 3);
        if (IN(pa + 4)) { PHASE_PTRS const int EPOCH = 2 * (pa + 4) + 1;
            pg8::Gemm g{XB, (const bf16*)(ws + WS_WUP) + (size_t)l * FF * WLD1, MP, FF, D, XBLD, WLD1}; ORDER_T S; ORDER_INIT(MP, FF, D, F.G, F.vcu, (float*)(ws + WS_SLAB + (size_t)(EPOCH & 1) * 64 * MiB), (unsigned*)F.ctl + CW_SLABF, (unsigned*)F.ctl + CW_TMO, (unsigned)(EPOCH));
            pg8::PreRstd<ORDER_T> PR{(LAS float*)(F.lds + RING_BYTES), SSQ1, &S, F.wave}; EpiS1 E{BIG16, HLD, (const LAS float*)(F.lds + RING_BYTES)};
            pg8::gemm_phase<EpiS1, ORDER_T, true, true, pg8::NoSide, pg8::PreRstd<ORDER_T>>(F.lds, g, S, E, F.wave, pg8::NoSide(), PR);
            { pg8::SEpiScaleBf16 SE{BIG16, HLD, SSQ1, 1}; pg8::sgemm_phase(F.lds, g.A, g.lda, g.Bt, g.ldb, D, FF, MP, MS, SE, F.wave, F.vcu, F.G); }
        } SEAM(pa + 4);
        if (IN(pa + 5)) { PHASE_PTRS const int EPOCH = 2 * (pa + 5) + 1;
            pg8::Gemm g{BIG16, (const bf16*)(ws + WS_WDN) + (size_t)l * D * WLD4, MP, D, FF, HLD, WLD4}; ORDER_T S; ORDER_INIT(MP, D, FF, F.G, F.vcu, (float*)(ws + WS_SLAB + (size_t)(EPOCH & 1) * 64 * MiB), (unsigned*)F.ctl + CW_SLABF, (unsigned*)F.ctl + CW_TMO, (unsigned)(EPOCH));
            pg8::EpiRes E{nullptr, nullptr, XB, j == 1 ? Y : nullptr, SSQ0};
            pg8::gemm_phase<pg8::EpiRes, ORDER_T, true, true>(F.lds, g, S, E, F.wave);
            { pg8::SEpiRes SE{nullptr, XB, j == 1 ? Y : nullptr, SSQ0}; pg8::sgemm_phase(F.lds, g.A, g.lda, g.Bt, g.ldb, FF, D, MP, MS, SE, F.wave, F.vcu, F.G); }
        } SEAM(pa + 5);
    }
#if defined(PROBE_BARS)
    for (int pbi = 0; pbi < PROBE_BARS; ++pbi) { XcdBarrier b2_ = bar; asm volatile("" : "+s"(b2_.bar), "+s"(b2_.x)); xcd_barrier(b2_); }
#endif
#undef IN
#undef SEAM
}

extern "C" void kernel_launch(void* const* d_in, const int* in_sizes, int n_in, void* d_out, int out_size, void* d_ws, size_t ws_size, hipStream_t stream) {
    static int grid = 0;
    if (grid == 0) {
        if (n_in != 22 || out_size != (int)O_END || ws_size < WS_END) { fprintf(stderr, "kernel_launch: unexpected shapes (n_in %d, out %d, ws %zu)\n", n_in, out_size, ws_size); grid = -1; return; }
        int dev = 0, cus = 0, per_cu = 0;
        if (hipGetDevice(&dev) != hipSuccess || hipDeviceGetAttribute(&cus, hipDeviceAttributeMultiprocessorCount, dev) != hipSuccess) { grid = -1; return; }
        if (hipFuncSetAttribute((const void*)yoco_fwd, hipFuncAttributeMaxDynamicSharedMemorySize, LDS_BYTES) != hipSuccess) { fprintf(stderr, "kernel_launch: hipFuncSetAttribute failed\n"); grid = -1; return; }
        if (hipOccupancyMaxActiveBlocksPerMultiprocessor(&per_cu, (const void*)yoco_fwd, NWAVES * 64, LDS_BYTES) != hipSuccess || per_cu < 1) fprintf(stderr, "kernel_launch: occupancy query reports %d blocks per CU\n", per_cu);
        (void)hipGetLastError();
        if (cus < GRID) { fprintf(stderr, "kernel_launch: needs %d CUs, device has %d\n", GRID, cus); grid = -1; return; }
        grid = GRID;
    }
    if (grid < 0) return;
    (void)hipMemsetAsync((char*)d_ws + WS_CTL, 0, CTL_ZERO_BYTES, stream);
    Args a{};
    for (int i = 0; i < 22; ++i) a.in[i] = (const float*)d_in[i];
    a.page_table = (const int*)d_in[6];
    a.out = (float*)d_out; a.ws = (unsigned char*)d_ws;
#if MK_FUSED
    a.ph_lo = 0; a.ph_hi = NPHASE;
    hipLaunchKernelGGL(yoco_fwd, dim3(grid), dim3(NWAVES * 64), LDS_BYTES, stream, a);
#else
    for (int p = 0; p < NPHASE; ++p) { a.ph_lo = p; a.ph_hi = p + 1; hipLaunchKernelGGL(yoco_fwd, dim3(grid), dim3(NWAVES * 64), LDS_BYTES, stream, a); }
#endif
}
```

Before: 3.173 ms.

## Pair GEMM tiles sharing A, widen epilogue stores, merge attention mask modes

The small-GEMM phase now handles two column tiles per workgroup pass when the tile order allows it. Each A chunk is loaded once and reused for both B tiles, and the K-split reduction is shared across the two tiles. The epilogues switch to a permuted column layout so each lane writes 16-byte vectors instead of 8-byte ones. Attention masking modes 1 and 2 are folded into one template with a runtime direction flag, which cuts code size but adds index arithmetic. WGM becomes a compile-time macro. The risks are extra registers and LDS for the doubled ring, and correctness depending on the matching PERM layout in the main GEMM.

```diff
diff --git a/kernel.hip b/kernel.hip
--- a/kernel.hip
+++ b/kernel.hip
@@ -8,7 +8,10 @@
 typedef short bf16x8 __attribute__((ext_vector_type(8)));
 typedef float f32x4 __attribute__((ext_vector_type(4)));
 typedef unsigned u32x4 __attribute__((ext_vector_type(4)));
-constexpr int BM = 256, BK = 64, HALF = 128, HTB = HALF * BK * 2  , STAGE_BYTES = 8 * HTB, NXCD = 8, WGM = 8;
+#if !defined(PG8_WGM)
+#define PG8_WGM 8
+#endif
+constexpr int BM = 256, BK = 64, HALF = 128, HTB = HALF * BK * 2  , STAGE_BYTES = 8 * HTB, NXCD = 8, WGM = PG8_WGM;
 
 __host__ __device__ __forceinline__ int lds_byte(int r, int c) { const int st = (r >> 4) * 2 + (c >> 5), rr = r & 15, cc = c & 31, ob = rr * 64 + cc * 2; return st * 1024 + (ob ^ (((ob >> 9) & 1) << 5)); }
 __host__ __device__ __forceinline__ void stage_rc(int b, int& R, int& C) { const int st = b / 1024, sb = b % 1024, swz = sb ^ (((sb >> 9) & 1) << 5); R = (st >> 1) * 16 + swz / 64; C = (st & 1) * 32 + (swz % 64) / 2; }
@@ -92,10 +95,10 @@
     }
 };
 struct EpiScaleF32 {
-    static constexpr bool PERM = false, AFTER_DRAIN = false;
+    static constexpr bool PERM = true, AFTER_DRAIN = false;
     float* O; int ldc; const PG8_LAS float* rl;
     __device__ __forceinline__ void operator()(const f32x4 (&acc)[2][2][4][2], const Unit& u, int wr, int wc, int fr, int fq) const {
-        const int row0 = u.pm * BM + wr * 64 + fr, col0 = u.pn * BM + wc * 32 + 4 * fq;
+        const int row0 = u.pm * BM + wr * 64 + fr, col0 = u.pn * BM + wc * 32 + 8 * fq;
         const PG8_LAS float* rp = rl + u.ri * 256 + wr * 64 + fr;
 #pragma unroll
         for (int ai = 0; ai < 2; ++ai)
@@ -104,15 +107,14 @@
 #pragma unroll
                 for (int bj = 0; bj < 2; ++bj)
 #pragma unroll
-                    for (int n = 0; n < 2; ++n) *(PG8_GAS f32x4*)(rowp + bj * HALF + n * 16) = acc[ai][bj][m][n] * r; }
+                    for (int n = 0; n < 2; ++n) *(PG8_GAS f32x4*)(rowp + bj * HALF + n * 4) = acc[ai][bj][m][n] * r; }
     }
 };
 struct EpiRes {
-    static constexpr bool PERM = false, AFTER_DRAIN = false;
+    static constexpr bool PERM = true, AFTER_DRAIN = false;
     const float* base32_p; const float* base32_s; bf16_t* xb; float* out32; float* ssq_out;
     __device__ __forceinline__ void operator()(const f32x4 (&acc)[2][2][4][2], const Unit& u, int wr, int wc, int fr, int fq) const {
-        typedef unsigned u32x2v __attribute__((ext_vector_type(2)));
-        const int row0 = u.pm * BM + wr * 64 + fr, col0 = u.pn * BM + wc * 32 + 4 * fq;
+        const int row0 = u.pm * BM + wr * 64 + fr, col0 = u.pn * BM + wc * 32 + 8 * fq;
 #pragma unroll
         for (int ai = 0; ai < 2; ++ai)
             {
@@ -123,26 +125,23 @@
 #pragma unroll
                         for (int bj = 0; bj < 2; ++bj)
 #pragma unroll
-                            for (int n = 0; n < 2; ++n) rv[q][bj][n] = *(const PG8_GAS f32x4*)(b + bj * HALF + n * 16);
+                            for (int n = 0; n < 2; ++n) rv[q][bj][n] = *(const PG8_GAS f32x4*)(b + bj * HALF + n * 4);
                     } else { const PG8_GAS bf16_t* b = (const PG8_GAS bf16_t*)xb + (size_t)row * XBLD + col0;
 #pragma unroll
-                        for (int bj = 0; bj < 2; ++bj)
-#pragma unroll
-                            for (int n = 0; n < 2; ++n) { const u32x2v w = *(const PG8_GAS u32x2v*)(b + bj * HALF + n * 16);
-                                rv[q][bj][n] = (f32x4){__uint_as_float(w.x << 16), __uint_as_float(w.x & 0xffff0000u), __uint_as_float(w.y << 16), __uint_as_float(w.y & 0xffff0000u)}; } } }
+                        for (int bj = 0; bj < 2; ++bj) { const u32x4 w = *(const PG8_GAS u32x4*)(b + bj * HALF);
+                            rv[q][bj][0] = (f32x4){__uint_as_float(w.x << 16), __uint_as_float(w.x & 0xffff0000u), __uint_as_float(w.y << 16), __uint_as_float(w.y & 0xffff0000u)};
+                            rv[q][bj][1] = (f32x4){__uint_as_float(w.z << 16), __uint_as_float(w.z & 0xffff0000u), __uint_as_float(w.w << 16), __uint_as_float(w.w & 0xffff0000u)}; } } }
 #pragma unroll
                 for (int q = 0; q < 4; ++q) { const int m = q, row = row0 + ai * HALF + m * 16;
                     PG8_GAS bf16_t* xo = (PG8_GAS bf16_t*)xb + (size_t)row * XBLD + col0;
 #pragma unroll
-                    for (int bj = 0; bj < 2; ++bj) { float ss = 0.f;
-#pragma unroll
-                        for (int n = 0; n < 2; ++n) { const f32x4 x = rv[q][bj][n] + acc[ai][bj][m][n];
-                            if (out32) *(PG8_GAS f32x4*)((PG8_GAS float*)out32 + (size_t)row * 1024 + col0 + bj * HALF + n * 16) = x;
-                            else { ss += (x[0] * x[0] + x[1] * x[1]) + (x[2] * x[2] + x[3] * x[3]);
-                                u32x2v w; w.x = cvt_pk_bf16(x[0], x[1]); w.y = cvt_pk_bf16(x[2], x[3]); *(PG8_GAS u32x2v*)(xo + bj * HALF + n * 16) = w; } }
-                        if (!out32) { ss = pg8_sum4rows(ss);
+                    for (int bj = 0; bj < 2; ++bj) { const f32x4 x0 = rv[q][bj][0] + acc[ai][bj][m][0], x1 = rv[q][bj][1] + acc[ai][bj][m][1];
+                        if (out32) { PG8_GAS f32x4* o = (PG8_GAS f32x4*)((PG8_GAS float*)out32 + (size_t)row * 1024 + col0 + bj * HALF); o[0] = x0; o[1] = x1; }
+                        else { float ss = ((x0[0] * x0[0] + x0[1] * x0[1]) + (x0[2] * x0[2] + x0[3] * x0[3])) + ((x1[0] * x1[0] + x1[1] * x1[1]) + (x1[2] * x1[2] + x1[3] * x1[3]));
+                            u32x4 w; w.x = cvt_pk_bf16(x0[0], x0[1]); w.y = cvt_pk_bf16(x0[2], x0[3]); w.z = cvt_pk_bf16(x1[0], x1[1]); w.w = cvt_pk_bf16(x1[2], x1[3]); *(PG8_GAS u32x4*)(xo + bj * HALF) = w;
+                            ss = pg8_sum4rows(ss);
                             if (fq == 0) ((PG8_GAS float*)ssq_out)[(size_t)row * 32 + u.pn * 8 + bj * 4 + wc] = ss; } } }
-                asm volatile("" ::: "memory"); }
+                }
     }
 };
 struct StreamOrder {
@@ -210,16 +209,16 @@
 };
 struct SEpiScaleBf16 { bf16_t* O; int ldc; const float* ssq; int act;
     __device__ __forceinline__ void operator()(const f32x4 (&acc)[2][2], int row0, int col0, int lane) const {
-        typedef unsigned u32x2v __attribute__((ext_vector_type(2)));
         float rs[2]; rstd_rows<2>(ssq, row0 + (lane & 15), lane >> 4, rs);
 #pragma unroll
-        for (int mi = 0; mi < 2; ++mi) { const int row = row0 + 16 * mi + (lane & 15);
+        for (int mi = 0; mi < 2; ++mi) { const int row = row0 + 16 * mi + (lane & 15); u32x4 w;
 #pragma unroll
             for (int ni = 0; ni < 2; ++ni) { f32x4 v = acc[mi][ni] * rs[mi];
                 if (act) {
 #pragma unroll
                     for (int e = 0; e < 4; ++e) { const float a = fmaxf(v[e], 0.f); v[e] = a * a; } }
-                u32x2v w; w.x = cvt_pk_bf16(v[0], v[1]); w.y = cvt_pk_bf16(v[2], v[3]); *(PG8_GAS u32x2v*)((PG8_GAS bf16_t*)O + (size_t)row * ldc + col0 + 16 * ni + 4 * (lane >> 4)) = w; } }
+                if (ni == 0) { w.x = cvt_pk_bf16(v[0], v[1]); w.y = cvt_pk_bf16(v[2], v[3]); } else { w.z = cvt_pk_bf16(v[0], v[1]); w.w = cvt_pk_bf16(v[2], v[3]); } }
+            *(PG8_GAS u32x4*)((PG8_GAS bf16_t*)O + (size_t)row * ldc + col0 + 8 * (lane >> 4)) = w; }
     }
 };
 struct SEpiScaleF32 { float* O; int ldc; const float* ssq;
@@ -228,95 +227,128 @@
 #pragma unroll
         for (int mi = 0; mi < 2; ++mi) { const int row = row0 + 16 * mi + (lane & 15);
 #pragma unroll
-            for (int ni = 0; ni < 2; ++ni) *(PG8_GAS f32x4*)((PG8_GAS float*)O + (size_t)row * ldc + col0 + 16 * ni + 4 * (lane >> 4)) = acc[mi][ni] * rs[mi]; }
+            for (int ni = 0; ni < 2; ++ni) *(PG8_GAS f32x4*)((PG8_GAS float*)O + (size_t)row * ldc + col0 + 8 * (lane >> 4) + 4 * ni) = acc[mi][ni] * rs[mi]; }
     }
 };
 struct SEpiRes { const float* base32; bf16_t* xb; float* out32; float* ssq_out;
     __device__ __forceinline__ void operator()(const f32x4 (&acc)[2][2], int row0, int col0, int lane) const {
-        typedef unsigned u32x2v __attribute__((ext_vector_type(2)));
-        f32x4 rv[2][2];
+        f32x4 rv[2][2]; const int colq = col0 + 8 * (lane >> 4);
+#pragma unroll
+        for (int mi = 0; mi < 2; ++mi) { const int row = row0 + 16 * mi + (lane & 15);
+            if (base32) { rv[mi][0] = *(const PG8_GAS f32x4*)((const PG8_GAS float*)base32 + (size_t)row * 1024 + colq); rv[mi][1] = *(const PG8_GAS f32x4*)((const PG8_GAS float*)base32 + (size_t)row * 1024 + colq + 4); }
+            else { const u32x4 w = *(const PG8_GAS u32x4*)((const PG8_GAS bf16_t*)xb + (size_t)row * XBLD + colq);
+                rv[mi][0] = (f32x4){__uint_as_float(w.x << 16), __uint_as_float(w.x & 0xffff0000u), __uint_as_float(w.y << 16), __uint_as_float(w.y & 0xffff0000u)};
+                rv[mi][1] = (f32x4){__uint_as_float(w.z << 16), __uint_as_float(w.z & 0xffff0000u), __uint_as_float(w.w << 16), __uint_as_float(w.w & 0xffff0000u)}; } }
+#pragma unroll
+        for (int mi = 0; mi < 2; ++mi) { const int row = row0 + 16 * mi + (lane & 15);
+            const f32x4 x0 = rv[mi][0] + acc[mi][0], x1 = rv[mi][1] + acc[mi][1];
+            if (out32) { PG8_GAS f32x4* o = (PG8_GAS f32x4*)((PG8_GAS float*)out32 + (size_t)row * 1024 + colq); o[0] = x0; o[1] = x1; }
+            else { float ss = ((x0[0] * x0[0] + x0[1] * x0[1]) + (x0[2] * x0[2] + x0[3] * x0[3])) + ((x1[0] * x1[0] + x1[1] * x1[1]) + (x1[2] * x1[2] + x1[3] * x1[3]));
+                u32x4 w; w.x = cvt_pk_bf16(x0[0], x0[1]); w.y = cvt_pk_bf16(x0[2], x0[3]); w.z = cvt_pk_bf16(x1[0], x1[1]); w.w = cvt_pk_bf16(x1[2], x1[3]);
+                *(PG8_GAS u32x4*)((PG8_GAS bf16_t*)xb + (size_t)row * XBLD + colq) = w;
+                ss = pg8_sum4rows(ss);
+                if ((lane >> 4) == 0) ((PG8_GAS float*)ssq_out)[(size_t)row * 32 + (col0 >> 5)] = ss; } }
+    }
+};
+template <class Epi, int NT>
+__device__ __forceinline__ void sgemm_tiles(PG8_LAS unsigned char* lds, const bf16_t* A, int lda, const bf16_t* Bt, int ldb, int nch, int trow, const int (&tcol)[2], const Epi& E, int wave_id, int lane) {
+    const int tid = wave_id * 64 + lane;
+    const int wr = wave_id & 1, wc = (wave_id >> 1) & 1, wk = wave_id >> 2, m16 = lane & 15, kq = lane >> 4;
+    constexpr int PITCH = 272, MATB = 64 * PITCH, BUFB = (1 + NT) * MATB;
+    PG8_LAS f32x4* red = (PG8_LAS f32x4*)(lds + 2 * BUFB) + (wave_id & 3) * (256 * NT) + lane;
+    const int lr = tid >> 4, lc = tid & 15;
+    const unsigned wofs = (unsigned)(lr * PITCH + lc * 16);
+    const unsigned aofs = (unsigned)((32 * wr + m16) * PITCH + wk * 128 + kq * 16), bofs = (unsigned)(MATB + (32 * wc + m16) * PITCH + wk * 128 + kq * 16);
+    const PG8_GAS bf16_t* ag = (const PG8_GAS bf16_t*)A + (size_t)(trow + lr) * lda + lc * 8;
+    const PG8_GAS bf16_t* bg[NT];
+#pragma unroll
+    for (int nt = 0; nt < NT; ++nt) bg[nt] = (const PG8_GAS bf16_t*)Bt + (size_t)(tcol[nt] + perm32(lr)) * ldb + lc * 8;
+    const size_t r32a = (size_t)32 * lda, r32b = (size_t)32 * ldb;
+    f32x4 acc[NT][2][2];
+#pragma unroll
+    for (int nt = 0; nt < NT; ++nt)
 #pragma unroll
         for (int mi = 0; mi < 2; ++mi)
 #pragma unroll
-            for (int ni = 0; ni < 2; ++ni) { const int row = row0 + 16 * mi + (lane & 15), col = col0 + 16 * ni + 4 * (lane >> 4);
-                if (base32) rv[mi][ni] = *(const PG8_GAS f32x4*)((const PG8_GAS float*)base32 + (size_t)row * 1024 + col);
-                else { const u32x2v w = *(const PG8_GAS u32x2v*)((const PG8_GAS bf16_t*)xb + (size_t)row * XBLD + col);
-                    rv[mi][ni] = (f32x4){__uint_as_float(w.x << 16), __uint_as_float(w.x & 0xffff0000u), __uint_as_float(w.y << 16), __uint_as_float(w.y & 0xffff0000u)}; } }
-#pragma unroll
-        for (int mi = 0; mi < 2; ++mi) { const int row = row0 + 16 * mi + (lane & 15); float ss = 0.f;
-#pragma unroll
-            for (int ni = 0; ni < 2; ++ni) { const int col = col0 + 16 * ni + 4 * (lane >> 4);
-                const f32x4 x = rv[mi][ni] + acc[mi][ni];
-                if (out32) *(PG8_GAS f32x4*)((PG8_GAS float*)out32 + (size_t)row * 1024 + col) = x;
-                else { ss += (x[0] * x[0] + x[1] * x[1]) + (x[2] * x[2] + x[3] * x[3]);
-                    u32x2v w; w.x = cvt_pk_bf16(x[0], x[1]); w.y = cvt_pk_bf16(x[2], x[3]); *(PG8_GAS u32x2v*)((PG8_GAS bf16_t*)xb + (size_t)row * XBLD + col) = w; } }
-            if (!out32) { ss = pg8_sum4rows(ss);
-                if ((lane >> 4) == 0) ((PG8_GAS float*)ssq_out)[(size_t)row * 32 + (col0 >> 5)] = ss; } }
-    }
-};
+            for (int ni = 0; ni < 2; ++ni) acc[nt][mi][ni] = (f32x4){0.f, 0.f, 0.f, 0.f};
+    u32x4 ring[4][2 + 2 * NT];
+#define SG_ISSUE(slot, c) do { ring[slot][0] = *(const PG8_GAS u32x4*)(ag + (c) * 128); ring[slot][1] = *(const PG8_GAS u32x4*)(ag + r32a + (c) * 128); \
+        _Pragma("unroll") for (int nt_ = 0; nt_ < NT; ++nt_) { ring[slot][2 + 2 * nt_] = *(const PG8_GAS u32x4*)(bg[nt_] + (c) * 128); ring[slot][3 + 2 * nt_] = *(const PG8_GAS u32x4*)(bg[nt_] + r32b + (c) * 128); } } while (0)
+    SG_ISSUE(0, 0); SG_ISSUE(1, 1); SG_ISSUE(2, 2);
+#pragma unroll 1
+    for (int c0 = 0; c0 < nch; c0 += 4) {
+#pragma unroll
+        for (int j = 0; j < 4; ++j) { const int c = c0 + j;
+            if (c + 3 < nch) SG_ISSUE((j + 3) & 3, c + 3);
+            PG8_LAS unsigned char* buf = lds + (j & 1) * BUFB;
+            *(PG8_LAS u32x4*)(buf + wofs) = ring[j][0]; *(PG8_LAS u32x4*)(buf + wofs + 32 * PITCH) = ring[j][1];
+#pragma unroll
+            for (int nt = 0; nt < NT; ++nt) { *(PG8_LAS u32x4*)(buf + (1 + nt) * MATB + wofs) = ring[j][2 + 2 * nt]; *(PG8_LAS u32x4*)(buf + (1 + nt) * MATB + wofs + 32 * PITCH) = ring[j][3 + 2 * nt]; }
+            __syncthreads();
+            bf16x8 af[2][2];
+#pragma unroll
+            for (int ks = 0; ks < 2; ++ks)
+#pragma unroll
+                for (int h = 0; h < 2; ++h) af[ks][h] = *(const PG8_LAS bf16x8*)(buf + aofs + h * 16 * PITCH + ks * 64);
+#pragma unroll
+            for (int nt = 0; nt < NT; ++nt) { bf16x8 bf[2][2];
+#pragma unroll
+                for (int ks = 0; ks < 2; ++ks)
+#pragma unroll
+                    for (int h = 0; h < 2; ++h) bf[ks][h] = *(const PG8_LAS bf16x8*)(buf + nt * MATB + bofs + h * 16 * PITCH + ks * 64);
+#pragma unroll
+                for (int ks = 0; ks < 2; ++ks)
+#pragma unroll
+                    for (int mi = 0; mi < 2; ++mi)
+#pragma unroll
+                        for (int ni = 0; ni < 2; ++ni) acc[nt][mi][ni] = __builtin_amdgcn_mfma_f32_16x16x32_bf16(bf[ks][ni], af[ks][mi], acc[nt][mi][ni], 0, 0, 0); }
+        }
+    }
+#undef SG_ISSUE
+    if constexpr (NT == 2) {
+        const int give = wk == 0 ? 1 : 0, keep = 1 - give;
+        PG8_LAS f32x4* rq = (PG8_LAS f32x4*)(lds + 2 * BUFB) + ((wave_id & 3) * 2 + give) * 256 + lane;
+        PG8_LAS f32x4* rk = (PG8_LAS f32x4*)(lds + 2 * BUFB) + ((wave_id & 3) * 2 + keep) * 256 + lane;
+#pragma unroll
+        for (int mi = 0; mi < 2; ++mi)
+#pragma unroll
+            for (int ni = 0; ni < 2; ++ni) rq[(mi * 2 + ni) * 64] = give == 1 ? acc[1][mi][ni] : acc[0][mi][ni];
+        __syncthreads();
+        f32x4 fin[2][2];
+#pragma unroll
+        for (int mi = 0; mi < 2; ++mi)
+#pragma unroll
+            for (int ni = 0; ni < 2; ++ni) fin[mi][ni] = (keep == 1 ? acc[1][mi][ni] : acc[0][mi][ni]) + rk[(mi * 2 + ni) * 64];
+        E(fin, trow + 32 * wr, tcol[keep] + 32 * wc, lane);
+        __syncthreads();
+    } else {
+        if (wk == 1) {
+#pragma unroll
+            for (int mi = 0; mi < 2; ++mi)
+#pragma unroll
+                for (int ni = 0; ni < 2; ++ni) red[(mi * 2 + ni) * 64] = acc[0][mi][ni]; }
+        __syncthreads();
+        if (wk == 0) {
+#pragma unroll
+            for (int mi = 0; mi < 2; ++mi)
+#pragma unroll
+                for (int ni = 0; ni < 2; ++ni) acc[0][mi][ni] += red[(mi * 2 + ni) * 64];
+            E(acc[0], trow + 32 * wr, tcol[0] + 32 * wc, lane); }
+        __syncthreads();
+    }
+}
 template <class Epi>
 __device__ __forceinline__ void sgemm_phase(PG8_LAS unsigned char* lds, const bf16_t* A, int lda, const bf16_t* Bt, int ldb, int K, int N, int row_base, int nrows, const Epi& E, int wave_id, int vcu, int G) {
     int lane; asm volatile("v_mbcnt_lo_u32_b32 %0, -1, 0\n\tv_mbcnt_hi_u32_b32 %0, -1, %0" : "=v"(lane));
-    const int tid = wave_id * 64 + lane;
-    const int wr = wave_id & 1, wc = (wave_id >> 1) & 1, wk = wave_id >> 2, m16 = lane & 15, kq = lane >> 4;
     const int tm = nrows / 64, ntile = tm * (N / 64), nch = K / 128;
-    constexpr int PITCH = 272, MATB = 64 * PITCH, BUFB = 2 * MATB;
-    PG8_LAS f32x4* red = (PG8_LAS f32x4*)(lds + 2 * BUFB) + (wave_id & 3) * 256 + lane;
-    const int lr = tid >> 4, lc = tid & 15;
-    const unsigned wofs = (unsigned)(lr * PITCH + lc * 16);
-    const unsigned aofs = (unsigned)((32 * wr + m16) * PITCH + wk * 128 + kq * 16), bofs = (unsigned)(MATB + (32 * wc + m16) * PITCH + wk * 128 + kq * 16);
-#pragma unroll 1
-    for (int t = vcu; t < ntile; t += G) {
-        const int rm = t % tm, cn = t / tm, trow = row_base + rm * 64, tcol = cn * 64;
-        const PG8_GAS bf16_t* ag = (const PG8_GAS bf16_t*)A + (size_t)(trow + lr) * lda + lc * 8;
-        const PG8_GAS bf16_t* bg = (const PG8_GAS bf16_t*)Bt + (size_t)(tcol + lr) * ldb + lc * 8;
-        const size_t r32a = (size_t)32 * lda, r32b = (size_t)32 * ldb;
-        f32x4 acc[2][2];
-#pragma unroll
-        for (int mi = 0; mi < 2; ++mi)
-#pragma unroll
-            for (int ni = 0; ni < 2; ++ni) acc[mi][ni] = (f32x4){0.f, 0.f, 0.f, 0.f};
-        u32x4 ring[4][4];
-#define SG_ISSUE(slot, c) do { ring[slot][0] = *(const PG8_GAS u32x4*)(ag + (c) * 128); ring[slot][1] = *(const PG8_GAS u32x4*)(ag + r32a + (c) * 128); \
-                               ring[slot][2] = *(const PG8_GAS u32x4*)(bg + (c) * 128); ring[slot][3] = *(const PG8_GAS u32x4*)(bg + r32b + (c) * 128); } while (0)
-        SG_ISSUE(0, 0); SG_ISSUE(1, 1); SG_ISSUE(2, 2);
-#pragma unroll 1
-        for (int c0 = 0; c0 < nch; c0 += 4) {
-#pragma unroll
-            for (int j = 0; j < 4; ++j) { const int c = c0 + j;
-                if (c + 3 < nch) SG_ISSUE((j + 3) & 3, c + 3);
-                PG8_LAS unsigned char* buf = lds + (j & 1) * BUFB;
-                *(PG8_LAS u32x4*)(buf + wofs) = ring[j][0]; *(PG8_LAS u32x4*)(buf + wofs + 32 * PITCH) = ring[j][1];
-                *(PG8_LAS u32x4*)(buf + MATB + wofs) = ring[j][2]; *(PG8_LAS u32x4*)(buf + MATB + wofs + 32 * PITCH) = ring[j][3];
-                __syncthreads();
-                bf16x8 af[2][2], bf[2][2];
-#pragma unroll
-                for (int ks = 0; ks < 2; ++ks)
-#pragma unroll
-                    for (int h = 0; h < 2; ++h) { af[ks][h] = *(const PG8_LAS bf16x8*)(buf + aofs + h * 16 * PITCH + ks * 64); bf[ks][h] = *(const PG8_LAS bf16x8*)(buf + bofs + h * 16 * PITCH + ks * 64); }
-#pragma unroll
-                for (int ks = 0; ks < 2; ++ks)
-#pragma unroll
-                    for (int mi = 0; mi < 2; ++mi)
-#pragma unroll
-                        for (int ni = 0; ni < 2; ++ni) acc[mi][ni] = __builtin_amdgcn_mfma_f32_16x16x32_bf16(bf[ks][ni], af[ks][mi], acc[mi][ni], 0, 0, 0);
-            }
-        }
-#undef SG_ISSUE
-        if (wk == 1) {
-#pragma unroll
-            for (int mi = 0; mi < 2; ++mi)
-#pragma unroll
-                for (int ni = 0; ni < 2; ++ni) red[(mi * 2 + ni) * 64] = acc[mi][ni]; }
-        __syncthreads();
-        if (wk == 0) {
-#pragma unroll
-            for (int mi = 0; mi < 2; ++mi)
-#pragma unroll
-                for (int ni = 0; ni < 2; ++ni) acc[mi][ni] += red[(mi * 2 + ni) * 64];
-            E(acc, trow + 32 * wr, tcol + 32 * wc, lane); }
-        __syncthreads();
-    }
+    const bool pair = (G % tm) == 0;
+    int t = vcu;
+#pragma unroll 1
+    for (; pair && t + G < ntile; t += 2 * G) { const int tc[2] = {(t / tm) * 64, ((t + G) / tm) * 64};
+        sgemm_tiles<Epi, 2>(lds, A, lda, Bt, ldb, nch, row_base + (t % tm) * 64, tc, E, wave_id, lane); }
+#pragma unroll 1
+    for (; t < ntile; t += G) { const int tc[2] = {(t / tm) * 64, 0};
+        sgemm_tiles<Epi, 1>(lds, A, lda, Bt, ldb, nch, row_base + (t % tm) * 64, tc, E, wave_id, lane); }
 }
 struct NoSide { __device__ __forceinline__ void operator()(int, int, int) const {} };
 struct NoPre { __device__ __forceinline__ void operator()() const {} };
@@ -1228,7 +1260,7 @@
     asm volatile("s_mov_b32 %0, m0\n\ts_mov_b32 m0, %2\n\ts_nop 0\n\tglobal_load_lds_dwordx4 %1, off\n\ts_mov_b32 m0, %0" : "=&s"(keep) : "v"(gsrc), "s"(lds_dst) : "memory"); }
 __device__ __forceinline__ bf16x8 lfrag(const LAS unsigned char* buf, int k, int lane) { return *(const LAS bf16x8*)(buf + k * 1024 + lane * 16); }
 template <int MODE>
-__device__ __forceinline__ void att_block_lds(const LAS unsigned char* buf, const bf16x8 (&qf)[2][2], int pos0, const int (&lo)[2], const int (&hi)[2], AttState& st, int lane) {
+__device__ __forceinline__ void att_block_lds(const LAS unsigned char* buf, const bf16x8 (&qf)[2][2], int pos0, const int (&lo)[2], const int (&hi)[2], AttState& st, int lane, bool up = true) {
     const int rq = lane >> 4; constexpr float THR = 8.0f;
     typedef float f32x2v __attribute__((ext_vector_type(2)));
     f32x4 s[2][4];
@@ -1255,8 +1287,9 @@
         for (int dg = 0; dg < 4; ++dg) vf[sl][dg] = lfrag(buf, 8 + sl * 4 + dg, lane);
 #pragma unroll
     for (int cg = 0; cg < 2; ++cg) {
-        const int rb = (MODE == 2 ? lo[cg] : hi[cg]) - pos0 - 4 * rq;
-        const bool has = MODE == 0 ? true : MODE == 1 ? rb >= 0 : rb <= 51;
+        const int rb0 = (up ? hi[cg] : lo[cg]) - pos0 - 4 * rq, rb = up ? rb0 : 51 - rb0;
+        const bool has = MODE == 0 ? true : rb >= 0;
+#define KC(kg_, i_) (up ? (16 * (kg_) + (i_)) : (51 - 16 * (kg_) - (i_)))
         float ls;
         {
             f32x2v a2 = (f32x2v){0.f, 0.f};
@@ -1264,8 +1297,7 @@
             for (int kg = 0; kg < 4; ++kg) { f32x4 pv;
 #pragma unroll
                 for (int i = 0; i < 4; ++i) { pv[i] = __builtin_amdgcn_exp2f(s[cg][kg][i]);
-                    if (MODE == 1) pv[i] = (16 * kg + i) <= rb ? pv[i] : 0.f;
-                    if (MODE == 2) pv[i] = (16 * kg + i) >= rb ? pv[i] : 0.f; }
+                    if (MODE == 1) pv[i] = KC(kg, i) <= rb ? pv[i] : 0.f; }
                 a2 += (f32x2v){pv[0], pv[1]}; a2 += (f32x2v){pv[2], pv[3]}; s[cg][kg] = pv; }
             ls = a2.x + a2.y;
         }
@@ -1281,7 +1313,7 @@
 #pragma unroll
                 for (int kg = 0; kg < 4; ++kg)
 #pragma unroll
-                    for (int i = 0; i < 4; ++i) { const bool ok = MODE == 1 ? (16 * kg + i) <= rb : (16 * kg + i) >= rb; s[cg][kg][i] = ok ? s[cg][kg][i] : -INFINITY; } }
+                    for (int i = 0; i < 4; ++i) { const bool ok = KC(kg, i) <= rb; s[cg][kg][i] = ok ? s[cg][kg][i] : -INFINITY; } }
             float mx = fmaxf(fmaxf(s[cg][0][0], s[cg][0][1]), fmaxf(s[cg][0][2], s[cg][0][3]));
 #pragma unroll
             for (int kg = 1; kg < 4; ++kg) mx = fmaxf(fmaxf(mx, fmaxf(s[cg][kg][0], s[cg][kg][1])), fmaxf(s[cg][kg][2], s[cg][kg][3]));
@@ -1305,6 +1337,7 @@
             for (int dg = 0; dg < 4; ++dg) st.o[dg][cg] = MFMA16(vf[sl][dg], pf, st.o[dg][cg]); }
     }
 }
+#undef KC
 __device__ __forceinline__ void att_init0(AttState& st) {
 #pragma unroll
     for (int cg = 0; cg < 2; ++cg) { st.m[cg] = 0.f; st.l[cg] = 0.f;
@@ -1524,7 +1557,7 @@
                 int blk, mode;
                 if (s < sw) { const int fs = s - 2 * n1; blk = fs == 0 ? 0 : (fs == nf - 1 ? cur : cur - 1); mode = (blk == cur || blk == 0) ? 1 : 0; }
                 else { blk = wb0 + (s - sw); mode = blk == cur ? 1 : (cur >= 8 && blk == wb0) ? 2 : 0; }
-                if (mode == 1) att_block_lds<1>(buf, qf, 64 * blk, lo, hi, st, lane); else if (mode == 2) att_block_lds<2>(buf, qf, 64 * blk, lo, hi, st, lane); else att_block_lds<0>(buf, qf, 64 * blk, lo, hi, st, lane);
+                if (mode != 0) att_block_lds<1>(buf, qf, 64 * blk, lo, hi, st, lane, mode == 1); else att_block_lds<0>(buf, qf, 64 * blk, lo, hi, st, lane);
             }
             v2u ow[2][4];
 #pragma unroll
```

New measurement: 3.089 ms (median of 2 runs). 1.03x faster.
